# Performance work log

Measured on AMD Instinct MI355X. Metric: run time of the kernel, lower is better.

Reference implementation:

```python
"""Two layers of a hybrid diffusion / flow-matching backbone over latent tokens with an un-noised context prefix.

Each layer applies, to both the context tokens and the latent tokens with the SAME weights:
  adaLN-modulated RMSNorm -> one combined input projection whose columns are split between two parallel head groups:
    group A: bidirectional Gated Linear Attention (GLA, low-rank per-key-dim decay, chunked form), 4 heads
    group B: bidirectional Gated DeltaNet (centred short conv on q/k/v, per-head decay, delta rule, chunked WY form), 4 heads
  -> per-head RMSNorm * SiLU output gate per group -> concat over head groups -> one output projection -> gated residual add
  adaLN-modulated RMSNorm -> squared-ReLU MLP (4 * D_MODEL) -> gated residual add.
Latent tokens are modulated by c, context tokens by c_ctx. Context scans start from zero state; each latent scan
starts from the final context state of its own direction. Final RMSNorm on the latent stream.

Inputs:  x (BATCH, SEQ, D_MODEL), c (BATCH, D_MODEL), ctx (BATCH, CTX_LEN, D_MODEL), c_ctx (D_MODEL,), layer weights.
Output:  (BATCH, SEQ, D_MODEL) latent stream.
"""
import math
import jax, jax.numpy as jnp
from jax import lax
import numpy as np

D_MODEL = 1024
BATCH = 8
SEQ = 4096
DEPTH = 2

GRID_W = 64
CTX_LEN = 256
EPS = 1e-6

GLA_HEADS = 4
GLA_DK = D_MODEL // 16
GLA_DV = D_MODEL // 8
GLA_QK = GLA_HEADS * GLA_DK
GLA_V = GLA_HEADS * GLA_DV
GLA_RANK = 16
GLA_TAU = 16.0
GLA_CHUNK = 16

GDN_HEADS = 4
GDN_DK = D_MODEL // 8
GDN_DV = D_MODEL // 8
GDN_QK = GDN_HEADS * GDN_DK
GDN_V = GDN_HEADS * GDN_DV
GDN_CONV_DIM = 2 * GDN_QK + GDN_V
CONV_W = 3
GDN_CHUNK = 64

D_MIX = GLA_V + GDN_V
D_FF = 4 * D_MODEL
PROJ_WIDTHS = (GLA_QK, GLA_QK, GLA_V, GLA_V, GLA_RANK, GDN_CONV_DIM, GDN_V, 2 * GDN_HEADS, 2 * GDN_HEADS)
PROJ_DIM = GLA_QK * 2 + GLA_V * 2 + GLA_RANK + GDN_CONV_DIM + GDN_V + 4 * GDN_HEADS


def rmsnorm(x, g):
    xf = x.astype(jnp.float32)
    y = xf * lax.rsqrt(jnp.mean(xf * xf, axis=-1, keepdims=True) + EPS)
    return (y * g.astype(jnp.float32)).astype(x.dtype)


def l2norm(x):
    return x * lax.rsqrt(jnp.sum(x * x, axis=-1, keepdims=True) + EPS)


def _heads(u, n_heads):
    B, T, _ = u.shape
    return u.reshape(B, T, n_heads, -1).transpose(0, 2, 1, 3)


def short_conv(u, w, rows):
    B, T, C = u.shape
    if rows is not None:
        u = u.reshape(B, rows, GRID_W, C)
    pad = CONV_W // 2
    up = jnp.pad(u, [(0, 0)] * (u.ndim - 2) + [(pad, pad), (0, 0)])
    L = u.shape[-2]
    y = sum(w[i] * up[..., i:i + L, :] for i in range(CONV_W))
    return y.reshape(B, T, C)


def gla_chunked(q, k, v, log_a, S0):
    """GLA recurrence S_t = diag(a_t) S_{t-1} + k_t^T v_t, o_t = q_t S_t, chunked.
    q, k, log_a: (B,H,T,DK); v: (B,H,T,DV); S0: (B,H,DK,DV). Returns o (B,H,T,DV), S_T."""
    B, H, T, DK = q.shape
    DV = v.shape[-1]
    C = GLA_CHUNK
    N = T // C
    q = q.reshape(B, H, N, C, DK)
    k = k.reshape(B, H, N, C, DK)
    v = v.reshape(B, H, N, C, DV)
    b = jnp.cumsum(log_a.reshape(B, H, N, C, DK), axis=3)
    b_last = b[:, :, :, -1:, :]
    causal = jnp.tril(jnp.ones((C, C), dtype=bool))[:, :, None]
    diff = b[:, :, :, :, None, :] - b[:, :, :, None, :, :]
    decay = jnp.exp(jnp.where(causal, diff, -jnp.inf))
    scores = jnp.sum(q[:, :, :, :, None, :] * k[:, :, :, None, :, :] * decay, axis=-1)
    intra = jnp.einsum('bhnij,bhnje->bhnie', scores, v)
    dS = jnp.einsum('bhnjd,bhnje->bhnde', k * jnp.exp(b_last - b), v)
    a_chunk = jnp.exp(b_last[:, :, :, 0, :])

    def step(S, inp):
        a_n, dS_n = inp
        return a_n[..., None] * S + dS_n, S

    S_fin, S_prev = lax.scan(step, S0, (jnp.moveaxis(a_chunk, 2, 0), jnp.moveaxis(dS, 2, 0)))
    S_prev = jnp.moveaxis(S_prev, 0, 2)
    inter = jnp.einsum('bhnid,bhnde->bhnie', q * jnp.exp(b), S_prev)
    return (intra + inter).reshape(B, H, T, DV), S_fin


def gdn_chunked(q, k, v, log_alpha, beta, S0):
    """Gated delta rule S_t = a_t (I - b_t k_t k_t^T) S_{t-1} + b_t k_t v_t^T, o_t = S_t^T q_t, chunked (WY form).
    q, k: (B,H,T,DK); v: (B,H,T,DV); log_alpha, beta: (B,H,T); S0: (B,H,DK,DV)."""
    B, H, T, DK = q.shape
    DV = v.shape[-1]
    C = GDN_CHUNK
    N = T // C
    q = q.reshape(B, H, N, C, DK)
    k = k.reshape(B, H, N, C, DK)
    v = v.reshape(B, H, N, C, DV)
    beta = beta.reshape(B, H, N, C)
    g = jnp.cumsum(log_alpha.reshape(B, H, N, C), axis=-1)
    g_last = g[..., -1:]
    strict = jnp.tril(jnp.ones((C, C), dtype=bool), -1)
    incl = jnp.tril(jnp.ones((C, C), dtype=bool))
    gdiff = g[..., :, None] - g[..., None, :]
    kk = jnp.einsum('bhnid,bhnjd->bhnij', k, k)
    L = jnp.where(strict, beta[..., :, None] * kk * jnp.exp(jnp.where(strict, gdiff, 0.0)), 0.0)
    A = jnp.eye(C, dtype=L.dtype) + L
    U = lax.linalg.triangular_solve(A, beta[..., None] * v, left_side=True, lower=True, unit_diagonal=True)
    W = lax.linalg.triangular_solve(A, (beta * jnp.exp(g))[..., None] * k, left_side=True, lower=True,
                                    unit_diagonal=True)
    qk = jnp.einsum('bhnid,bhnjd->bhnij', q, k)
    Aqk = jnp.where(incl, qk * jnp.exp(jnp.where(incl, gdiff, 0.0)), 0.0)
    q_dec = q * jnp.exp(g)[..., None]
    k_dec = k * jnp.exp(g_last - g)[..., None]
    a_chunk = jnp.exp(g_last[..., 0])

    def step(S, inp):
        U_n, W_n, Aqk_n, qd_n, kd_n, a_n = inp
        delta = U_n - jnp.einsum('bhcd,bhde->bhce', W_n, S)
        o = jnp.einsum('bhcd,bhde->bhce', qd_n, S) + jnp.einsum('bhij,bhje->bhie', Aqk_n, delta)
        S_new = a_n[..., None, None] * S + jnp.einsum('bhcd,bhce->bhde', kd_n, delta)
        return S_new, o

    xs = tuple(jnp.moveaxis(t, 2, 0) for t in (U, W, Aqk, q_dec, k_dec, a_chunk))
    S_fin, o = lax.scan(step, S0, xs)
    return jnp.moveaxis(o, 0, 2).reshape(B, H, T, DV), S_fin


def prepare_mixers(h, w_in, w_lr, b_lr, conv_w, a_log, dt_bias, rows):
    f32 = jnp.float32
    B, T, _ = h.shape
    p = h @ w_in
    splits = np.cumsum(PROJ_WIDTHS)[:-1].tolist()
    q_a, k_a, v_a, g_a, r_a, qkv_b, g_b, a_b, beta_b = jnp.split(p, splits, axis=-1)
    gla_q = _heads(q_a.astype(f32), GLA_HEADS) * GLA_DK ** -0.5
    gla_k = _heads(k_a.astype(f32), GLA_HEADS)
    gla_v = _heads(v_a.astype(f32), GLA_HEADS)
    lr = jnp.einsum('btr,zrk->zbtk', r_a, w_lr) + b_lr[:, None, None, :]
    gla_log_a = (jax.nn.log_sigmoid(lr.astype(f32)) / GLA_TAU)
    gla_log_a = gla_log_a.reshape(2, B, T, GLA_HEADS, GLA_DK).transpose(0, 1, 3, 2, 4)
    qkv = jax.nn.silu(short_conv(qkv_b, conv_w, rows)).astype(f32)
    q_b, k_b, v_b = jnp.split(qkv, [GDN_QK, 2 * GDN_QK], axis=-1)
    gdn_q = l2norm(_heads(q_b, GDN_HEADS)) * GDN_DK ** -0.5
    gdn_k = l2norm(_heads(k_b, GDN_HEADS))
    gdn_v = _heads(v_b, GDN_HEADS)
    a = a_b.astype(f32).reshape(B, T, 2, GDN_HEADS)
    log_alpha = -jnp.exp(a_log.astype(f32)) * jax.nn.softplus(a + dt_bias.astype(f32))
    gdn_log_alpha = log_alpha.transpose(2, 0, 3, 1)
    gdn_beta = jax.nn.sigmoid(beta_b.astype(f32).reshape(B, T, 2, GDN_HEADS)).transpose(2, 0, 3, 1)
    return dict(gla_q=gla_q, gla_k=gla_k, gla_v=gla_v, gla_log_a=gla_log_a, gla_g=g_a.astype(f32),
                gdn_q=gdn_q, gdn_k=gdn_k, gdn_v=gdn_v, gdn_log_alpha=gdn_log_alpha, gdn_beta=gdn_beta,
                gdn_g=g_b.astype(f32))


def run_mixers(p, init):
    B = p['gla_q'].shape[0]
    if init is None:
        zg = jnp.zeros((B, GLA_HEADS, GLA_DK, GLA_DV), jnp.float32)
        zd = jnp.zeros((B, GDN_HEADS, GDN_DK, GDN_DV), jnp.float32)
        init = (zg, zg, zd, zd)
    o_gla, o_gdn, fin_gla, fin_gdn = 0.0, 0.0, [], []
    for d in range(2):
        f = (lambda u: jnp.flip(u, axis=2)) if d == 1 else (lambda u: u)
        oa, sa = gla_chunked(f(p['gla_q']), f(p['gla_k']), f(p['gla_v']), f(p['gla_log_a'][d]), init[d])
        ob, sb = gdn_chunked(f(p['gdn_q']), f(p['gdn_k']), f(p['gdn_v']), f(p['gdn_log_alpha'][d]),
                             f(p['gdn_beta'][d]), init[2 + d])
        o_gla = o_gla + f(oa)
        o_gdn = o_gdn + f(ob)
        fin_gla.append(sa)
        fin_gdn.append(sb)
    return o_gla, o_gdn, (fin_gla[0], fin_gla[1], fin_gdn[0], fin_gdn[1])


def merge_heads(o_gla, o_gdn, p, gla_norm_g, gdn_norm_g, w_out, dtype):
    B, _, T, _ = o_gla.shape
    ya = rmsnorm(o_gla, gla_norm_g).transpose(0, 2, 1, 3).reshape(B, T, GLA_V) * jax.nn.silu(p['gla_g'])
    yb = rmsnorm(o_gdn, gdn_norm_g).transpose(0, 2, 1, 3).reshape(B, T, GDN_V) * jax.nn.silu(p['gdn_g'])
    return jnp.concatenate([ya, yb], axis=-1).astype(dtype) @ w_out


def sq_relu_mlp(h, w1, w2):
    return jnp.square(jax.nn.relu(h @ w1)) @ w2


def setup_inputs(seed: int = 0) -> dict:
    key = jax.random.key(seed)
    ks = jax.random.split(key, 20)
    f32 = jnp.float32

    def nrm(k, shape, scale):
        return jax.random.normal(k, shape, f32) * scale

    x = nrm(ks[0], (BATCH, SEQ, D_MODEL), 1.0)
    c = nrm(ks[1], (BATCH, D_MODEL), 1.0)
    ctx = nrm(ks[2], (BATCH, CTX_LEN, D_MODEL), 1.0)
    c_ctx = nrm(ks[3], (D_MODEL,), 1.0)
    w_ada = nrm(ks[4], (DEPTH, D_MODEL, 6 * D_MODEL), 0.5 * D_MODEL ** -0.5)
    b_ada = nrm(ks[5], (DEPTH, 6 * D_MODEL), 0.01)
    norm1_g = 1.0 + nrm(ks[6], (DEPTH, D_MODEL), 0.02)
    norm2_g = 1.0 + nrm(ks[7], (DEPTH, D_MODEL), 0.02)
    w_in = nrm(ks[8], (DEPTH, D_MODEL, PROJ_DIM), D_MODEL ** -0.5)
    gla_w_lr = nrm(ks[9], (DEPTH, 2, GLA_RANK, GLA_QK), GLA_RANK ** -0.5)
    gla_b_lr = nrm(ks[10], (DEPTH, 2, GLA_QK), 0.1)
    gdn_conv_w = nrm(ks[11], (DEPTH, CONV_W, GDN_CONV_DIM), CONV_W ** -0.5)
    gdn_a_log = jnp.log(jax.random.uniform(ks[12], (DEPTH, 2, GDN_HEADS), f32, 1.0, 16.0))
    dt = jnp.exp(jax.random.uniform(ks[13], (DEPTH, 2, GDN_HEADS), f32, math.log(1e-3), math.log(1e-1)))
    gdn_dt_bias = dt + jnp.log(-jnp.expm1(-dt))
    gla_norm_g = 1.0 + nrm(ks[14], (DEPTH, GLA_DV), 0.02)
    gdn_norm_g = 1.0 + nrm(ks[15], (DEPTH, GDN_DV), 0.02)
    w_out = nrm(ks[16], (DEPTH, D_MIX, D_MODEL), D_MIX ** -0.5)
    w_ff1 = nrm(ks[17], (DEPTH, D_MODEL, D_FF), D_MODEL ** -0.5)
    w_ff2 = nrm(ks[18], (DEPTH, D_FF, D_MODEL), D_FF ** -0.5)
    final_norm_g = 1.0 + nrm(ks[19], (D_MODEL,), 0.02)
    return {"x": x, "c": c, "ctx": ctx, "c_ctx": c_ctx, "w_ada": w_ada, "b_ada": b_ada,
            "norm1_g": norm1_g, "norm2_g": norm2_g, "w_in": w_in, "gla_w_lr": gla_w_lr,
            "gla_b_lr": gla_b_lr, "gdn_conv_w": gdn_conv_w, "gdn_a_log": gdn_a_log,
            "gdn_dt_bias": gdn_dt_bias, "gla_norm_g": gla_norm_g, "gdn_norm_g": gdn_norm_g,
            "w_out": w_out, "w_ff1": w_ff1, "w_ff2": w_ff2, "final_norm_g": final_norm_g}


def reference(x, c, ctx, c_ctx, w_ada, b_ada, norm1_g, norm2_g, w_in, gla_w_lr, gla_b_lr, gdn_conv_w,
              gdn_a_log, gdn_dt_bias, gla_norm_g, gdn_norm_g, w_out, w_ff1, w_ff2, final_norm_g):
    B, T, _ = x.shape
    rows = T // GRID_W
    xc = ctx
    silu_c = jax.nn.silu(c)
    silu_cc = jax.nn.silu(c_ctx)
    for l in range(DEPTH):
        last = l == DEPTH - 1
        mod_x = (silu_c @ w_ada[l] + b_ada[l])[:, None, :]
        mod_c = silu_cc @ w_ada[l] + b_ada[l]
        sh1x, sc1x, gt1x, sh2x, sc2x, gt2x = jnp.split(mod_x, 6, axis=-1)
        sh1c, sc1c, gt1c, sh2c, sc2c, gt2c = jnp.split(mod_c, 6, axis=-1)
        hx = rmsnorm(x, norm1_g[l]) * (1.0 + sc1x) + sh1x
        hc = rmsnorm(xc, norm1_g[l]) * (1.0 + sc1c) + sh1c
        args = (w_in[l], gla_w_lr[l], gla_b_lr[l], gdn_conv_w[l], gdn_a_log[l], gdn_dt_bias[l])
        p_c = prepare_mixers(hc, *args, None)
        p_x = prepare_mixers(hx, *args, rows)
        oc_gla, oc_gdn, ctx_states = run_mixers(p_c, None)
        ox_gla, ox_gdn, _ = run_mixers(p_x, ctx_states)
        x = x + gt1x * merge_heads(ox_gla, ox_gdn, p_x, gla_norm_g[l], gdn_norm_g[l], w_out[l], x.dtype)
        hx2 = rmsnorm(x, norm2_g[l]) * (1.0 + sc2x) + sh2x
        x = x + gt2x * sq_relu_mlp(hx2, w_ff1[l], w_ff2[l])
        if not last:
            xc = xc + gt1c * merge_heads(oc_gla, oc_gdn, p_c, gla_norm_g[l], gdn_norm_g[l], w_out[l], xc.dtype)
            hc2 = rmsnorm(xc, norm2_g[l]) * (1.0 + sc2c) + sh2c
            xc = xc + gt2c * sq_relu_mlp(hc2, w_ff1[l], w_ff2[l])
    return rmsnorm(x, final_norm_g)
```

## Files before the change

### kernel.hip

```cpp
#ifndef EMU
#include <hip/hip_runtime.h>
#include <hip/hip_cooperative_groups.h>
#include <cstdio>
#include <cstdint>
namespace cg = cooperative_groups;
typedef short bf16x8 __attribute__((ext_vector_type(8)));
typedef short s16x4 __attribute__((ext_vector_type(4)));
typedef float f32x4 __attribute__((ext_vector_type(4)));
typedef float f32x2 __attribute__((ext_vector_type(2)));
typedef unsigned u32x4 __attribute__((ext_vector_type(4)));
typedef unsigned u32x2 __attribute__((ext_vector_type(2)));
#define LAS __attribute__((address_space(3)))
#define DEV __device__ __forceinline__
#define MDEV __device__ __forceinline__
#else
#define LAS
#define DEV static inline __attribute__((always_inline))
#define MDEV inline __attribute__((always_inline))
#endif
typedef unsigned short bf16_t;

#ifndef CFG_BATCH
#define CFG_BATCH 8
#define CFG_SEQ 4096
#define CFG_CTX 256
#endif
constexpr int D = 1024, NB = CFG_BATCH, SEQ = CFG_SEQ, CTX = CFG_CTX, FF = 4096, NP = 3840, NPROJ = 3616;
constexpr int RL = NB * SEQ, RC = NB * CTX, ROWS = RL + RC;
constexpr int NCL = SEQ / 64, NCC = CTX / 64, NCH = ROWS / 64;
constexpr int NMOD = NB + 1;
constexpr bool SKIP_CTX_LAST = (RL % 256 == 0);
constexpr int M_LAST = SKIP_CTX_LAST ? RL : ROWS;
constexpr float EPSN = 1e-6f;
static_assert(ROWS % 256 == 0 && SEQ % 64 == 0 && CTX % 64 == 0, "shape");
constexpr int NT = 512, NWAVE = 8;

constexpr size_t al256(size_t x) { return (x + 255) & ~(size_t)255; }
constexpr size_t WS_CTL = 0;                                   constexpr size_t CTL_BYTES = 65536;
constexpr size_t WS_MOD = WS_CTL + CTL_BYTES;                  constexpr size_t MOD_BYTES = al256((size_t)2 * NMOD * 6 * D * 4);
constexpr size_t WS_GS = WS_MOD + MOD_BYTES;                   constexpr size_t GS_BYTES = al256((size_t)2 * 2 * NMOD * D * 4);
constexpr size_t WS_SHW1 = WS_GS + GS_BYTES;                   constexpr size_t SHW1_BYTES = al256((size_t)2 * NMOD * NP * 4);
constexpr size_t WS_SHW2 = WS_SHW1 + SHW1_BYTES;               constexpr size_t SHW2_BYTES = al256((size_t)2 * NMOD * FF * 4);
constexpr size_t WS_SUMSQ = WS_SHW2 + SHW2_BYTES;              constexpr size_t SUMSQ_BYTES = al256((size_t)5 * ROWS * 4);
constexpr size_t WS_GATE = WS_SUMSQ + SUMSQ_BYTES;             constexpr size_t GATE_BYTES = al256((size_t)ROWS * 32 * 4);
constexpr size_t WS_XC = WS_GATE + GATE_BYTES;                 constexpr size_t XC_BYTES = al256((size_t)RC * D * 4);
constexpr size_t WS_WIN = WS_XC + XC_BYTES;                    constexpr size_t WIN_BYTES = al256((size_t)NP * D * 2);
constexpr size_t WS_WOUT = WS_WIN + 2 * WIN_BYTES;             constexpr size_t WOUT_BYTES = al256((size_t)D * D * 2);
constexpr size_t WS_WFF1 = WS_WOUT + WOUT_BYTES;               constexpr size_t WFF1_BYTES = al256((size_t)FF * D * 2);
constexpr size_t WS_WFF2 = WS_WFF1 + WFF1_BYTES;               constexpr size_t WFF2_BYTES = al256((size_t)D * FF * 2);
constexpr size_t WS_QKVNC = WS_WFF2 + WFF2_BYTES;              constexpr size_t QKVNC_BYTES = al256((size_t)RC * 1536 * 2);
constexpr size_t WS_YC = WS_QKVNC + QKVNC_BYTES;               constexpr size_t YC_BYTES = al256((size_t)RC * D * 2);
constexpr size_t WS_TEMP = WS_YC + YC_BYTES;
constexpr size_t SZA = (size_t)ROWS * D * 2;
constexpr size_t TAQK_ITEM = 8192 + 8192 + 1024;
constexpr size_t T_A = WS_TEMP;
constexpr size_t T_PG = WS_TEMP + SZA;
constexpr size_t T_PGLAQK = WS_TEMP + 2 * SZA;
constexpr size_t T_PGLAV = T_PGLAQK + SZA / 2;
constexpr size_t T_PGDN = WS_TEMP + 3 * SZA;
constexpr size_t T_TAQK = T_PGDN + SZA + SZA / 2;
constexpr size_t TAQK_BYTES = al256((size_t)NCH * 8 * TAQK_ITEM);
constexpr size_t T_OGDN = T_TAQK + TAQK_BYTES;
constexpr size_t T_OGLA = T_A;
constexpr size_t T_Y = T_PGLAQK;
constexpr size_t T_HID = T_PG;
constexpr size_t WS_END = T_OGDN + SZA;
static_assert(T_HID + (size_t)ROWS * FF * 2 <= WS_END, "hid fits");
static_assert(WS_END <= (size_t)512 * 1024 * 1024, "workspace budget (512 MiB)");

constexpr int LDS_BYTES = 163840;
constexpr int LDS_RING = 0;

#ifndef EMU
DEV f32x4 mfma16(bf16x8 a, bf16x8 b, f32x4 c) { return __builtin_amdgcn_mfma_f32_16x16x32_bf16(a, b, c, 0, 0, 0); }
DEV f32x4 mfma4f32(float a, float b, f32x4 c) { return __builtin_amdgcn_mfma_f32_16x16x4f32(a, b, c, 0, 0, 0); }
DEV void block_sync() { __syncthreads(); }
DEV float wshfl_xor(float v, int m) { return __shfl_xor(v, m); }
DEV float wshfl_up(float v, int d) { return __shfl_up(v, d); }
DEV float wshfl(float v, int l) { return __shfl(v, l); }
DEV s16x4 lds_tr16(const LAS unsigned char* p) { return __builtin_amdgcn_ds_read_tr16_b64_v4i16((LAS s16x4*)p); }
DEV void atomic_addf(float* p, float v) { atomicAdd(p, v); }
DEV float fexp(float x) { return __builtin_amdgcn_exp2f(x * 1.4426950408889634f); }
DEV float flog(float x) { return __builtin_amdgcn_logf(x) * 0.6931471805599453f; }
DEV float frcp(float x) { return __builtin_amdgcn_rcpf(x); }
DEV float frsq(float x) { return __builtin_amdgcn_rsqf(x); }
DEV float fexp_raw(float x) { return __builtin_amdgcn_exp2f(x * 1.4426950408889634f); }
DEV float flog_raw(float x) { return __builtin_amdgcn_logf(x) * 0.6931471805599453f; }
DEV int uniform_i(int x) { return __builtin_amdgcn_readfirstlane(x); }
DEV int opaque_i(int x) { asm volatile("" : "+v"(x)); return x; }
DEV void wave_sync() { asm volatile("s_waitcnt lgkmcnt(0)" ::: "memory"); __builtin_amdgcn_wave_barrier(); }
DEV int tidx() { return opaque_i((int)threadIdx.x); }
#else
DEV f32x4 mfma16(bf16x8 a, bf16x8 b, f32x4 c) { return emu_mfma16(a, b, c); }
DEV f32x4 mfma4f32(float a, float b, f32x4 c) { return emu_mfma4f32(a, b, c); }
DEV void block_sync() { emu_syncthreads(); }
DEV float wshfl_xor(float v, int m) { return emu_shfl_xor(v, m); }
DEV float wshfl_up(float v, int d) { return emu_shfl_up(v, d); }
DEV float wshfl(float v, int l) { return emu_shfl(v, l); }
DEV s16x4 lds_tr16(const unsigned char* p) { return emu_ds_read_tr16(p); }
DEV void atomic_addf(float* p, float v) { emu_atomic_add(p, v); }
DEV float fexp(float x) { return expf(x); }
DEV float flog(float x) { return logf(x); }
DEV float frcp(float x) { return 1.0f / x; }
DEV float frsq(float x) { return 1.0f / sqrtf(x); }
DEV float fexp_raw(float x) { return expf(x); }
DEV float flog_raw(float x) { return logf(x); }
DEV int uniform_i(int x) { return x; }
DEV int opaque_i(int x) { return x; }
DEV void wave_sync() { int z = 0; (void)emu_wave_exchange(&z, 4); }
DEV int tidx() { return (int)threadIdx.x; }
#endif
#ifndef EMU
#define VM_DRAIN() asm volatile("s_waitcnt vmcnt(0)" ::: "memory")
#define LGKM_DRAIN() asm volatile("s_waitcnt lgkmcnt(0)" ::: "memory")
#define RAW_BAR() __builtin_amdgcn_s_barrier()
#define SCHED_FENCE() __builtin_amdgcn_sched_barrier(0)
#else
#define VM_DRAIN()
#define LGKM_DRAIN()
#define RAW_BAR() emu_syncthreads()
#define SCHED_FENCE()
#endif
DEV unsigned f2bf(float f) { unsigned u = __builtin_bit_cast(unsigned, f); return (u + 0x7fffu + ((u >> 16) & 1u)) >> 16; }
#ifndef EMU
typedef __bf16 hwbf16x2 __attribute__((ext_vector_type(2)));
DEV unsigned pk2(float lo, float hi) { const f32x2 f = {lo, hi}; return __builtin_bit_cast(unsigned, __builtin_convertvector(f, hwbf16x2)); }
#else
DEV unsigned pk2(float lo, float hi) { return f2bf(lo) | (f2bf(hi) << 16); }
#endif
DEV float bf2f(unsigned short s) { return __builtin_bit_cast(float, (unsigned)s << 16); }
DEV float bflo(unsigned u) { return __builtin_bit_cast(float, u << 16); }
DEV float bfhi(unsigned u) { return __builtin_bit_cast(float, u & 0xffff0000u); }
DEV float silu_f(float x) { return x * frcp(1.f + fexp(-x)); }
DEV float sigmoid_f(float x) { return frcp(1.f + fexp(-x)); }
DEV float logsigmoid_f(float x) { return fminf(x, 0.f) - flog(1.f + fexp(-fabsf(x))); }
DEV float softplus_f(float x) { return fmaxf(x, 0.f) + log1pf(fexp(-fabsf(x))); }
DEV float wave_sum(float v) {
#pragma unroll
    for (int o = 1; o < 64; o <<= 1) v += wshfl_xor(v, o);
    return v;
}
DEV int mod_of_row(int row) { return row < RL ? row / SEQ : NB; }
DEV int win_src_col(int n) {
    if (n < 1536) return n;
    if (n < 3584) return n + 16;
    if (n < 3600) return n - 3584 + 1536;
    if (n < 3616) return n;
    return -1;
}

#define PROF_B(t)
#define PROF_E(t)
struct Params {
    const float *x, *c, *ctx, *c_ctx, *w_ada, *b_ada, *norm1_g, *norm2_g, *w_in, *gla_w_lr, *gla_b_lr, *gdn_conv_w, *gdn_a_log, *gdn_dt_bias,
        *gla_norm_g, *gdn_norm_g, *w_out, *w_ff1, *w_ff2, *final_norm_g;
    float* out; unsigned char* ws;
};

template <class VecFn, class ColFn>
DEV void gemv_item(LAS unsigned char* lds, VecFn vecfn, const float* W, int ldw, ColFn colfn, int n0, const float* bias, float* out, int ldo) {
    LAS float* vec = (LAS float*)lds;
    LAS float* red = (LAS float*)(lds + NMOD * D * 4);
    const int tid = tidx(), wave = tid >> 6, lane = tid & 63;
    static_assert((NMOD * D) % NT == 0, "vec staging");
    { float tmp[NMOD * D / NT];
#pragma unroll
      for (int u = 0; u < NMOD * D / NT; ++u) { const int i = tid + u * NT; tmp[u] = vecfn(i / D, i % D); }
#pragma unroll
      for (int u = 0; u < NMOD * D / NT; ++u) vec[tid + u * NT] = tmp[u]; }
    block_sync();
    const int sc = colfn(n0 + lane);
    float acc[NMOD];
#pragma unroll
    for (int b = 0; b < NMOD; ++b) acc[b] = 0.f;
    const int k0 = wave * (D / 8);
    const float* wp = W + (sc >= 0 ? sc : 0);
    const float wm = sc >= 0 ? 1.f : 0.f;
#pragma unroll 1
    for (int k = k0; k < k0 + D / 8; k += 64) {
        float w[64];
#pragma unroll
        for (int u = 0; u < 64; ++u) w[u] = wp[(size_t)(k + u) * ldw];
#pragma unroll
        for (int u = 0; u < 64; ++u) { const float wv = w[u] * wm;
#pragma unroll
            for (int b = 0; b < NMOD; ++b) acc[b] += vec[b * D + k + u] * wv; }
    }
#pragma unroll
    for (int b = 0; b < NMOD; ++b) red[(wave * NMOD + b) * 64 + lane] = acc[b];
    block_sync();
    for (int i = tid; i < NMOD * 64; i += NT) {
        const int b = i >> 6, ln = i & 63; float s = 0.f;
#pragma unroll
        for (int w = 0; w < 8; ++w) s += red[(w * NMOD + b) * 64 + ln];
        const int sc2 = colfn(n0 + ln);
        if (bias && sc2 >= 0) s += bias[sc2];
        out[(size_t)b * ldo + n0 + ln] = s;
    }
    block_sync();
}
struct CvItem { const float* W; bf16_t* WT; int K, ldw, nblk, r; bool win; };
DEV int cv_src_col(const CvItem& c, int n) { return c.win ? win_src_col(n) : n; }
DEV void cv_load(const CvItem& c, f32x4 (&tv)[16], int lane) {
    const int kb = c.r / c.nblk, nb = c.r % c.nblk, k0 = 64 * kb, n0 = 64 * nb;
    const int c4 = lane & 15, kr = lane >> 4;
    const int sc = cv_src_col(c, n0 + 4 * c4);
    const float* wp = c.W + (sc >= 0 ? sc : 0);
#pragma unroll
    for (int i = 0; i < 16; ++i) tv[i] = *(const f32x4*)(wp + (size_t)(k0 + kr + 4 * i) * c.ldw);
}
DEV void cv_finish(const CvItem& c, const f32x4 (&tv)[16], LAS float* scr, int lane) {
    const int kb = c.r / c.nblk, nb = c.r % c.nblk, k0 = 64 * kb, n0 = 64 * nb;
    const int c4 = lane & 15, kr = lane >> 4;
    const float wm = cv_src_col(c, n0 + 4 * c4) >= 0 ? 1.f : 0.f;
#pragma unroll
    for (int i = 0; i < 16; ++i) { LAS float* d = scr + (kr + 4 * i) * 65 + 4 * c4; const f32x4 v = tv[i] * wm; d[0] = v[0]; d[1] = v[1]; d[2] = v[2]; d[3] = v[3]; }
    wave_sync();
    const int cc = lane & 7;
#pragma unroll
    for (int j = 0; j < 8; ++j) { const int n = (lane >> 3) + 8 * j; const LAS float* sp = scr + (8 * cc) * 65 + n;
        u32x4 o; o.x = pk2(sp[0 * 65], sp[1 * 65]); o.y = pk2(sp[2 * 65], sp[3 * 65]); o.z = pk2(sp[4 * 65], sp[5 * 65]); o.w = pk2(sp[6 * 65], sp[7 * 65]);
        *(u32x4*)(c.WT + (size_t)(n0 + n) * c.K + k0 + 8 * cc) = o; }
    wave_sync();
}
struct ColId { MDEV int operator()(int n) const { return n; } };
struct ColWin { MDEV int operator()(int n) const { return win_src_col(n); } };

DEV CvItem cv_decode(const Params& P, int l, int it) {
    constexpr int I_IN = (D / 64) * (NP / 64), I_OUT = (D / 64) * (D / 64), I_F1 = (D / 64) * (FF / 64);
    int r = it; CvItem c;
    if (l == 0) {
        if (r < I_IN) { c.W = P.w_in; c.WT = (bf16_t*)(P.ws + WS_WIN); c.K = D; c.ldw = NPROJ; c.nblk = NP / 64; c.r = r; c.win = true; return c; } r -= I_IN;
        if (r < I_IN) { c.W = P.w_in + (size_t)D * NPROJ; c.WT = (bf16_t*)(P.ws + WS_WIN + WIN_BYTES); c.K = D; c.ldw = NPROJ; c.nblk = NP / 64; c.r = r; c.win = true; return c; } r -= I_IN;
    }
    c.win = false;
    if (r < I_OUT) { c.W = P.w_out + (size_t)l * D * D; c.WT = (bf16_t*)(P.ws + WS_WOUT); c.K = D; c.ldw = D; c.nblk = D / 64; c.r = r; return c; } r -= I_OUT;
    if (r < I_F1) { c.W = P.w_ff1 + (size_t)l * D * FF; c.WT = (bf16_t*)(P.ws + WS_WFF1); c.K = D; c.ldw = FF; c.nblk = FF / 64; c.r = r; return c; } r -= I_F1;
    c.W = P.w_ff2 + (size_t)l * FF * D; c.WT = (bf16_t*)(P.ws + WS_WFF2); c.K = FF; c.ldw = D; c.nblk = D / 64; c.r = r; return c;
}
DEV void convert_weights(const Params& P, LAS unsigned char* lds, int vb, int nvb, int layer_set) {
    const int tid = tidx(), wave = tid >> 6, lane = tid & 63;
    LAS float* scr = (LAS float*)(lds + wave * 16896);
    const int gw = vb * NWAVE + wave, NGW = nvb * NWAVE;
    constexpr int I_IN = (D / 64) * (NP / 64), I_OUT = (D / 64) * (D / 64), I_F1 = (D / 64) * (FF / 64), I_F2 = (FF / 64) * (D / 64);
    const int l = layer_set;
    const int nitems = (l == 0 ? 2 * I_IN : 0) + I_OUT + I_F1 + I_F2;
    int it = gw;
    if (it >= nitems) return;
    f32x4 ta[16], tb[16];
    CvItem ca = cv_decode(P, l, it), cb = ca;
    cv_load(ca, ta, lane);
#pragma unroll 1
    for (;;) {
        int itn = it + NGW; bool hn = itn < nitems;
        if (hn) { cb = cv_decode(P, l, itn); cv_load(cb, tb, lane); }
        cv_finish(ca, ta, scr, lane);
        if (!hn) break;
        it = itn; itn = it + NGW; hn = itn < nitems;
        if (hn) { ca = cv_decode(P, l, itn); cv_load(ca, ta, lane); }
        cv_finish(cb, tb, scr, lane);
        if (!hn) break;
        it = itn;
    }
}

DEV void phase0a(const Params& P, LAS unsigned char* lds, int vb, int nvb) {
    const int tid = tidx();
    { float* ss = (float*)(P.ws + WS_SUMSQ); for (size_t i = (size_t)vb * NT + tid; i < (size_t)5 * ROWS; i += (size_t)nvb * NT) ss[i] = 0.f; }
    float* MOD = (float*)(P.ws + WS_MOD);
    constexpr int NBLK = 6 * D / 64;
    for (int it = vb; it < 2 * NBLK; it += nvb) {
        const int l = it / NBLK, nb = it % NBLK;
        auto vf = [&](int b, int k) { const float v = b < NB ? P.c[(size_t)b * D + k] : P.c_ctx[k]; return silu_f(v); };
        gemv_item(lds, vf, P.w_ada + (size_t)l * D * 6 * D, 6 * D, ColId(), nb * 64, P.b_ada + (size_t)l * 6 * D, MOD + (size_t)l * NMOD * 6 * D, 6 * D);
    }
    block_sync();
    convert_weights(P, lds, vb, nvb, 0);
}

DEV void phase0b(const Params& P, LAS unsigned char* lds, int vb, int nvb) {
    const int tid = tidx(), wave = tid >> 6, lane = tid & 63;
    const float* MOD = (const float*)(P.ws + WS_MOD);
    { float* GS = (float*)(P.ws + WS_GS);
      for (int i = vb * NT + tid; i < 2 * 2 * NMOD * D; i += nvb * NT) {
          const int k = i % D, b = (i / D) % NMOD, wh = (i / (D * NMOD)) & 1, l = i / (D * NMOD * 2);
          const float g = (wh ? P.norm2_g : P.norm1_g)[l * D + k];
          GS[i] = g * (1.f + MOD[((size_t)l * NMOD + b) * 6 * D + (wh ? 4 : 1) * D + k]);
      } }
    constexpr int NB1 = NP / 64, NB2 = FF / 64;
    for (int it = vb; it < 2 * (NB1 + NB2); it += nvb) {
        const int l = it / (NB1 + NB2), r = it % (NB1 + NB2);
        if (r < NB1) {
            auto vf = [&](int b, int k) { return MOD[((size_t)l * NMOD + b) * 6 * D + 0 * D + k]; };
            gemv_item(lds, vf, P.w_in + (size_t)l * D * NPROJ, NPROJ, ColWin(), r * 64, nullptr, (float*)(P.ws + WS_SHW1) + (size_t)l * NMOD * NP, NP);
        } else {
            auto vf = [&](int b, int k) { return MOD[((size_t)l * NMOD + b) * 6 * D + 3 * D + k]; };
            gemv_item(lds, vf, P.w_ff1 + (size_t)l * D * FF, FF, ColId(), (r - NB1) * 64, nullptr, (float*)(P.ws + WS_SHW2) + (size_t)l * NMOD * FF, FF);
        }
    }
    bf16_t* A = (bf16_t*)(P.ws + T_A); float* ss = (float*)(P.ws + WS_SUMSQ);
    constexpr int NQ = ROWS / 4;
    const int gw = vb * NWAVE + wave, NGW = nvb * NWAVE;
    const int q_b = (int)(((long)gw * NQ) / NGW), q_e = (int)(((long)(gw + 1) * NQ) / NGW);
    f32x4 gsr[4]; int gs_b9 = -1;
#pragma unroll
    for (int j = 0; j < 4; ++j) gsr[j] = (f32x4){0.f, 0.f, 0.f, 0.f};
    auto loadq = [&](f32x4 (&v)[4][4], int q) {
#pragma unroll
        for (int u = 0; u < 4; ++u) { const int row = 4 * q + u;
            const float* xr = row < RL ? P.x + (size_t)row * D : P.ctx + (size_t)(row - RL) * D;
#pragma unroll
            for (int j = 0; j < 4; ++j) v[u][j] = *(const f32x4*)(xr + 4 * (64 * j + lane)); }
    };
    auto procq = [&](const f32x4 (&v)[4][4], int q) {
        const int b9 = mod_of_row(4 * q);
        if (b9 != gs_b9) { gs_b9 = b9;
#pragma unroll
            for (int j = 0; j < 4; ++j) { const int col = 4 * (64 * j + lane);
                const f32x4 g = *(const f32x4*)(P.norm1_g + col); const f32x4 c = *(const f32x4*)(MOD + (size_t)b9 * 6 * D + 1 * D + col);
                gsr[j] = g * (1.f + c); } }
#pragma unroll
        for (int u = 0; u < 4; ++u) { const int row = 4 * q + u; float s = 0.f;
#pragma unroll
            for (int j = 0; j < 4; ++j) {
                const int col = 4 * (64 * j + lane);
                const f32x4 x = v[u][j]; const f32x4 y = x * gsr[j];
                s += (x[0] * x[0] + x[1] * x[1]) + (x[2] * x[2] + x[3] * x[3]);
                u32x2 o; o.x = pk2(y[0], y[1]); o.y = pk2(y[2], y[3]);
                *(u32x2*)(A + (size_t)row * D + col) = o;
            }
            s = wave_sum(s);
            if (lane == 0) ss[row] = s; }
    };
    f32x4 va[4][4], vb2[4][4];
    if (q_b < q_e) loadq(va, q_b);
#pragma unroll 1
    for (int q = q_b; q < q_e; q += 2) {
        const bool h1 = q + 1 < q_e;
        if (h1) loadq(vb2, q + 1);
        procq(va, q);
        if (!h1) break;
        if (q + 2 < q_e) loadq(va, q + 2);
        procq(vb2, q + 1);
    }
}

namespace pg8 {
constexpr int BM = 256, BK = 64, HALF = 128, HTB = HALF * BK * 2, STAGE_BYTES = 8 * HTB, NXCD = 8, WGM = 8;
DEV int lds_byte(int r, int c) { const int st = (r >> 4) * 2 + (c >> 5), rr = r & 15, cc = c & 31, ob = rr * 64 + cc * 2; return st * 1024 + (ob ^ (((ob >> 9) & 1) << 5)); }
DEV void stage_rc(int b, int& R, int& C) { const int st = b / 1024, sb = b % 1024, swz = sb ^ (((sb >> 9) & 1) << 5); R = (st >> 1) * 16 + swz / 64; C = (st & 1) * 32 + (swz % 64) / 2; }
DEV int perm32(int rho) { const int n = rho >> 4, i = rho & 15; return 8 * (i >> 2) + 4 * n + (i & 3); }
struct Unit { int pm, pn; };
struct Gemm { const bf16_t* A; const bf16_t* Bt; int M, N, K; };
struct StaticOrder {
    int nM, nN, nwg, G, c;
    MDEV void init(int M, int N, int G_, int c_) { nM = M / BM; nN = N / BM; nwg = nM * nN; G = G_; c = c_; }
    MDEV void tile_of(long L, Unit& u) const {
        int wgid = (int)L; { const int q = nwg / NXCD, r = nwg % NXCD, xcd = wgid % NXCD, off = wgid / NXCD; wgid = (xcd < r ? xcd * (q + 1) : r * (q + 1) + (xcd - r) * q) + off; }
        const int nig = WGM * nN, gid = wgid / nig, fm = gid * WGM, gsz = (nM - fm) < WGM ? (nM - fm) : WGM;
        u.pm = fm + ((wgid % nig) % gsz); u.pn = (wgid % nig) / gsz;
    }
    MDEV bool next(int i, Unit& u) const { const long L = (long)i * G + c; if (L >= nwg) return false; tile_of(L, u); return true; }
};
struct SegOrder {
    StaticOrder so; int pm0, l0, lstride, lcount;
    MDEV void init(int pm0_, int npm, int N, int l0_, int lstride_, int lcount_) { so.init(npm * BM, N, 1, 0); pm0 = pm0_; l0 = l0_; lstride = lstride_; lcount = lcount_; }
    MDEV bool next(int i, Unit& u) const { if (i >= lcount) return false; const long L = (long)l0 + (long)i * lstride; if (L >= so.nwg) return false; so.tile_of(L, u); u.pm += pm0; return true; }
};
#ifndef EMU
DEV unsigned cvt_pk_bf16(float lo, float hi) { return pk2(lo, hi); }
DEV void glds16(const void* g, LAS unsigned char* l) { __builtin_amdgcn_global_load_lds((const unsigned*)g, (LAS unsigned*)l, 16, 0, 0); }
#define PG8_WAIT_V(n) asm volatile("s_waitcnt vmcnt(" #n ")" ::: "memory")
#define PG8_WAIT_L(n) asm volatile("s_waitcnt lgkmcnt(" #n ")" ::: "memory")
#define PG8_BAR __builtin_amdgcn_s_barrier()
#define PG8_SCHED __builtin_amdgcn_sched_barrier(0)
#define PG8_PRIO(x) __builtin_amdgcn_s_setprio(x)
#else
DEV unsigned cvt_pk_bf16(float lo, float hi) { return pk2(lo, hi); }
DEV void glds16(const void* g, unsigned char* l) { memcpy(l + (threadIdx.x & 63) * 16, g, 16); }
#define PG8_WAIT_V(n)
#define PG8_WAIT_L(n)
#define PG8_BAR emu_syncthreads()
#define PG8_SCHED
#define PG8_PRIO(x)
#endif

template <class Epi, class Sched>
DEV void gemm_phase(LAS unsigned char* lds, const Gemm g, const Sched& S, const Epi& E) {
    const int tid = tidx(), wid = uniform_i(tid >> 6), lane = tid & 63, wr = wid >> 2, wc = wid & 3, fr = lane & 15, fq = lane >> 4;
    const int K = g.K, nt = K / BK;
    unsigned voffA[2], voffB[2];
#pragma unroll
    for (int i = 0; i < 2; ++i) { int R, C; stage_rc(tid * 16 + i * 8192, R, C); const int Rb = Epi::PERM ? ((R & ~31) + perm32(R & 31)) : R;
        voffA[i] = (unsigned)(R * K + C) * 2u; voffB[i] = (unsigned)(Rb * K + C) * 2u; }
    const size_t kstep = (size_t)(BK * 2);
    const size_t hstep = (size_t)HALF * K * 2;
    const size_t tstep = 2 * hstep;
    const unsigned ldsw = (unsigned)wid * 1024u;
    const int aoff = lds_byte(wr * 64 + fr, fq * 8), boff = lds_byte(wc * 32 + fr, fq * 8);
#define PG8_SA(b, h) (((b) * 2 + (h)) * HTB)
#define PG8_SB(b, h) ((4 + (b) * 2 + (h)) * HTB)
#define PG8_STAGE(bufoff, gbase, voff) do { _Pragma("unroll") for (int _i = 0; _i < 2; ++_i) \
        glds16((const char*)(gbase) + (voff)[_i], lds + (bufoff) + ldsw + _i * 8192); } while (0)
#define PG8_LDA(dst, b, h) do { _Pragma("unroll") for (int m = 0; m < 4; ++m) _Pragma("unroll") for (int k = 0; k < 2; ++k) dst[m][k] = *(const LAS bf16x8*)(lds + PG8_SA(b, h) + aoff + m * 2048 + k * 1024); } while (0)
#define PG8_LDB(dst, b, h) do { _Pragma("unroll") for (int n = 0; n < 2; ++n) _Pragma("unroll") for (int k = 0; k < 2; ++k) dst[n][k] = *(const LAS bf16x8*)(lds + PG8_SB(b, h) + boff + n * 2048 + k * 1024); } while (0)
#define PG8_MMA(ai, bj, At, Bt) do { PG8_PRIO(1); _Pragma("unroll") for (int m = 0; m < 4; ++m) _Pragma("unroll") for (int n = 0; n < 2; ++n) _Pragma("unroll") for (int k = 0; k < 2; ++k) \
        acc[ai][bj][m][n] = mfma16(Bt[n][k], At[m][k], acc[ai][bj][m][n]); PG8_PRIO(0); } while (0)
    Unit cur, nxt; int ui = 0;
    if (!S.next(0, cur)) return;
    f32x4 acc[2][2][4][2];
#pragma unroll
    for (int a = 0; a < 2; ++a)
#pragma unroll
        for (int b = 0; b < 2; ++b)
#pragma unroll
            for (int m = 0; m < 4; ++m)
#pragma unroll
                for (int n = 0; n < 2; ++n) acc[a][b][m][n] = (f32x4){0.f, 0.f, 0.f, 0.f};
    bf16x8 At[4][2], B0[2][2], B1[2][2];
    const char* cA = (const char*)g.A + (size_t)cur.pm * tstep; const char* cB = (const char*)g.Bt + (size_t)cur.pn * tstep;
    PG8_STAGE(PG8_SB(0, 0), cB, voffB); PG8_STAGE(PG8_SB(0, 1), cB + hstep, voffB); PG8_STAGE(PG8_SA(0, 0), cA, voffA); PG8_STAGE(PG8_SA(0, 1), cA + hstep, voffA);
    if (wr == 1) PG8_BAR;
    PG8_WAIT_V(2); PG8_BAR;
    PG8_STAGE(PG8_SB(1, 0), cB + kstep, voffB); PG8_STAGE(PG8_SA(1, 0), cA + kstep, voffA); PG8_STAGE(PG8_SB(1, 1), cB + hstep + kstep, voffB);
    PG8_WAIT_V(6); PG8_BAR;
    for (;;) {
        const bool has_next = S.next(ui + 1, nxt);
        const char* nA = has_next ? (const char*)g.A + (size_t)nxt.pm * tstep : cA; const char* nB = has_next ? (const char*)g.Bt + (size_t)nxt.pn * tstep : cB;
        for (int t = 0; t < nt; t += 2) {
            const bool last = (t == nt - 2);
            const char* a1 = cA + (size_t)(t + 1) * kstep;
            const char* a2 = last ? nA : cA + (size_t)(t + 2) * kstep; const char* b2 = last ? nB : cB + (size_t)(t + 2) * kstep;
            const char* a3 = a2 + kstep; const char* b3 = b2 + kstep;
            PG8_LDB(B0, 0, 0); PG8_LDB(B1, 0, 1); PG8_SCHED; PG8_LDA(At, 0, 0); PG8_STAGE(PG8_SA(1, 1), a1 + hstep, voffA);
            PG8_WAIT_V(8); PG8_WAIT_L(0); PG8_BAR; PG8_MMA(0, 0, At, B0); PG8_MMA(0, 1, At, B1); PG8_BAR; PG8_SCHED;
            PG8_LDA(At, 0, 1); PG8_STAGE(PG8_SB(0, 0), b2, voffB); PG8_STAGE(PG8_SB(0, 1), b2 + hstep, voffB); PG8_STAGE(PG8_SA(0, 0), a2, voffA);
            PG8_WAIT_V(8); PG8_WAIT_L(0); PG8_BAR; PG8_MMA(1, 0, At, B0); PG8_MMA(1, 1, At, B1); PG8_BAR; PG8_SCHED;
            PG8_LDB(B0, 1, 0); PG8_LDB(B1, 1, 1); PG8_SCHED; PG8_LDA(At, 1, 0); PG8_STAGE(PG8_SA(0, 1), a2 + hstep, voffA);
            PG8_WAIT_V(8); PG8_WAIT_L(0); PG8_BAR; PG8_MMA(0, 0, At, B0); PG8_MMA(0, 1, At, B1); PG8_BAR; PG8_SCHED;
            PG8_LDA(At, 1, 1); PG8_STAGE(PG8_SB(1, 0), b3, voffB); PG8_STAGE(PG8_SB(1, 1), b3 + hstep, voffB); PG8_STAGE(PG8_SA(1, 0), a3, voffA);
            PG8_WAIT_V(8); PG8_WAIT_L(0); PG8_BAR; PG8_MMA(1, 0, At, B0); PG8_MMA(1, 1, At, B1); PG8_BAR; PG8_SCHED;
        }
        if (wr == 0) PG8_BAR;
        E(acc, cur, wr, wc, fr, fq);
        if (!has_next) break;
#pragma unroll
        for (int a = 0; a < 2; ++a)
#pragma unroll
            for (int b = 0; b < 2; ++b)
#pragma unroll
                for (int m = 0; m < 4; ++m)
#pragma unroll
                    for (int n = 0; n < 2; ++n) acc[a][b][m][n] = (f32x4){0.f, 0.f, 0.f, 0.f};
        cur = nxt; cA = nA; cB = nB; ++ui;
        if (wr == 1) PG8_BAR;
    }
    PG8_WAIT_V(0);
    PG8_BAR;
#undef PG8_SA
#undef PG8_SB
#undef PG8_STAGE
#undef PG8_LDA
#undef PG8_LDB
#undef PG8_MMA
}

struct EpiIn {
    static constexpr bool PERM = true;
    const float* sumsq; const float* shw; unsigned char* ws;
    MDEV void operator()(const f32x4 (&acc)[2][2][4][2], const Unit& u, int wr, int wc, int fr, int fq) const {
        const int pn = u.pn;
        bf16_t* base; int ld, cofs;
        if (pn < 2) { base = (bf16_t*)(ws + T_PGLAQK); ld = 512; cofs = pn * 256; }
        else if (pn < 4) { base = (bf16_t*)(ws + T_PGLAV); ld = 512; cofs = (pn - 2) * 256; }
        else if (pn < 6) { base = (bf16_t*)(ws + T_PG); ld = 1024; cofs = (pn - 4) * 256; }
        else if (pn < 12) { base = (bf16_t*)(ws + T_PGDN); ld = 1536; cofs = (pn - 6) * 256; }
        else if (pn < 14) { base = (bf16_t*)(ws + T_PG); ld = 1024; cofs = 512 + (pn - 12) * 256; }
        else { base = nullptr; ld = 0; cofs = 0; }
        const int lc = wc * 32 + 8 * fq;
        const int r0 = u.pm * BM + wr * 64 + fr;
        const int b9t = mod_of_row(u.pm * BM); const bool uni = b9t == mod_of_row(u.pm * BM + BM - 1);
        float ssv[2][4];
#pragma unroll
        for (int ai = 0; ai < 2; ++ai)
#pragma unroll
            for (int m = 0; m < 4; ++m) ssv[ai][m] = sumsq[r0 + ai * HALF + m * 16];
        f32x4 bv[2][2];
        { const float* sh = shw + (size_t)b9t * NP + pn * BM + lc;
#pragma unroll
          for (int bj = 0; bj < 2; ++bj) { bv[bj][0] = *(const f32x4*)(sh + bj * HALF); bv[bj][1] = *(const f32x4*)(sh + bj * HALF + 4); } }
#pragma unroll
        for (int ai = 0; ai < 2; ++ai)
#pragma unroll
            for (int m = 0; m < 4; ++m) {
                const int row = r0 + ai * HALF + m * 16;
                const float rstd = frsq(ssv[ai][m] * (1.0f / D) + EPSN);
                if (!uni) { const float* sh = shw + (size_t)mod_of_row(row) * NP + pn * BM + lc;
#pragma unroll
                    for (int bj = 0; bj < 2; ++bj) { bv[bj][0] = *(const f32x4*)(sh + bj * HALF); bv[bj][1] = *(const f32x4*)(sh + bj * HALF + 4); } }
                if (base) {
#pragma unroll
                    for (int bj = 0; bj < 2; ++bj) {
                        const f32x4 v0 = acc[ai][bj][m][0] * rstd + bv[bj][0], v1 = acc[ai][bj][m][1] * rstd + bv[bj][1];
                        u32x4 w; w.x = cvt_pk_bf16(v0[0], v0[1]); w.y = cvt_pk_bf16(v0[2], v0[3]); w.z = cvt_pk_bf16(v1[0], v1[1]); w.w = cvt_pk_bf16(v1[2], v1[3]);
                        *(u32x4*)(base + (size_t)row * ld + cofs + lc + bj * HALF) = w;
                    }
                } else if (wc == 0) {
                    float* gp = (float*)(ws + WS_GATE) + (size_t)row * 32 + lc;
                    *(f32x4*)gp = acc[ai][0][m][0] * rstd + bv[0][0]; *(f32x4*)(gp + 4) = acc[ai][0][m][1] * rstd + bv[0][1];
                }
            }
    }
};
struct EpiFF1 {
    static constexpr bool PERM = true;
    const float* sumsq; const float* shw; bf16_t* hid;
    MDEV void operator()(const f32x4 (&acc)[2][2][4][2], const Unit& u, int wr, int wc, int fr, int fq) const {
        const int c0 = u.pn * BM + wc * 32 + 8 * fq;
        const int r0 = u.pm * BM + wr * 64 + fr;
        const int b9t = mod_of_row(u.pm * BM); const bool uni = b9t == mod_of_row(u.pm * BM + BM - 1);
        float ssv[2][4];
#pragma unroll
        for (int ai = 0; ai < 2; ++ai)
#pragma unroll
            for (int m = 0; m < 4; ++m) ssv[ai][m] = sumsq[r0 + ai * HALF + m * 16];
        f32x4 bv[2][2];
        { const float* sh = shw + (size_t)b9t * FF + c0;
#pragma unroll
          for (int bj = 0; bj < 2; ++bj) { bv[bj][0] = *(const f32x4*)(sh + bj * HALF); bv[bj][1] = *(const f32x4*)(sh + bj * HALF + 4); } }
#pragma unroll
        for (int ai = 0; ai < 2; ++ai)
#pragma unroll
            for (int m = 0; m < 4; ++m) {
                const int row = r0 + ai * HALF + m * 16;
                const float rstd = frsq(ssv[ai][m] * (1.0f / D) + EPSN);
                if (!uni) { const float* sh = shw + (size_t)mod_of_row(row) * FF + c0;
#pragma unroll
                    for (int bj = 0; bj < 2; ++bj) { bv[bj][0] = *(const f32x4*)(sh + bj * HALF); bv[bj][1] = *(const f32x4*)(sh + bj * HALF + 4); } }
#pragma unroll
                for (int bj = 0; bj < 2; ++bj) {
                    f32x4 v0 = acc[ai][bj][m][0] * rstd + bv[bj][0], v1 = acc[ai][bj][m][1] * rstd + bv[bj][1];
#pragma unroll
                    for (int e = 0; e < 4; ++e) { const float a = fmaxf(v0[e], 0.f), b = fmaxf(v1[e], 0.f); v0[e] = a * a; v1[e] = b * b; }
                    u32x4 w; w.x = cvt_pk_bf16(v0[0], v0[1]); w.y = cvt_pk_bf16(v0[2], v0[3]); w.z = cvt_pk_bf16(v1[0], v1[1]); w.w = cvt_pk_bf16(v1[2], v1[3]);
                    *(u32x4*)(hid + (size_t)row * FF + c0 + bj * HALF) = w;
                }
            }
    }
};
struct EpiRes {
    static constexpr bool PERM = false;
    const float* res_lat; const float* res_ctx;
    float* out_lat; float* out_ctx;
    const float* gt;
    const float* gsn;
    bf16_t* anext; float* ssn;
    MDEV void operator()(const f32x4 (&acc)[2][2][4][2], const Unit& u, int wr, int wc, int fr, int fq) const {
        const int c0 = u.pn * BM + wc * 32 + 4 * fq;
        float part[2][4];
        const int b9t = mod_of_row(u.pm * BM); const bool uni = b9t == mod_of_row(u.pm * BM + BM - 1);
        f32x4 gtv[2][2], gsv[2][2];
#pragma unroll
        for (int bj = 0; bj < 2; ++bj)
#pragma unroll
            for (int n = 0; n < 2; ++n) { const int col = c0 + bj * HALF + n * 16;
                gtv[bj][n] = *(const f32x4*)(gt + (size_t)b9t * 6 * D + col); gsv[bj][n] = gsn ? *(const f32x4*)(gsn + (size_t)b9t * D + col) : (f32x4){0.f, 0.f, 0.f, 0.f}; }
#pragma unroll
        for (int aim = 0; aim < 4; ++aim) {
            const int ai = aim >> 1;
            f32x4 rv[2][2][2];
#pragma unroll
            for (int m2 = 0; m2 < 2; ++m2) { const int m = 2 * (aim & 1) + m2; const int row = u.pm * BM + ai * HALF + wr * 64 + m * 16 + fr;
                const float* rp = row < RL ? res_lat + (size_t)row * D : res_ctx + (size_t)(row - RL) * D;
#pragma unroll
                for (int bj = 0; bj < 2; ++bj)
#pragma unroll
                    for (int n = 0; n < 2; ++n) rv[m2][bj][n] = *(const f32x4*)(rp + c0 + bj * HALF + n * 16); }
#pragma unroll
            for (int m2 = 0; m2 < 2; ++m2) {
                const int m = 2 * (aim & 1) + m2;
                const int row = u.pm * BM + ai * HALF + wr * 64 + m * 16 + fr;
                float* op = row < RL ? out_lat + (size_t)row * D : out_ctx + (size_t)(row - RL) * D;
                if (!uni) { const int b9 = mod_of_row(row);
#pragma unroll
                    for (int bj = 0; bj < 2; ++bj)
#pragma unroll
                        for (int n = 0; n < 2; ++n) { const int col = c0 + bj * HALF + n * 16;
                            gtv[bj][n] = *(const f32x4*)(gt + (size_t)b9 * 6 * D + col); if (gsn) gsv[bj][n] = *(const f32x4*)(gsn + (size_t)b9 * D + col); } }
                float s = 0.f;
#pragma unroll
                for (int bj = 0; bj < 2; ++bj)
#pragma unroll
                    for (int n = 0; n < 2; ++n) {
                        const int col = c0 + bj * HALF + n * 16;
                        const f32x4 xn = rv[m2][bj][n] + gtv[bj][n] * acc[ai][bj][m][n];
                        *(f32x4*)(op + col) = xn;
                        s += (xn[0] * xn[0] + xn[1] * xn[1]) + (xn[2] * xn[2] + xn[3] * xn[3]);
                        if (gsn) { const f32x4 gs = gsv[bj][n]; u32x2 w; w.x = cvt_pk_bf16(xn[0] * gs[0], xn[1] * gs[1]); w.y = cvt_pk_bf16(xn[2] * gs[2], xn[3] * gs[3]);
                            *(u32x2*)(anext + (size_t)row * D + col) = w; }
                    }
                part[ai][m] = s;
            }
        }
        if (ssn) {
#pragma unroll
            for (int ai = 0; ai < 2; ++ai) {
                float v[4];
#pragma unroll
                for (int m = 0; m < 4; ++m) { float s = part[ai][m]; s += wshfl_xor(s, 16); s += wshfl_xor(s, 32); v[m] = s; }
                const float mine = fq == 0 ? v[0] : fq == 1 ? v[1] : fq == 2 ? v[2] : v[3];
                atomic_addf(ssn + u.pm * BM + ai * HALF + wr * 64 + fq * 16 + fr, mine);
            }
        }
    }
};
}

DEV int swz256(int row, int chunk16) { return row * 256 + (((chunk16) ^ (row & 15)) << 4); }
DEV bf16_t* gdn_qkvn_row(unsigned char* ws, int row) {
    return row < RL ? (bf16_t*)(ws + T_PGDN) + (size_t)row * 1536 : (bf16_t*)(ws + WS_QKVNC) + (size_t)(row - RL) * 1536;
}
#ifndef EMU
DEV unsigned row_ror1(unsigned v) { return (unsigned)__builtin_amdgcn_update_dpp(0, (int)v, 0x121, 0xf, 0xf, false); }
DEV unsigned row_ror15(unsigned v) { return (unsigned)__builtin_amdgcn_update_dpp(0, (int)v, 0x12f, 0xf, 0xf, false); }
#else
DEV unsigned row_ror1(unsigned v) { const int l = threadIdx.x & 63; return __builtin_bit_cast(unsigned, emu_shfl(__builtin_bit_cast(float, v), (l & ~15) | ((l - 1) & 15))); }
DEV unsigned row_ror15(unsigned v) { const int l = threadIdx.x & 63; return __builtin_bit_cast(unsigned, emu_shfl(__builtin_bit_cast(float, v), (l & ~15) | ((l + 1) & 15))); }
#endif
DEV u32x4 ror1x4(const u32x4 v) { const unsigned a = v.x, b = v.y, c = v.z, d = v.w; u32x4 r; r.x = row_ror1(a); r.y = row_ror1(b); r.z = row_ror1(c); r.w = row_ror1(d); return r; }
DEV u32x4 ror15x4(const u32x4 v) { const unsigned a = v.x, b = v.y, c = v.z, d = v.w; u32x4 r; r.x = row_ror15(a); r.y = row_ror15(b); r.z = row_ror15(c); r.w = row_ror15(d); return r; }
DEV u32x4 shfl4(const u32x4 v, int src) {
    const unsigned a = v.x, b = v.y, c = v.z, d = v.w;
    u32x4 r;
    r.x = __builtin_bit_cast(unsigned, wshfl(__builtin_bit_cast(float, a), src));
    r.y = __builtin_bit_cast(unsigned, wshfl(__builtin_bit_cast(float, b), src));
    r.z = __builtin_bit_cast(unsigned, wshfl(__builtin_bit_cast(float, c), src));
    r.w = __builtin_bit_cast(unsigned, wshfl(__builtin_bit_cast(float, d), src));
    return r;
}
DEV void gdn_conv_unit(const Params& P, const LAS float* cwl, int l, int gc, int h, int part, int lane) {
    const int fr = lane & 15, fq = lane >> 4;
    const int row0 = gc * 64; const bool is_ctx = row0 >= RL;
    const bf16_t* raw = (const bf16_t*)(P.ws + T_PGDN) + part * 512 + h * 128 + 8 * fq;
    u32x4 c0[4][4], hp[4], hn[4];
#pragma unroll
    for (int it = 0; it < 4; ++it)
#pragma unroll
        for (int s4 = 0; s4 < 4; ++s4) c0[it][s4] = *(const u32x4*)(raw + (size_t)(row0 + 16 * it + fr) * 1536 + 32 * s4);
    { bool hasp = false, hasn = false;
      if (is_ctx) { const int pos0 = (row0 - RL) % CTX; hasp = pos0 > 0; hasn = pos0 + 64 < CTX; }
      const unsigned mp = hasp ? 0xffffffffu : 0u, mn = hasn ? 0xffffffffu : 0u;
      const bf16_t* rp = raw + (size_t)(hasp ? row0 - 1 : row0) * 1536; const bf16_t* rn = raw + (size_t)(hasn ? row0 + 64 : row0) * 1536;
#pragma unroll
      for (int s4 = 0; s4 < 4; ++s4) { hp[s4] = *(const u32x4*)(rp + 32 * s4) & mp; hn[s4] = *(const u32x4*)(rn + 32 * s4) & mn; } }
    const LAS float* cwp = cwl + part * 512 + h * 128 + 8 * fq;
#pragma unroll
    for (int it = 0; it < 4; ++it) {
        float y[4][8]; float ssq = 0.f;
#pragma unroll
        for (int s4 = 0; s4 < 4; ++s4) {
            const u32x4 up = ror1x4(c0[it][s4]), dn = ror15x4(c0[it][s4]);
            u32x4 upb, dnb;
            if (it > 0) upb = ror1x4(c0[it > 0 ? it - 1 : 0][s4]); else upb = hp[s4];
            if (it < 3) dnb = ror15x4(c0[it < 3 ? it + 1 : 3][s4]); else dnb = hn[s4];
            const u32x4 cm = fr > 0 ? up : upb, cp = fr < 15 ? dn : dnb, cc = c0[it][s4];
            const LAS float* cw = cwp + 32 * s4;
            f32x4 w0[2], w1[2], w2[2];
#pragma unroll
            for (int e = 0; e < 2; ++e) { w0[e] = *(const LAS f32x4*)(cw + 4 * e); w1[e] = *(const LAS f32x4*)(cw + 1536 + 4 * e); w2[e] = *(const LAS f32x4*)(cw + 3072 + 4 * e); }
#pragma unroll
            for (int j = 0; j < 4; ++j) {
                const int e = j >> 1, o = (j & 1) * 2;
                const float a = w0[e][o] * bflo(cm[j]) + w1[e][o] * bflo(cc[j]) + w2[e][o] * bflo(cp[j]);
                const float b = w0[e][o + 1] * bfhi(cm[j]) + w1[e][o + 1] * bfhi(cc[j]) + w2[e][o + 1] * bfhi(cp[j]);
                const float sa = silu_f(a), sb = silu_f(b);
                y[s4][2 * j] = sa; y[s4][2 * j + 1] = sb; ssq += sa * sa + sb * sb;
            }
        }
        float scale = 1.f;
        if (part < 2) { ssq += wshfl_xor(ssq, 16); ssq += wshfl_xor(ssq, 32); scale = 1.0f / sqrtf(ssq + EPSN); if (part == 0) scale *= 0.08838834764831845f; }
        bf16_t* orow = gdn_qkvn_row(P.ws, row0 + 16 * it + fr) + part * 512 + h * 128 + 8 * fq;
#pragma unroll
        for (int s4 = 0; s4 < 4; ++s4) { u32x4 w;
#pragma unroll
            for (int j = 0; j < 4; ++j) w[j] = pk2(y[s4][2 * j] * scale, y[s4][2 * j + 1] * scale);
            *(u32x4*)(orow + 32 * s4) = w; }
        SCHED_FENCE();
    }
}
DEV void gdn_mat_unit(const Params& P, LAS unsigned char* slot, LAS float* gb, int l, int gc, int h, int dir, int lane) {
    const int fr = lane & 15, fq = lane >> 4;
    const int row0 = gc * 64;
    unsigned char* item = P.ws + T_TAQK + (size_t)((gc * 4 + h) * 2 + dir) * TAQK_ITEM;
    bf16x8 Qf[4][4], Kf[4][4];
    { const bf16_t* qn0 = gdn_qkvn_row(P.ws, row0 + fr) + h * 128 + 8 * fq;
#pragma unroll
      for (int it = 0; it < 4; ++it)
#pragma unroll
        for (int s4 = 0; s4 < 4; ++s4) { Qf[it][s4] = *(const bf16x8*)(qn0 + (size_t)it * 16 * 1536 + 32 * s4); Kf[it][s4] = *(const bf16x8*)(qn0 + 512 + (size_t)it * 16 * 1536 + 32 * s4); } }
    { const int tok = dir ? 63 - lane : lane;
      const float* gr = (const float*)(P.ws + WS_GATE) + (size_t)(row0 + tok) * 32;
      const float av = gr[16 + dir * 4 + h], bbv = gr[24 + dir * 4 + h];
      const float la = -fexp(P.gdn_a_log[(l * 2 + dir) * 4 + h]) * softplus_f(av + P.gdn_dt_bias[(l * 2 + dir) * 4 + h]);
      const float beta = sigmoid_f(bbv);
      float g = la;
#pragma unroll
      for (int o = 1; o < 64; o <<= 1) { const float t = wshfl_up(g, o); if (lane >= o) g += t; }
      const float gl = wshfl(g, 63);
      gb[tok] = g; gb[64 + tok] = beta;
      float* sc = (float*)(item + 16384);
      sc[tok] = fexp(g); sc[64 + tok] = fexp(gl - g); sc[128 + tok] = beta; sc[192 + tok] = fexp(gl); }
    wave_sync();
    float gi[4][4], bi[4][4], gjv[4];
#pragma unroll
    for (int it = 0; it < 4; ++it) { const f32x4 gv = *(const LAS f32x4*)(gb + 16 * it + 4 * fq), bv = *(const LAS f32x4*)(gb + 64 + 16 * it + 4 * fq);
#pragma unroll
        for (int r = 0; r < 4; ++r) { gi[it][r] = gv[r]; bi[it][r] = bv[r]; } }
#pragma unroll
    for (int jt = 0; jt < 4; ++jt) gjv[jt] = gb[16 * jt + fr];
#pragma unroll
    for (int it = 0; it < 4; ++it)
#pragma unroll
        for (int jt = 0; jt < 4; ++jt) {
            f32x4 c = {0.f, 0.f, 0.f, 0.f};
            if (dir ? jt >= it : jt <= it) {
#pragma unroll
            for (int s4 = 0; s4 < 4; ++s4) c = mfma16(Qf[it][s4], Kf[jt][s4], c);
            }
            const int j = 16 * jt + fr; const float gj = gjv[jt];
#pragma unroll
            for (int r = 0; r < 4; ++r) { const int i = 16 * it + 4 * fq + r; const bool keep = dir ? j >= i : j <= i;
                const float v = c[r] * fexp(fminf(gi[it][r] - gj, 0.f)) * (keep ? 1.f : 0.f);
                *(LAS bf16_t*)(slot + (i * 64 + j) * 2) = (bf16_t)f2bf(v); }
        }
    wave_sync();
#pragma unroll 1
    for (int q = 0; q < 8; ++q) { const int off = (lane + 64 * q) * 16; *(u32x4*)(item + 8192 + off) = *(const LAS u32x4*)(slot + off); }
    wave_sync();
    LAS float* W = (LAS float*)slot;
#pragma unroll
    for (int it = 0; it < 4; ++it)
#pragma unroll
        for (int jt = 0; jt < 4; ++jt) {
            f32x4 c = {0.f, 0.f, 0.f, 0.f};
            if (dir ? jt >= it : jt <= it) {
#pragma unroll
            for (int s4 = 0; s4 < 4; ++s4) c = mfma16(Kf[it][s4], Kf[jt][s4], c);
            }
            const int j = 16 * jt + fr, jp = dir ? 63 - j : j; const float gj = gjv[jt];
#pragma unroll
            for (int r = 0; r < 4; ++r) { const int i = 16 * it + 4 * fq + r, ip = dir ? 63 - i : i;
                W[jp * 64 + ip] = bi[it][r] * c[r] * fexp(fminf(gi[it][r] - gj, 0.f)) * (jp < ip ? 1.f : 0.f); }
        }
    wave_sync();
    const int nj = dir ? 63 - lane : lane;
#pragma unroll
    for (int bk = 0; bk < 4; ++bk) {
        if (bk > 0) {
#pragma unroll
            for (int nt = 0; nt < bk; ++nt) {
                f32x4 acc = {0.f, 0.f, 0.f, 0.f};
#pragma unroll
                for (int m0 = 16 * nt; m0 < 16 * bk; m0 += 4) {
                    const int m = m0 + fq;
                    const float av = W[m * 64 + 16 * bk + fr];
                    const float xv = W[m * 64 + 16 * nt + fr];
                    const float bvv = (16 * nt + fr <= m) ? xv : 0.f;
                    acc = mfma4f32(av, bvv, acc);
                }
                wave_sync();
#pragma unroll
                for (int r = 0; r < 4; ++r) W[(16 * bk + 4 * fq + r) * 64 + 16 * nt + fr] = acc[r];
            }
            wave_sync();
        }
        float v[16];
#pragma unroll
        for (int r = 0; r < 16; ++r) { const float a = (bk > 0 && lane < 16 * bk) ? W[(16 * bk + r) * 64 + lane] : 0.f; v[r] = ((16 * bk + r == lane) ? 1.f : 0.f) - a; }
#pragma unroll
        for (int rp = 0; rp < 15; ++rp) {
            const float xp = v[rp];
            const LAS float* lrow = W + (16 * bk + rp) * 64 + 16 * bk;
#pragma unroll
            for (int q4 = (rp + 1) / 4; q4 < 4; ++q4) { const f32x4 lv = *(const LAS f32x4*)(lrow + 4 * q4);
#pragma unroll
                for (int e = 0; e < 4; ++e) if (4 * q4 + e > rp) v[4 * q4 + e] -= lv[e] * xp; }
        }
        wave_sync();
#pragma unroll
        for (int r = 0; r < 16; ++r) if (lane <= 16 * bk + r) W[(16 * bk + r) * 64 + lane] = v[r];
        wave_sync();
    }
    float x[64];
#pragma unroll
    for (int i = 0; i < 64; ++i) x[i] = lane <= i ? W[i * 64 + lane] : 0.f;
    wave_sync();
#pragma unroll
    for (int i = 0; i < 64; ++i) { const int ni = dir ? 63 - i : i; *(LAS bf16_t*)(slot + (ni * 64 + nj) * 2) = (bf16_t)f2bf(x[i]); }
    wave_sync();
#pragma unroll 1
    for (int q = 0; q < 8; ++q) { const int off = (lane + 64 * q) * 16; *(u32x4*)(item + off) = *(const LAS u32x4*)(slot + off); }
    wave_sync();
}
constexpr int PREP_CW = 0, PREP_SLOT0 = 18432, PREP_SLOT_STRIDE = 17408;
constexpr size_t CTL_QUEUE_OFS = 20480;
DEV int queue_pull(const Params& P, int inst, int vb, int first, int total, int lane) {
    unsigned* head = (unsigned*)(P.ws + WS_CTL + CTL_QUEUE_OFS + (size_t)(inst * 8 + (vb & 7)) * 256);
    unsigned k = 0;
#ifndef EMU
    if (lane == 0) k = __hip_atomic_fetch_add(head, 1u, __ATOMIC_RELAXED, __HIP_MEMORY_SCOPE_AGENT);
    k = (unsigned)__builtin_amdgcn_readfirstlane((int)k);
#else
    if (lane == 0) k = __atomic_fetch_add(head, 1u, __ATOMIC_SEQ_CST);
    k = __builtin_bit_cast(unsigned, wshfl(__builtin_bit_cast(float, k), 0));
#endif
    const long u = (long)first + (vb & 7) + 8l * k;
    return u < total ? (int)u : -1;
}
constexpr int GDN_ITEMS = NB * 16, GLA_ITEMS = NB * 8;
DEV void phase_prep_a(const Params& P, LAS unsigned char* lds, int l, int vb, int nvb) {
    const int tid = tidx(), wave = uniform_i(tid >> 6), lane = tid & 63;
    LAS float* cwl = (LAS float*)(lds + PREP_CW);
    { float tmp[9];
#pragma unroll
      for (int u = 0; u < 9; ++u) tmp[u] = P.gdn_conv_w[(size_t)l * 3 * 1536 + tid + u * NT];
#pragma unroll
      for (int u = 0; u < 9; ++u) cwl[tid + u * NT] = tmp[u]; }
    block_sync();
#pragma unroll 1
    for (int it = vb * NWAVE + wave; it >= 0 && it < NCH * 12; it = queue_pull(P, 2 * l, vb, nvb * NWAVE, NCH * 12, lane)) { const int part = it % 3, gh = it / 3; gdn_conv_unit(P, cwl, l, gh >> 2, gh & 3, part, opaque_i(lane)); }
    block_sync();
    if (l == 1 && nvb <= GDN_ITEMS + GLA_ITEMS) convert_weights(P, lds, vb, nvb, 1);
}
DEV void phase_prep_b(const Params& P, LAS unsigned char* lds, int l, int vb, int nvb) {
    const int tid = tidx(), wave = uniform_i(tid >> 6), lane = tid & 63;
    LAS unsigned char* slot = lds + wave * PREP_SLOT_STRIDE;
#pragma unroll 1
    for (int it = vb * NWAVE + wave; it >= 0 && it < NCH * 8; it = queue_pull(P, 2 * l + 1, vb, nvb * NWAVE, NCH * 8, lane)) gdn_mat_unit(P, slot, (LAS float*)(slot + 16384), l, it >> 3, (it >> 1) & 3, it & 1, opaque_i(lane));
    block_sync();
}

DEV int swz128(int row, int chunk16) { return row * 128 + (((chunk16) ^ ((row >> 1) & 7)) << 4); }
DEV bf16x8 pack_bf8(const f32x4& a, const f32x4& b) {
    u32x4 w; w.x = pk2(a[0], a[1]); w.y = pk2(a[2], a[3]); w.z = pk2(b[0], b[1]); w.w = pk2(b[2], b[3]); return __builtin_bit_cast(bf16x8, w);
}
DEV bf16x8 join_s4(const s16x4& a, const s16x4& b) { return (bf16x8){a[0], a[1], a[2], a[3], b[0], b[1], b[2], b[3]}; }
DEV bf16x8 afrag_pi256(const LAS unsigned char* tile, int row, int s, int fq) {
    const u32x2 lo = *(const LAS u32x2*)(tile + swz256(row, 4 * s + (fq >> 1)) + (fq & 1) * 8);
    const u32x2 hi = *(const LAS u32x2*)(tile + swz256(row, 4 * s + 2 + (fq >> 1)) + (fq & 1) * 8);
    return __builtin_bit_cast(bf16x8, (u32x4){lo.x, lo.y, hi.x, hi.y});
}
DEV bf16x8 afrag_pi128(const LAS unsigned char* tile, int row, int s, int fq) {
    const u32x2 lo = *(const LAS u32x2*)(tile + swz128(row, 4 * s + (fq >> 1)) + (fq & 1) * 8);
    const u32x2 hi = *(const LAS u32x2*)(tile + swz128(row, 4 * s + 2 + (fq >> 1)) + (fq & 1) * 8);
    return __builtin_bit_cast(bf16x8, (u32x4){lo.x, lo.y, hi.x, hi.y});
}
constexpr int GB_K = 0, GB_Q = 16384, GB_T = 32768, GB_AQ = 40960, GB_V = 49152, GB_SC = 57344, GB_SIZE = 58368;

DEV void gdn_chunk_of_step(int b, int dir, int s, int& gc) {
    if (s < NCC) { const int c = dir ? NCC - 1 - s : s; gc = RL / 64 + b * NCC + c; }
    else { const int c2 = s - NCC; const int c = dir ? NCL - 1 - c2 : c2; gc = b * NCL + c; }
}
DEV void gdn_issue_loads(const Params& P, LAS unsigned char* buf, int lw, int lane, int gc, int h, int dir, int dvh);
DEV void gdn_issue_loads(const Params& P, LAS unsigned char* buf, int lw, int lane, int gc, int h, int dir, int dvh) {
    const int row0 = gc * 64;
    const unsigned char* item = P.ws + T_TAQK + (size_t)((gc * 4 + h) * 2 + dir) * TAQK_ITEM;
#pragma unroll
    for (int jj = 0; jj < 4; ++jj) { const int j = 4 * jj + lw, r = 4 * j + (lane >> 4), ch = (lane & 15) ^ (r & 15);
        const bf16_t* rp = gdn_qkvn_row(P.ws, row0 + r) + h * 128 + ch * 8;
        pg8::glds16(rp, buf + GB_Q + 1024 * j); pg8::glds16(rp + 512, buf + GB_K + 1024 * j); }
#pragma unroll
    for (int jj = 0; jj < 2; ++jj) { const int j = 4 * jj + lw, r = 8 * j + (lane >> 3), pos = lane & 7, ch = pos ^ ((r >> 1) & 7);
        pg8::glds16(item + (r * 64 + ch * 8) * 2, buf + GB_T + 1024 * j); pg8::glds16(item + 8192 + (r * 64 + ch * 8) * 2, buf + GB_AQ + 1024 * j);
        pg8::glds16(gdn_qkvn_row(P.ws, row0 + r) + 1024 + h * 128 + dvh * 64 + pos * 8, buf + GB_V + 1024 * j); }
    if (lw == 0) pg8::glds16(item + 16384 + lane * 16, buf + GB_SC);
}
DEV void gdn_scan_item(const Params& P, LAS unsigned char* lds, int item, bool ctx_out) {
    const int tid = tidx(), wave = uniform_i(tid >> 6), lane0 = tid & 63;
    const int b = item % NB, rest = item / NB, h = rest >> 2, dir = (rest >> 1) & 1, dvh = rest & 1;
    constexpr int NS = NCC + NCL;
    const bool loader = wave >= 4; const int lw = wave - 4;
    int gc;
    if (loader) { gdn_chunk_of_step(b, dir, 0, gc); gdn_issue_loads(P, lds, lw, lane0, gc, h, dir, dvh); }
    f32x4 S[8];
#pragma unroll
    for (int i = 0; i < 8; ++i) S[i] = (f32x4){0.f, 0.f, 0.f, 0.f};
    if (loader) VM_DRAIN();
    RAW_BAR();
    for (int s = 0; s < NS; ++s) {
        LAS unsigned char* buf = lds + (s & 1) * GB_SIZE;
        if (loader) {
            if (s + 1 < NS) { gdn_chunk_of_step(b, dir, s + 1, gc); gdn_issue_loads(P, lds + ((s + 1) & 1) * GB_SIZE, lw, opaque_i(lane0), gc, h, dir, dvh); }
        } else {
            gdn_chunk_of_step(b, dir, s, gc);
            const int row0 = gc * 64, n0 = 16 * wave;
            const int lane = opaque_i(lane0), fr = lane & 15, fq = lane >> 4;
            const LAS float* SC = (const LAS float*)(buf + GB_SC);
            bf16x8 Sb[4];
#pragma unroll
            for (int k = 0; k < 4; ++k) Sb[k] = pack_bf8(S[2 * k], S[2 * k + 1]);
            f32x4 rr[4];
            { bf16x8 Af[4][4];
#pragma unroll
              for (int mt = 0; mt < 4; ++mt)
#pragma unroll
                for (int k = 0; k < 4; ++k) Af[mt][k] = afrag_pi256(buf + GB_K, 16 * mt + fr, k, fq);
              f32x4 acc[4];
#pragma unroll
              for (int mt = 0; mt < 4; ++mt) acc[mt] = (f32x4){0.f, 0.f, 0.f, 0.f};
#pragma unroll
              for (int k = 0; k < 4; ++k)
#pragma unroll
                for (int mt = 0; mt < 4; ++mt) acc[mt] = mfma16(Af[mt][k], Sb[k], acc[mt]);
#pragma unroll
              for (int mt = 0; mt < 4; ++mt) {
                const f32x4 eg = *(const LAS f32x4*)(SC + 16 * mt + 4 * fq), be = *(const LAS f32x4*)(SC + 128 + 16 * mt + 4 * fq);
#pragma unroll
                for (int j = 0; j < 4; ++j) { const float v = bf2f(*(const LAS bf16_t*)(buf + GB_V + (16 * mt + 4 * fq + j) * 128 + (n0 + fr) * 2)); rr[mt][j] = be[j] * (v - eg[j] * acc[mt][j]); }
              } }
            SCHED_FENCE();
            bf16x8 Rb[2] = {pack_bf8(rr[0], rr[1]), pack_bf8(rr[2], rr[3])};
            f32x4 dl[4];
            { bf16x8 Tf[4][2];
#pragma unroll
              for (int it = 0; it < 4; ++it)
#pragma unroll
                for (int k = 0; k < 2; ++k) Tf[it][k] = afrag_pi128(buf + GB_T, 16 * it + fr, k, fq);
#pragma unroll
              for (int it = 0; it < 4; ++it) dl[it] = (f32x4){0.f, 0.f, 0.f, 0.f};
#pragma unroll
              for (int k = 0; k < 2; ++k)
#pragma unroll
                for (int it = 0; it < 4; ++it) dl[it] = mfma16(Tf[it][k], Rb[k], dl[it]); }
            SCHED_FENCE();
            bf16x8 Db[2] = {pack_bf8(dl[0], dl[1]), pack_bf8(dl[2], dl[3])};
            { f32x4 ds[4];
#pragma unroll
              for (int mt = 0; mt < 4; ++mt) { const f32x4 el = *(const LAS f32x4*)(SC + 64 + 16 * mt + 4 * fq); ds[mt] = dl[mt] * el; }
              bf16x8 Dp[2] = {pack_bf8(ds[0], ds[1]), pack_bf8(ds[2], ds[3])};
              const float ach = SC[192];
#pragma unroll
              for (int dkt = 0; dkt < 8; ++dkt) S[dkt] = S[dkt] * ach;
#pragma unroll
              for (int hf = 0; hf < 2; ++hf) {
                  bf16x8 Kt[4][2];
#pragma unroll
                  for (int d4 = 0; d4 < 4; ++d4)
#pragma unroll
                    for (int k = 0; k < 2; ++k) {
                        const int dkt = 4 * hf + d4;
                        const int row = 32 * k + 4 * fq + ((lane >> 2) & 3), ch = 2 * dkt + ((lane & 3) >> 1), off = (lane & 1) * 8;
                        Kt[d4][k] = join_s4(lds_tr16(buf + GB_K + swz256(row, ch) + off), lds_tr16(buf + GB_K + swz256(row + 16, ch) + off));
                    }
#pragma unroll
                  for (int k = 0; k < 2; ++k)
#pragma unroll
                    for (int d4 = 0; d4 < 4; ++d4) S[4 * hf + d4] = mfma16(Kt[d4][k], Dp[k], S[4 * hf + d4]);
                  SCHED_FENCE();
              } }
            SCHED_FENCE();
            const bool want_o = ctx_out || row0 < RL;
            if (want_o) {
                LAS unsigned char* ost = lds + 2 * GB_SIZE + wave * 2048;
                f32x4 oa[4];
                { bf16x8 Qf[4][4];
#pragma unroll
                  for (int it = 0; it < 4; ++it)
#pragma unroll
                    for (int k = 0; k < 4; ++k) Qf[it][k] = afrag_pi256(buf + GB_Q, 16 * it + fr, k, fq);
#pragma unroll
                  for (int it = 0; it < 4; ++it) oa[it] = (f32x4){0.f, 0.f, 0.f, 0.f};
#pragma unroll
                  for (int k = 0; k < 4; ++k)
#pragma unroll
                    for (int it = 0; it < 4; ++it) oa[it] = mfma16(Qf[it][k], Sb[k], oa[it]); }
                SCHED_FENCE();
                { bf16x8 Gf[4][2];
#pragma unroll
                  for (int it = 0; it < 4; ++it)
#pragma unroll
                    for (int k = 0; k < 2; ++k) Gf[it][k] = afrag_pi128(buf + GB_AQ, 16 * it + fr, k, fq);
#pragma unroll
                  for (int it = 0; it < 4; ++it) oa[it] = oa[it] * *(const LAS f32x4*)(SC + 16 * it + 4 * fq);
#pragma unroll
                  for (int k = 0; k < 2; ++k)
#pragma unroll
                    for (int it = 0; it < 4; ++it) oa[it] = mfma16(Gf[it][k], Db[k], oa[it]); }
#pragma unroll
                for (int it = 0; it < 4; ++it)
#pragma unroll
                    for (int j = 0; j < 4; ++j) *(LAS bf16_t*)(ost + (16 * it + 4 * fq + j) * 32 + fr * 2) = (bf16_t)f2bf(oa[it][j]);
                wave_sync();
                bf16_t* og = (bf16_t*)(P.ws + T_OGDN) + ((size_t)dir * ROWS + row0) * 512 + h * 128 + dvh * 64 + n0;
#pragma unroll
                for (int i = 0; i < 2; ++i) { const int c = lane + 64 * i, row = c >> 1, half = c & 1;
                    *(u32x4*)(og + (size_t)row * 512 + half * 8) = *(const LAS u32x4*)(ost + row * 32 + half * 16); }
            }
        }
        if (loader) VM_DRAIN(); else LGKM_DRAIN();
        RAW_BAR();
    }
    VM_DRAIN(); block_sync();
}

constexpr int GL_RAW = 0, GL_RA = 32768, GL_V = 40960, GL_QK = 73728, GL_P = 106496, GL_VEC = 114688, GL_OST = 116736;
struct GlaDmaOff { unsigned qk[2], v[4], ra; };
DEV void gla_dma_offsets(GlaDmaOff& o, int pw, int lane) {
#pragma unroll
    for (int jj = 0; jj < 2; ++jj) { const int j = 4 * jj + pw, r = 8 * j + (lane >> 3), ch = (lane & 7) ^ ((r >> 1) & 7); o.qk[jj] = (unsigned)(r * 512 + ch * 8) * 2u; }
#pragma unroll
    for (int jj = 0; jj < 4; ++jj) { const int j = 4 * jj + pw, r = 4 * j + (lane >> 4), ch = (lane & 15) ^ (r & 15); o.v[jj] = (unsigned)(r * 512 + ch * 8) * 2u; }
    { const int idx = pw * 64 + lane, r = idx >> 2, c4 = idx & 3; o.ra = (unsigned)(r * 32 + c4 * 4) * 4u; }
}
DEV void gla_issue_raw(const Params& P, LAS unsigned char* lds, int slot, int pw, const GlaDmaOff& o, int gc, int h) {
    const size_t row0 = (size_t)gc * 64;
    const unsigned char* qk = P.ws + T_PGLAQK + (row0 * 512 + h * 64) * 2;
    LAS unsigned char* dst = lds + GL_RAW + slot * 16384;
#pragma unroll
    for (int jj = 0; jj < 2; ++jj) { const int j = 4 * jj + pw; pg8::glds16(qk + o.qk[jj], dst + 1024 * j); pg8::glds16(qk + 512 + o.qk[jj], dst + 8192 + 1024 * j); }
    pg8::glds16(P.ws + WS_GATE + row0 * 128 + o.ra, lds + GL_RA + slot * 4096 + 1024 * pw);
}
DEV void gla_issue_v(const Params& P, LAS unsigned char* lds, int slot, int pw, const GlaDmaOff& o, int gc, int h) {
    const unsigned char* vp = P.ws + T_PGLAV + ((size_t)gc * 64 * 512 + h * 128) * 2;
#pragma unroll
    for (int jj = 0; jj < 4; ++jj) { const int j = 4 * jj + pw; pg8::glds16(vp + o.v[jj], lds + GL_V + slot * 16384 + 1024 * j); }
}
template <bool BARB, int DIRC>
DEV void gla_alpha(LAS unsigned char* lds, int rslot, int oslot, int pw, int lane, const float (&wb)[4], float blr, const int (&offr)[4]) {
    constexpr int dir = DIRC, mtstep = DIRC ? -2048 : 2048;
    const int c = lane & 15, g = lane >> 4, dk = 16 * pw + c;
    const LAS float* RA = (const LAS float*)(lds + GL_RA + rslot * 4096);
    float bcs[4][4]; float toff = 0.f, bmid = 0.f;
    const int ra0 = (dir ? 63 - c : c) * 16 + g, rastep = dir ? -256 : 256;
#pragma unroll
    for (int mt = 0; mt < 4; ++mt) {
        f32x4 acc = {0.f, 0.f, 0.f, 0.f};
#pragma unroll
        for (int kk = 0; kk < 4; ++kk) acc = mfma4f32(RA[ra0 + mt * rastep + 4 * kk], wb[kk], acc);
        float run = 0.f;
#pragma unroll
        for (int r = 0; r < 4; ++r) { const float x = acc[r] + blr; run += (fminf(x, 0.f) - flog_raw(1.f + fexp_raw(-fabsf(x)))) * (1.0f / 16.0f); bcs[mt][r] = run; }
        const float t0 = wshfl(run, c), t1 = wshfl(run, c + 16), t2 = wshfl(run, c + 32), t3 = wshfl(run, c + 48);
        const float goff = (g > 0 ? t0 : 0.f) + (g > 1 ? t1 : 0.f) + (g > 2 ? t2 : 0.f);
#pragma unroll
        for (int r = 0; r < 4; ++r) bcs[mt][r] += toff + goff;
        toff += (t0 + t1) + (t2 + t3);
        if (mt == 1) bmid = toff;
    }
    const float blast = toff;
    if (BARB) { LGKM_DRAIN(); PROF_B(10); RAW_BAR(); PROF_E(10); }
    const LAS unsigned char* rq = lds + GL_RAW + rslot * 16384; LAS unsigned char* oq = lds + GL_QK + oslot * 16384;
    bf16_t qr[4][4], kr[4][4];
#pragma unroll
    for (int mt = 0; mt < 4; ++mt)
#pragma unroll
        for (int r = 0; r < 4; ++r) { const int off = offr[r] + mt * mtstep; qr[mt][r] = *(const LAS bf16_t*)(rq + off); kr[mt][r] = *(const LAS bf16_t*)(rq + 8192 + off); }
#pragma unroll
    for (int mt = 0; mt < 4; ++mt)
#pragma unroll
        for (int r = 0; r < 4; ++r) { const float bb = bcs[mt][r];
            const int off = offr[r] + mt * mtstep;
            const float ef = fexp_raw(bb - bmid), eb = frcp(ef);
            const float qv = bf2f(qr[mt][r]) * 0.125f * ef, kv = bf2f(kr[mt][r]) * eb;
            const unsigned pr = pk2(qv, kv);
            *(LAS bf16_t*)(oq + off) = (bf16_t)(pr & 0xffffu); *(LAS bf16_t*)(oq + 8192 + off) = (bf16_t)(pr >> 16); }
    if (g == 0) { LAS float* VEC = (LAS float*)(lds + GL_VEC + oslot * 1024); VEC[dk] = fexp_raw(bmid); VEC[64 + dk] = fexp_raw(blast - bmid); VEC[128 + dk] = fexp_raw(blast); }
}
DEV void gla_scan_item(const Params& P, LAS unsigned char* lds, int l, int item, bool ctx_out) {
    const int tid = tidx(), wave = uniform_i(tid >> 6), lane0 = tid & 63;
    const int b = item % NB, rest = item / NB, h = rest >> 1, dir = rest & 1;
    constexpr int NS = NCC + NCL;
    const bool producer = wave >= 4; const int pw = wave - 4, cw = wave;
    int gc;
    if (producer) {
        float wl[4];
        { const int dk = 16 * pw + (lane0 & 15);
#pragma unroll
          for (int kk = 0; kk < 4; ++kk) wl[kk] = P.gla_w_lr[(((size_t)l * 2 + dir) * 16 + 4 * kk + (lane0 >> 4)) * 256 + h * 64 + dk]; }
        const float blr = P.gla_b_lr[((size_t)l * 2 + dir) * 256 + h * 64 + 16 * pw + (lane0 & 15)];
        int offr[4];
        { const int dk = 16 * pw + (lane0 & 15), g = lane0 >> 4;
#pragma unroll
          for (int r = 0; r < 4; ++r) { const int ip = 4 * g + r, tok = dir ? 63 - ip : ip; offr[r] = swz128(tok, dk >> 3) + (dk & 7) * 2; } }
        GlaDmaOff dmo; gla_dma_offsets(dmo, pw, lane0);
        gdn_chunk_of_step(b, dir, 0, gc); gla_issue_raw(P, lds, 0, pw, dmo, gc, h); gla_issue_v(P, lds, 0, pw, dmo, gc, h);
        if (NS > 1) { gdn_chunk_of_step(b, dir, 1, gc); gla_issue_raw(P, lds, 1, pw, dmo, gc, h); }
        VM_DRAIN(); RAW_BAR();
        if (dir) gla_alpha<false, 1>(lds, 0, 0, pw, lane0, wl, blr, offr); else gla_alpha<false, 0>(lds, 0, 0, pw, lane0, wl, blr, offr);
        LGKM_DRAIN(); RAW_BAR();
#pragma unroll 1
        for (int s = 0; s < NS; ++s) {
            const int lane = opaque_i(lane0);
            if (s + 2 < NS) { gdn_chunk_of_step(b, dir, s + 2, gc); gla_issue_raw(P, lds, s & 1, pw, dmo, gc, h); }
            if (s + 1 < NS) { gdn_chunk_of_step(b, dir, s + 1, gc); gla_issue_v(P, lds, (s + 1) & 1, pw, dmo, gc, h);
                if (dir) gla_alpha<true, 1>(lds, (s + 1) & 1, (s + 1) & 1, pw, lane, wl, blr, offr); else gla_alpha<true, 0>(lds, (s + 1) & 1, (s + 1) & 1, pw, lane, wl, blr, offr); }
            else { RAW_BAR(); }
            PROF_B(12); VM_DRAIN(); PROF_E(12); LGKM_DRAIN(); PROF_B(11); RAW_BAR(); PROF_E(11);
        }
    } else {
        f32x4 S[4][2];
#pragma unroll
        for (int i = 0; i < 4; ++i) { S[i][0] = (f32x4){0.f, 0.f, 0.f, 0.f}; S[i][1] = (f32x4){0.f, 0.f, 0.f, 0.f}; }
        RAW_BAR(); RAW_BAR();
#pragma unroll 1
        for (int s = 0; s < NS; ++s) {
            const int lane = opaque_i(lane0), fr = lane & 15, fq = lane >> 4;
            gdn_chunk_of_step(b, dir, s, gc); const int row0 = gc * 64;
            const LAS unsigned char* QT = lds + GL_QK + (s & 1) * 16384; const LAS unsigned char* KT = QT + 8192;
            const LAS unsigned char* VT = lds + GL_V + (s & 1) * 16384; const LAS float* VEC = (const LAS float*)(lds + GL_VEC + (s & 1) * 1024);
            { const int it = cw;
              bf16x8 qa[2] = {*(const LAS bf16x8*)(QT + swz128(16 * it + fr, fq)), *(const LAS bf16x8*)(QT + swz128(16 * it + fr, 4 + fq))};
              bf16x8 kb[4][2];
#pragma unroll
              for (int jt = 0; jt < 4; ++jt)
#pragma unroll
                  for (int k = 0; k < 2; ++k) kb[jt][k] = *(const LAS bf16x8*)(KT + swz128(16 * jt + fr, 4 * k + fq));
              f32x4 pa[4];
#pragma unroll
              for (int jt = 0; jt < 4; ++jt) { pa[jt] = (f32x4){0.f, 0.f, 0.f, 0.f};
#pragma unroll
                  for (int k = 0; k < 2; ++k) pa[jt] = mfma16(qa[k], kb[jt][k], pa[jt]); }
#pragma unroll
              for (int jt = 0; jt < 4; ++jt)
#pragma unroll
                  for (int r = 0; r < 4; ++r) { const int i = 16 * it + 4 * fq + r, j = 16 * jt + fr; const bool keep = dir ? j >= i : j <= i;
                      *(LAS bf16_t*)(lds + GL_P + swz128(i, j >> 3) + (j & 7) * 2) = (bf16_t)f2bf(keep ? pa[jt][r] : 0.f); }
            }
            LGKM_DRAIN(); PROF_B(20); RAW_BAR(); PROF_E(20);
            bf16x8 Vb[2][2], Sb[2][2];
#pragma unroll
            for (int nt = 0; nt < 2; ++nt)
#pragma unroll
                for (int k = 0; k < 2; ++k) { const int row = 32 * k + 8 * fq + ((lane >> 2) & 3), ch = 4 * cw + 2 * nt + ((lane & 3) >> 1), off = (lane & 1) * 8;
                    Vb[nt][k] = join_s4(lds_tr16(VT + swz256(row, ch) + off), lds_tr16(VT + swz256(row + 4, ch) + off)); }
#pragma unroll
            for (int nt = 0; nt < 2; ++nt)
#pragma unroll
                for (int k = 0; k < 2; ++k) { const f32x4 e0 = *(const LAS f32x4*)(VEC + 32 * k + 4 * fq), e1 = *(const LAS f32x4*)(VEC + 32 * k + 16 + 4 * fq);
                    Sb[nt][k] = pack_bf8(S[2 * k][nt] * e0, S[2 * k + 1][nt] * e1); }
            if (ctx_out || row0 < RL) {
                LAS unsigned char* ost = lds + GL_OST + cw * 4096;
                f32x4 oacc[4][2];
#pragma unroll
                for (int it = 0; it < 4; ++it) {
                    const bf16x8 pf0 = *(const LAS bf16x8*)(lds + GL_P + swz128(16 * it + fr, fq)), pf1 = *(const LAS bf16x8*)(lds + GL_P + swz128(16 * it + fr, 4 + fq));
                    const bf16x8 qp0 = afrag_pi128(QT, 16 * it + fr, 0, fq), qp1 = afrag_pi128(QT, 16 * it + fr, 1, fq);
#pragma unroll
                    for (int nt = 0; nt < 2; ++nt) { f32x4 a = {0.f, 0.f, 0.f, 0.f};
                        a = mfma16(pf0, Vb[nt][0], a); a = mfma16(pf1, Vb[nt][1], a); a = mfma16(qp0, Sb[nt][0], a); a = mfma16(qp1, Sb[nt][1], a);
                        oacc[it][nt] = a; }
                }
#pragma unroll
                for (int it = 0; it < 4; ++it)
#pragma unroll
                    for (int nt = 0; nt < 2; ++nt)
#pragma unroll
                        for (int j = 0; j < 4; ++j) *(LAS bf16_t*)(ost + (16 * it + 4 * fq + j) * 64 + (16 * nt + fr) * 2) = (bf16_t)f2bf(oacc[it][nt][j]);
                wave_sync();
                bf16_t* og = (bf16_t*)(P.ws + T_OGLA) + ((size_t)dir * ROWS + row0) * 512 + h * 128 + 32 * cw;
#pragma unroll
                for (int i = 0; i < 4; ++i) { const int c = lane + 64 * i, row = c >> 2, q4 = c & 3;
                    *(u32x4*)(og + (size_t)row * 512 + q4 * 8) = *(const LAS u32x4*)(ost + row * 64 + q4 * 16); }
            }
#pragma unroll
            for (int dkt = 0; dkt < 4; ++dkt) {
                bf16x8 kt[2];
#pragma unroll
                for (int k = 0; k < 2; ++k) { const int row = 32 * k + 8 * fq + ((lane >> 2) & 3), ch = 2 * dkt + ((lane & 3) >> 1), off = (lane & 1) * 8;
                    kt[k] = join_s4(lds_tr16(KT + swz128(row, ch) + off), lds_tr16(KT + swz128(row + 4, ch) + off)); }
                const f32x4 ac = *(const LAS f32x4*)(VEC + 128 + 16 * dkt + 4 * fq), el = *(const LAS f32x4*)(VEC + 64 + 16 * dkt + 4 * fq);
#pragma unroll
                for (int nt = 0; nt < 2; ++nt) { f32x4 a = {0.f, 0.f, 0.f, 0.f};
                    a = mfma16(kt[0], Vb[nt][0], a); a = mfma16(kt[1], Vb[nt][1], a);
                    S[dkt][nt] = S[dkt][nt] * ac + a * el; }
            }
            LGKM_DRAIN(); PROF_B(21); RAW_BAR(); PROF_E(21);
        }
    }
    VM_DRAIN(); block_sync();
}
DEV void phase_scan(const Params& P, LAS unsigned char* lds, int l, int vb, int nvb) {
    const bool ctx_out = (l == 0);
    for (int it = vb; it < GDN_ITEMS + GLA_ITEMS; it += nvb) {
        if (it < GDN_ITEMS) gdn_scan_item(P, lds, it, ctx_out); else gla_scan_item(P, lds, l, it - GDN_ITEMS, ctx_out);
    }
    if (l == 1 && nvb > GDN_ITEMS + GLA_ITEMS && vb >= GDN_ITEMS + GLA_ITEMS) convert_weights(P, lds, vb - (GDN_ITEMS + GLA_ITEMS), nvb - (GDN_ITEMS + GLA_ITEMS), 1);
}

DEV void phase_merge(const Params& P, int l, int vb, int nvb) {
    const int tid = tidx(), wave = tid >> 6, lane = tid & 63;
    const int nrows = l == 1 ? M_LAST : ROWS;
    const bool gdn = lane >= 32; const int c0 = 16 * (lane & 31);
    const bf16_t* O = (const bf16_t*)(P.ws + (gdn ? T_OGDN : T_OGLA));
    float ngv[16];
    { const float* ng = (gdn ? P.gdn_norm_g : P.gla_norm_g) + l * 128 + (c0 & 127);
#pragma unroll
      for (int c = 0; c < 16; ++c) ngv[c] = ng[c]; }
    constexpr int RPI = 2;
    for (int rowb = RPI * (vb * NWAVE + wave); rowb < nrows; rowb += RPI * nvb * NWAVE) {
        u32x4 av[RPI][2], bv[RPI][2], gv[RPI][2];
#pragma unroll
        for (int u = 0; u < RPI; ++u) { const int row = rowb + u < nrows ? rowb + u : nrows - 1;
            const bf16_t* gp = (const bf16_t*)(P.ws + T_PG) + (size_t)row * 1024 + 16 * lane;
#pragma unroll
            for (int e = 0; e < 2; ++e) { av[u][e] = *(const u32x4*)(O + (size_t)row * 512 + c0 + 8 * e); bv[u][e] = *(const u32x4*)(O + ((size_t)ROWS + row) * 512 + c0 + 8 * e); gv[u][e] = *(const u32x4*)(gp + 8 * e); } }
#pragma unroll
        for (int u = 0; u < RPI; ++u) { const int row = rowb + u;
            float o[16]; float ssq = 0.f;
#pragma unroll
            for (int e = 0; e < 2; ++e)
#pragma unroll
                for (int j = 0; j < 4; ++j) { const float x0 = bflo(av[u][e][j]) + bflo(bv[u][e][j]), x1 = bfhi(av[u][e][j]) + bfhi(bv[u][e][j]); o[8 * e + 2 * j] = x0; o[8 * e + 2 * j + 1] = x1; ssq += x0 * x0 + x1 * x1; }
            ssq += wshfl_xor(ssq, 1); ssq += wshfl_xor(ssq, 2); ssq += wshfl_xor(ssq, 4);
            const float rs = frsq(ssq * (1.0f / 128.0f) + EPSN);
            if (row < nrows) {
                bf16_t* yp = ((row < RL || !SKIP_CTX_LAST) ? (bf16_t*)(P.ws + T_Y) + (size_t)row * 1024 : (bf16_t*)(P.ws + WS_YC) + (size_t)(row - RL) * 1024) + 16 * lane;
#pragma unroll
                for (int e = 0; e < 2; ++e) { u32x4 w;
#pragma unroll
                    for (int j = 0; j < 4; ++j) { const int c = 8 * e + 2 * j;
                        w[j] = pk2(o[c] * rs * ngv[c] * silu_f(bflo(gv[u][e][j])), o[c + 1] * rs * ngv[c + 1] * silu_f(bfhi(gv[u][e][j]))); }
                    *(u32x4*)(yp + 8 * e) = w; }
            }
        }
    }
}

DEV void phase_final(const Params& P, int vb, int nvb) {
    const int tid = tidx(), wave = tid >> 6, lane = tid & 63;
    const float* ss = (const float*)(P.ws + WS_SUMSQ) + (size_t)4 * ROWS;
    f32x4 g[4];
#pragma unroll
    for (int j = 0; j < 4; ++j) g[j] = *(const f32x4*)(P.final_norm_g + 4 * (64 * j + lane));
    for (int rowb = 2 * (vb * NWAVE + wave); rowb < RL; rowb += 2 * nvb * NWAVE) {
        f32x4 v[2][4]; float sv[2];
#pragma unroll
        for (int u = 0; u < 2; ++u) { const int row = rowb + u < RL ? rowb + u : RL - 1; sv[u] = ss[row + (lane & 0)];
#pragma unroll
            for (int j = 0; j < 4; ++j) v[u][j] = *(const f32x4*)(P.out + (size_t)row * D + 4 * (64 * j + lane)); }
#pragma unroll
        for (int u = 0; u < 2; ++u) { const int row = rowb + u; if (row < RL) { const float rs = frsq(sv[u] * (1.0f / D) + EPSN);
#pragma unroll
            for (int j = 0; j < 4; ++j) *(f32x4*)(P.out + (size_t)row * D + 4 * (64 * j + lane)) = v[u][j] * rs * g[j]; } }
    }
}

constexpr size_t CTL_CTXCNT = 16384;
static_assert(CTL_QUEUE_OFS + 4 * 8 * 256 <= CTL_BYTES && CTL_QUEUE_OFS > CTL_CTXCNT + 256, "control words");
#ifndef EMU
DEV void handoff_publish(unsigned* cnt) {
    asm volatile("s_waitcnt vmcnt(0)" ::: "memory"); __syncthreads();
    if (threadIdx.x == 0) { __builtin_amdgcn_fence(__ATOMIC_RELEASE, "agent"); asm volatile("s_waitcnt vmcnt(0)" ::: "memory"); __hip_atomic_fetch_add(cnt, 1u, __ATOMIC_RELAXED, __HIP_MEMORY_SCOPE_AGENT); }
}
DEV void handoff_wait(unsigned* cnt, unsigned need) {
    if (threadIdx.x == 0) { unsigned sp = 0; while (__hip_atomic_load(cnt, __ATOMIC_RELAXED, __HIP_MEMORY_SCOPE_AGENT) < need) { __builtin_amdgcn_s_sleep(4); if (++sp > (1u << 24)) break; }
        __builtin_amdgcn_fence(__ATOMIC_ACQUIRE, "agent"); asm volatile("s_waitcnt vmcnt(0)" ::: "memory"); }
    __syncthreads();
}
#else
DEV void handoff_publish(unsigned* cnt) { emu_syncthreads(); if (threadIdx.x == 0) __atomic_fetch_add(cnt, 1u, __ATOMIC_SEQ_CST); }
DEV void handoff_wait(unsigned* cnt, unsigned need) { if (threadIdx.x == 0) { while (__atomic_load_n(cnt, __ATOMIC_SEQ_CST) < need) sched_yield(); } emu_syncthreads(); }
#endif
constexpr int N_PHASES = 19;
DEV void run_phase(const Params& P, LAS unsigned char* lds, int ph, int vb, int nvb) {
    float* ss = (float*)(P.ws + WS_SUMSQ); const float* MOD = (const float*)(P.ws + WS_MOD); const float* GS = (const float*)(P.ws + WS_GS);
    if (ph == 0) { phase0a(P, lds, vb, nvb); return; }
    if (ph == 1) { phase0b(P, lds, vb, nvb); return; }
    if (ph == N_PHASES - 1) { phase_final(P, vb, nvb); return; }
    const int l = (ph - 2) / 8, sub = (ph - 2) % 8;
    const int Mx = l == 1 ? M_LAST : ROWS;
    float* xc = (float*)(P.ws + WS_XC);
    constexpr int PML = RL / 256, PMC = RC / 256;
    const bool defer = SKIP_CTX_LAST;
    if (sub == 0) {
        pg8::Gemm g{(const bf16_t*)(P.ws + T_A), (const bf16_t*)(P.ws + WS_WIN + (size_t)l * WIN_BYTES), ROWS, NP, D};
        pg8::EpiIn E{ss + (size_t)(2 * l) * ROWS, (const float*)(P.ws + WS_SHW1) + (size_t)l * NMOD * NP, P.ws};
        if (l == 0 || !defer) {
            pg8::StaticOrder S; S.init(ROWS, NP, nvb, vb);
            pg8::gemm_phase(lds + LDS_RING, g, S, E);
        } else {
            unsigned* cnt = (unsigned*)(P.ws + WS_CTL + CTL_CTXCNT);
            const int nct = PMC * (D / 256), nhb = nct < nvb ? nct : nvb;
            { pg8::Gemm g2{(const bf16_t*)(P.ws + T_HID), (const bf16_t*)(P.ws + WS_WFF2), ROWS, D, FF};
              pg8::SegOrder S; S.init(PML, PMC, D, vb, nvb, 1 << 20);
              pg8::EpiRes E2{P.out, xc, P.out, xc, MOD + 5 * D, GS + (size_t)(2) * NMOD * D, (bf16_t*)(P.ws + T_A), ss + (size_t)2 * ROWS};
              pg8::gemm_phase(lds + LDS_RING, g2, S, E2);
              if (vb < nhb) handoff_publish(cnt); }
            { const int ntot = PML * (NP / 256), nlight = nvb - nhb;
              const int per_light = nlight > 0 ? (ntot + 4 * nhb + nvb - 1) / nvb : 0, per_heavy = per_light > 4 ? per_light - 4 : 0;
              pg8::SegOrder S;
              if (vb >= nhb) S.init(0, PML, NP, vb - nhb, nlight, per_light); else S.init(0, PML, NP, nlight * per_light + vb, nhb, nlight > 0 ? per_heavy : 1 << 20);
              pg8::gemm_phase(lds + LDS_RING, g, S, E); }
            { pg8::SegOrder S; S.init(PML, PMC, NP, nvb - 1 - vb, nvb, 1 << 20);
              pg8::Unit u0; if (S.next(0, u0)) handoff_wait(cnt, (unsigned)nhb);
              pg8::gemm_phase(lds + LDS_RING, g, S, E); }
        }
    } else if (sub == 1) { phase_prep_a(P, lds, l, vb, nvb);
    } else if (sub == 2) { phase_prep_b(P, lds, l, vb, nvb);
    } else if (sub == 3) { phase_scan(P, lds, l, vb, nvb);
    } else if (sub == 4) { phase_merge(P, l, vb, nvb);
    } else if (sub == 5) {
        pg8::Gemm g{(const bf16_t*)(P.ws + T_Y), (const bf16_t*)(P.ws + WS_WOUT), Mx, D, D};
        pg8::EpiRes E{l == 0 ? P.x : P.out, l == 0 ? P.ctx : xc, P.out, xc, MOD + (size_t)l * NMOD * 6 * D + 2 * D, GS + (size_t)(l * 2 + 1) * NMOD * D,
                      (bf16_t*)(P.ws + T_A), ss + (size_t)(2 * l + 1) * ROWS};
        if (l == 0 && defer) { pg8::SegOrder S; S.init(0, PML, D, vb, nvb, 1 << 20); pg8::gemm_phase(lds + LDS_RING, g, S, E); }
        else { pg8::StaticOrder S; S.init(Mx, D, nvb, vb); pg8::gemm_phase(lds + LDS_RING, g, S, E); }
    } else if (sub == 6) {
        pg8::Gemm g{(const bf16_t*)(P.ws + T_A), (const bf16_t*)(P.ws + WS_WFF1), Mx, FF, D};
        pg8::EpiFF1 E{ss + (size_t)(2 * l + 1) * ROWS, (const float*)(P.ws + WS_SHW2) + (size_t)l * NMOD * FF, (bf16_t*)(P.ws + T_HID)};
        if (l == 0 && defer) {
            { pg8::Gemm g2{(const bf16_t*)(P.ws + WS_YC) - (size_t)RL * D, (const bf16_t*)(P.ws + WS_WOUT), ROWS, D, D};
              pg8::EpiRes E2{P.x, P.ctx, P.out, xc, MOD + 2 * D, GS + (size_t)(1) * NMOD * D, (bf16_t*)(P.ws + T_A), ss + (size_t)1 * ROWS};
              pg8::SegOrder S; S.init(PML, PMC, D, nvb - 1 - vb, nvb, 1 << 20); pg8::gemm_phase(lds + LDS_RING, g2, S, E2); }
            { pg8::SegOrder S; S.init(0, PML, FF, vb, nvb, 1 << 20); pg8::gemm_phase(lds + LDS_RING, g, S, E); }
        } else { pg8::StaticOrder S; S.init(Mx, FF, nvb, vb); pg8::gemm_phase(lds + LDS_RING, g, S, E); }
    } else {
        pg8::Gemm g{(const bf16_t*)(P.ws + T_HID), (const bf16_t*)(P.ws + WS_WFF2), Mx, D, FF};
        pg8::EpiRes E{P.out, xc, P.out, xc, MOD + (size_t)l * NMOD * 6 * D + 5 * D, l == 0 ? GS + (size_t)(2) * NMOD * D : nullptr,
                      (bf16_t*)(P.ws + T_A), ss + (size_t)(l == 0 ? 2 : 4) * ROWS};
        if (l == 0 && defer) {
            { pg8::Gemm g2{(const bf16_t*)(P.ws + T_A), (const bf16_t*)(P.ws + WS_WFF1), ROWS, FF, D};
              pg8::EpiFF1 E2{ss + (size_t)1 * ROWS, (const float*)(P.ws + WS_SHW2), (bf16_t*)(P.ws + T_HID)};
              pg8::SegOrder S; S.init(PML, PMC, FF, nvb - 1 - vb, nvb, 1 << 20); pg8::gemm_phase(lds + LDS_RING, g2, S, E2); }
            { pg8::SegOrder S; S.init(0, PML, D, vb, nvb, 1 << 20); pg8::gemm_phase(lds + LDS_RING, g, S, E); }
        } else { pg8::StaticOrder S; S.init(Mx, D, nvb, vb); pg8::gemm_phase(lds + LDS_RING, g, S, E); }
    }
}

#ifndef EMU
#define XB_TMO      128
#define XB_XCNT(j)  (256  + 64 * (j))
#define XB_XSUB(j)  (1280 + 64 * (j))
#define XB_XGEN(j)  (2304 + 64 * (j))
#define XB_TOP      3328
#define XB_TOPGEN   3392
#define XCD_BAR_WORDS 3456
#define XB_SPIN_CAP (1u << 22)
__device__ __forceinline__ unsigned xb_ld(unsigned* p)              { return __hip_atomic_load(p, __ATOMIC_RELAXED, __HIP_MEMORY_SCOPE_AGENT); }
__device__ __forceinline__ unsigned xb_add(unsigned* p, unsigned v) { return __hip_atomic_fetch_add(p, v, __ATOMIC_RELAXED, __HIP_MEMORY_SCOPE_AGENT); }
__device__ __forceinline__ unsigned xb_xcc_id() { return (unsigned)__builtin_amdgcn_s_getreg((3 << 11) | 20) & 0xFu; }
#define XB_SPIN(cond, bar) do { unsigned _sp = 0; while (cond) { __builtin_amdgcn_s_sleep(1); \
    if ((++_sp & 255u) == 0u) { if (xb_ld(&(bar)[XB_TMO])) break; if (_sp > XB_SPIN_CAP) { atomicAdd(&(bar)[XB_TMO], 1u); break; } } } } while (0)
struct XcdBarrier { unsigned* bar; unsigned x; volatile LAS unsigned* st; };
__device__ __forceinline__ XcdBarrier xcd_barrier_post(unsigned* bar, volatile LAS unsigned* st) {
    XcdBarrier b; b.bar = bar; b.x = xb_xcc_id(); b.st = st;
    if (threadIdx.x == 0) (void)xb_add(&bar[XB_XCNT(b.x)], 1u);
    return b;
}
__device__ __forceinline__ void xcd_barrier_complete(unsigned* bar, unsigned x, unsigned& nloc, unsigned& nx) {
    const unsigned G = gridDim.x * gridDim.y * gridDim.z;
    unsigned sum, cnt, mine, sp = 0u;
    for (;;) {
        sum = 0u; cnt = 0u; mine = 0u;
#pragma unroll
        for (unsigned j = 0; j < 16; ++j) { const unsigned c = xb_ld(&bar[XB_XCNT(j)]); sum += c; cnt += (c > 0u) ? 1u : 0u; mine = (j == x) ? c : mine; }
        if (sum == G) break;
        __builtin_amdgcn_s_sleep(1);
        if ((++sp & 255u) == 0u) { if (xb_ld(&bar[XB_TMO])) break; if (sp > XB_SPIN_CAP) { atomicAdd(&bar[XB_TMO], 1u); break; } }
    }
    nloc = mine > 0u ? mine : 1u; nx = cnt > 0u ? cnt : 1u;
}
__device__ __forceinline__ void xcd_barrier(const XcdBarrier& b) {
    asm volatile("s_waitcnt vmcnt(0)" ::: "memory");
    __syncthreads();
    if (threadIdx.x == 0) {
        unsigned* bar = b.bar;
        __builtin_amdgcn_s_waitcnt(0);
        unsigned nloc = b.st[0], nx = b.st[1];
        if (nloc == 0u) { xcd_barrier_complete(bar, b.x, nloc, nx); b.st[0] = nloc; b.st[1] = nx; }
        const unsigned old = xb_add(&bar[XB_XSUB(b.x)], 1u);
        const unsigned gen = old / nloc;
        if (old + 1u == (gen + 1u) * nloc) {
            __builtin_amdgcn_fence(__ATOMIC_RELEASE, "agent");
            asm volatile("s_waitcnt vmcnt(0)" ::: "memory");
            const unsigned og = xb_add(&bar[XB_TOP], 1u);
            const unsigned tg = og / nx;
            if (og + 1u == (tg + 1u) * nx) xb_add(&bar[XB_TOPGEN], 1u);
            else XB_SPIN(xb_ld(&bar[XB_TOPGEN]) == tg, bar);
            __builtin_amdgcn_fence(__ATOMIC_ACQUIRE, "agent");
            xb_add(&bar[XB_XGEN(b.x)], 1u);
            asm volatile("s_waitcnt vmcnt(0)" ::: "memory");
        } else {
            XB_SPIN(xb_ld(&bar[XB_XGEN(b.x)]) == gen, bar);
            __builtin_amdgcn_fence(__ATOMIC_ACQUIRE, "agent");
            asm volatile("s_waitcnt vmcnt(0)" ::: "memory");
        }
    }
    __syncthreads();
}
constexpr int LDS_MISC = 163840 - 256;

__global__ void __launch_bounds__(NT, 2) k_mega(Params P) {
    extern __shared__ __attribute__((aligned(16))) unsigned char lds_raw[];
    LAS unsigned char* lds = (LAS unsigned char*)lds_raw;
    cg::grid_group grid = cg::this_grid();
    if (threadIdx.x < 64) ((LAS unsigned*)(lds + LDS_MISC))[threadIdx.x] = 0u;
    __syncthreads();
    XcdBarrier bar = xcd_barrier_post((unsigned*)(P.ws + WS_CTL), (volatile LAS unsigned*)(lds + LDS_MISC));
    for (int ph = 0; ph < N_PHASES; ++ph) {
        run_phase(P, lds, ph, (int)blockIdx.x, (int)gridDim.x);
        if (ph == 0) grid.sync();
        else if (ph + 1 < N_PHASES) xcd_barrier(bar);
    }
}

extern "C" void kernel_launch(void* const* d_in, const int* in_sizes, int n_in, void* d_out, int out_size, void* d_ws, size_t ws_size, hipStream_t stream) {
    static int grid = 0;
    if (grid == 0) {
        int dev = 0, cus = 0, per_cu = 0;
        (void)hipGetDevice(&dev); (void)hipDeviceGetAttribute(&cus, hipDeviceAttributeMultiprocessorCount, dev);
        (void)hipFuncSetAttribute((const void*)k_mega, hipFuncAttributeMaxDynamicSharedMemorySize, LDS_BYTES);
        (void)hipOccupancyMaxActiveBlocksPerMultiprocessor(&per_cu, (const void*)k_mega, NT, LDS_BYTES);
        if (per_cu < 1) { fprintf(stderr, "kernel_launch: occupancy query says %d blocks per CU\n", per_cu); per_cu = 1; }
        if (per_cu > 1) per_cu = 1;
        grid = (cus > 0 ? cus : 256) * per_cu;
        if (ws_size < WS_END) { fprintf(stderr, "kernel_launch: workspace too small: %zu < %zu\n", ws_size, (size_t)WS_END); grid = -1; }
    }
    if (grid < 0) return;
    Params P{};
    const float** pp = (const float**)&P;
    for (int i = 0; i < 20; ++i) pp[i] = (const float*)d_in[i];
    P.out = (float*)d_out; P.ws = (unsigned char*)d_ws;
    (void)hipMemsetAsync((char*)d_ws + WS_CTL, 0, CTL_BYTES, stream);
    void* args[] = {&P};
    hipError_t e = hipLaunchCooperativeKernel((const void*)k_mega, dim3(grid), dim3(NT), args, LDS_BYTES, stream);
    if (e != hipSuccess) fprintf(stderr, "cooperative launch failed: %s (grid %d)\n", hipGetErrorString(e), grid);
}
#endif
```

Measured before the change: 2.884 ms.

## Store residual stream in bf16, stage GEMM epilogues through LDS, split adaLN gemv

Several changes land together. The residual stream (out and context) is kept as bf16 in a padded layout rather than fp32, and the GEMM epilogues for the input projection and FF1 now stage tiles through LDS so global stores are coalesced, using a wider B-permutation. Row sum-of-squares goes into four partial slots per row, which removes atomics and contention. The adaLN modulation gemv is split into K-slabs whose partials are reduced later, and weight conversion is rescheduled to overlap with the scan phases. The aim is less memory traffic and better store efficiency, at the cost of bf16 rounding in the residual and a more complex schedule.

```diff
diff --git a/kernel.hip b/kernel.hip
--- a/kernel.hip
+++ b/kernel.hip
@@ -41,7 +41,7 @@
 constexpr size_t WS_GS = WS_MOD + MOD_BYTES;                   constexpr size_t GS_BYTES = al256((size_t)2 * 2 * NMOD * D * 4);
 constexpr size_t WS_SHW1 = WS_GS + GS_BYTES;                   constexpr size_t SHW1_BYTES = al256((size_t)2 * NMOD * NP * 4);
 constexpr size_t WS_SHW2 = WS_SHW1 + SHW1_BYTES;               constexpr size_t SHW2_BYTES = al256((size_t)2 * NMOD * FF * 4);
-constexpr size_t WS_SUMSQ = WS_SHW2 + SHW2_BYTES;              constexpr size_t SUMSQ_BYTES = al256((size_t)5 * ROWS * 4);
+constexpr size_t WS_SUMSQ = WS_SHW2 + SHW2_BYTES;              constexpr size_t SUMSQ_BYTES = al256((size_t)5 * 4 * ROWS * 4);
 constexpr size_t WS_GATE = WS_SUMSQ + SUMSQ_BYTES;             constexpr size_t GATE_BYTES = al256((size_t)ROWS * 32 * 4);
 constexpr size_t WS_XC = WS_GATE + GATE_BYTES;                 constexpr size_t XC_BYTES = al256((size_t)RC * D * 4);
 constexpr size_t WS_WIN = WS_XC + XC_BYTES;                    constexpr size_t WIN_BYTES = al256((size_t)NP * D * 2);
@@ -65,11 +65,16 @@
 constexpr size_t T_Y = T_PGLAQK;
 constexpr size_t T_HID = T_PG;
 constexpr size_t WS_END = T_OGDN + SZA;
+constexpr int MODN = 2 * NMOD * 6 * D;
+constexpr size_t WS_MODP = T_OGDN;
+static_assert((size_t)4 * MODN * 4 <= SZA, "modp fits");
 static_assert(T_HID + (size_t)ROWS * FF * 2 <= WS_END, "hid fits");
 static_assert(WS_END <= (size_t)512 * 1024 * 1024, "workspace budget (512 MiB)");
 
 constexpr int LDS_BYTES = 163840;
 constexpr int LDS_RING = 0;
+constexpr int LDS_EPIRED = 131072;
+constexpr int LDS_EPISTG = 135168;
 
 #ifndef EMU
 DEV f32x4 mfma16(bf16x8 a, bf16x8 b, f32x4 c) { return __builtin_amdgcn_mfma_f32_16x16x32_bf16(a, b, c, 0, 0, 0); }
@@ -151,6 +156,7 @@
 
 #define PROF_B(t)
 #define PROF_E(t)
+constexpr int GDN_ITEMS = NB * 16, GLA_ITEMS = NB * 8;
 struct Params {
     const float *x, *c, *ctx, *c_ctx, *w_ada, *b_ada, *norm1_g, *norm2_g, *w_in, *gla_w_lr, *gla_b_lr, *gdn_conv_w, *gdn_a_log, *gdn_dt_bias,
         *gla_norm_g, *gdn_norm_g, *w_out, *w_ff1, *w_ff2, *final_norm_g;
@@ -199,6 +205,38 @@
     }
     block_sync();
 }
+constexpr int GV_KS = 256, GV_NSLAB = D / GV_KS;
+template <class VecFn, class ColFn>
+DEV void gemv_slab_item(LAS unsigned char* lds, VecFn vecfn, const float* W, int ldw, ColFn colfn, int n0, int ks, float* out, int ldo) {
+    LAS float* vec = (LAS float*)lds;
+    LAS float* red = (LAS float*)(lds + NMOD * GV_KS * 4);
+    const int tid = tidx(), wave = tid >> 6, lane = tid & 63;
+    for (int i = tid; i < NMOD * GV_KS; i += NT) vec[i] = vecfn(i / GV_KS, ks * GV_KS + i % GV_KS);
+    const int sc = colfn(n0 + 4 * lane);
+    const float* wp = W + (sc >= 0 ? sc : 0) + (size_t)(ks * GV_KS + wave * 32) * ldw;
+    const float wm = sc >= 0 ? 1.f : 0.f;
+    f32x4 w[32];
+#pragma unroll
+    for (int u = 0; u < 32; ++u) w[u] = *(const f32x4*)(wp + (size_t)u * ldw);
+    block_sync();
+    f32x4 acc[NMOD];
+#pragma unroll
+    for (int b = 0; b < NMOD; ++b) acc[b] = (f32x4){0.f, 0.f, 0.f, 0.f};
+#pragma unroll
+    for (int u = 0; u < 32; ++u) { const f32x4 wv = w[u] * wm;
+#pragma unroll
+        for (int b = 0; b < NMOD; ++b) acc[b] += wv * vec[b * GV_KS + wave * 32 + u]; }
+#pragma unroll
+    for (int b = 0; b < NMOD; ++b) *(LAS f32x4*)(red + (wave * NMOD + b) * 256 + 4 * lane) = acc[b];
+    block_sync();
+    for (int i = tid; i < NMOD * 256; i += NT) {
+        const int b = i >> 8, c = i & 255; float sum = 0.f;
+#pragma unroll
+        for (int wv = 0; wv < 8; ++wv) sum += red[(wv * NMOD + b) * 256 + c];
+        out[(size_t)b * ldo + n0 + c] = sum;
+    }
+    block_sync();
+}
 struct CvItem { const float* W; bf16_t* WT; int K, ldw, nblk, r; bool win; };
 DEV int cv_src_col(const CvItem& c, int n) { return c.win ? win_src_col(n) : n; }
 DEV void cv_load(const CvItem& c, f32x4 (&tv)[16], int lane) {
@@ -226,13 +264,14 @@
 struct ColId { MDEV int operator()(int n) const { return n; } };
 struct ColWin { MDEV int operator()(int n) const { return win_src_col(n); } };
 
-DEV CvItem cv_decode(const Params& P, int l, int it) {
+DEV CvItem cv_decode(const Params& P, int set, int it) {
     constexpr int I_IN = (D / 64) * (NP / 64), I_OUT = (D / 64) * (D / 64), I_F1 = (D / 64) * (FF / 64);
     int r = it; CvItem c;
-    if (l == 0) {
-        if (r < I_IN) { c.W = P.w_in; c.WT = (bf16_t*)(P.ws + WS_WIN); c.K = D; c.ldw = NPROJ; c.nblk = NP / 64; c.r = r; c.win = true; return c; } r -= I_IN;
+    if (set == 0) { c.W = P.w_in; c.WT = (bf16_t*)(P.ws + WS_WIN); c.K = D; c.ldw = NPROJ; c.nblk = NP / 64; c.r = r; c.win = true; return c; }
+    if (set == 1) {
         if (r < I_IN) { c.W = P.w_in + (size_t)D * NPROJ; c.WT = (bf16_t*)(P.ws + WS_WIN + WIN_BYTES); c.K = D; c.ldw = NPROJ; c.nblk = NP / 64; c.r = r; c.win = true; return c; } r -= I_IN;
     }
+    const int l = set == 2 ? 1 : 0;
     c.win = false;
     if (r < I_OUT) { c.W = P.w_out + (size_t)l * D * D; c.WT = (bf16_t*)(P.ws + WS_WOUT); c.K = D; c.ldw = D; c.nblk = D / 64; c.r = r; return c; } r -= I_OUT;
     if (r < I_F1) { c.W = P.w_ff1 + (size_t)l * D * FF; c.WT = (bf16_t*)(P.ws + WS_WFF1); c.K = D; c.ldw = FF; c.nblk = FF / 64; c.r = r; return c; } r -= I_F1;
@@ -244,7 +283,7 @@
     const int gw = vb * NWAVE + wave, NGW = nvb * NWAVE;
     constexpr int I_IN = (D / 64) * (NP / 64), I_OUT = (D / 64) * (D / 64), I_F1 = (D / 64) * (FF / 64), I_F2 = (FF / 64) * (D / 64);
     const int l = layer_set;
-    const int nitems = (l == 0 ? 2 * I_IN : 0) + I_OUT + I_F1 + I_F2;
+    const int nitems = l == 0 ? I_IN : (l == 1 ? I_IN : 0) + I_OUT + I_F1 + I_F2;
     int it = gw;
     if (it >= nitems) return;
     f32x4 ta[16], tb[16];
@@ -266,35 +305,39 @@
 
 DEV void phase0a(const Params& P, LAS unsigned char* lds, int vb, int nvb) {
     const int tid = tidx();
-    { float* ss = (float*)(P.ws + WS_SUMSQ); for (size_t i = (size_t)vb * NT + tid; i < (size_t)5 * ROWS; i += (size_t)nvb * NT) ss[i] = 0.f; }
-    float* MOD = (float*)(P.ws + WS_MOD);
-    constexpr int NBLK = 6 * D / 64;
+    { float* ss = (float*)(P.ws + WS_SUMSQ); for (size_t i = (size_t)vb * NT + tid; i < (size_t)5 * 4 * ROWS; i += (size_t)nvb * NT) ss[i] = 0.f; }
+    constexpr int NBLK = (6 * D / 256) * GV_NSLAB;
     for (int it = vb; it < 2 * NBLK; it += nvb) {
-        const int l = it / NBLK, nb = it % NBLK;
+        const int l = it / NBLK, nb = (it % NBLK) / GV_NSLAB, ks = it % GV_NSLAB;
         auto vf = [&](int b, int k) { const float v = b < NB ? P.c[(size_t)b * D + k] : P.c_ctx[k]; return silu_f(v); };
-        gemv_item(lds, vf, P.w_ada + (size_t)l * D * 6 * D, 6 * D, ColId(), nb * 64, P.b_ada + (size_t)l * 6 * D, MOD + (size_t)l * NMOD * 6 * D, 6 * D);
+        gemv_slab_item(lds, vf, P.w_ada + (size_t)l * D * 6 * D, 6 * D, ColId(), nb * 256, ks, (float*)(P.ws + WS_MODP) + (size_t)ks * MODN + (size_t)l * NMOD * 6 * D, 6 * D);
     }
     block_sync();
     convert_weights(P, lds, vb, nvb, 0);
+    if (nvb <= GDN_ITEMS + GLA_ITEMS) convert_weights(P, lds, vb, nvb, 1);
 }
 
 DEV void phase0b(const Params& P, LAS unsigned char* lds, int vb, int nvb) {
     const int tid = tidx(), wave = tid >> 6, lane = tid & 63;
-    const float* MOD = (const float*)(P.ws + WS_MOD);
+    const float* MODP = (const float*)(P.ws + WS_MODP);
+    auto modv = [&](size_t i) { const int l = (int)(i / ((size_t)NMOD * 6 * D)), c = (int)(i % (6 * D));
+        return (((MODP[i] + MODP[MODN + i]) + MODP[2 * (size_t)MODN + i]) + MODP[3 * (size_t)MODN + i]) + P.b_ada[(size_t)l * 6 * D + c]; };
+    { float* MODW = (float*)(P.ws + WS_MOD);
+      for (int i = vb * NT + tid; i < MODN; i += nvb * NT) MODW[i] = modv((size_t)i); }
     { float* GS = (float*)(P.ws + WS_GS);
       for (int i = vb * NT + tid; i < 2 * 2 * NMOD * D; i += nvb * NT) {
           const int k = i % D, b = (i / D) % NMOD, wh = (i / (D * NMOD)) & 1, l = i / (D * NMOD * 2);
           const float g = (wh ? P.norm2_g : P.norm1_g)[l * D + k];
-          GS[i] = g * (1.f + MOD[((size_t)l * NMOD + b) * 6 * D + (wh ? 4 : 1) * D + k]);
+          GS[i] = g * (1.f + modv(((size_t)l * NMOD + b) * 6 * D + (wh ? 4 : 1) * D + k));
       } }
     constexpr int NB1 = NP / 64, NB2 = FF / 64;
     for (int it = vb; it < 2 * (NB1 + NB2); it += nvb) {
         const int l = it / (NB1 + NB2), r = it % (NB1 + NB2);
         if (r < NB1) {
-            auto vf = [&](int b, int k) { return MOD[((size_t)l * NMOD + b) * 6 * D + 0 * D + k]; };
+            auto vf = [&](int b, int k) { return modv(((size_t)l * NMOD + b) * 6 * D + 0 * D + k); };
             gemv_item(lds, vf, P.w_in + (size_t)l * D * NPROJ, NPROJ, ColWin(), r * 64, nullptr, (float*)(P.ws + WS_SHW1) + (size_t)l * NMOD * NP, NP);
         } else {
-            auto vf = [&](int b, int k) { return MOD[((size_t)l * NMOD + b) * 6 * D + 3 * D + k]; };
+            auto vf = [&](int b, int k) { return modv(((size_t)l * NMOD + b) * 6 * D + 3 * D + k); };
             gemv_item(lds, vf, P.w_ff1 + (size_t)l * D * FF, FF, ColId(), (r - NB1) * 64, nullptr, (float*)(P.ws + WS_SHW2) + (size_t)l * NMOD * FF, FF);
         }
     }
@@ -317,7 +360,8 @@
         if (b9 != gs_b9) { gs_b9 = b9;
 #pragma unroll
             for (int j = 0; j < 4; ++j) { const int col = 4 * (64 * j + lane);
-                const f32x4 g = *(const f32x4*)(P.norm1_g + col); const f32x4 c = *(const f32x4*)(MOD + (size_t)b9 * 6 * D + 1 * D + col);
+                const f32x4 g = *(const f32x4*)(P.norm1_g + col); const size_t mi = (size_t)b9 * 6 * D + 1 * D + col;
+                const f32x4 c = {modv(mi), modv(mi + 1), modv(mi + 2), modv(mi + 3)};
                 gsr[j] = g * (1.f + c); } }
 #pragma unroll
         for (int u = 0; u < 4; ++u) { const int row = 4 * q + u; float s = 0.f;
@@ -330,7 +374,7 @@
                 *(u32x2*)(A + (size_t)row * D + col) = o;
             }
             s = wave_sum(s);
-            if (lane == 0) ss[row] = s; }
+            if (lane == 0) ss[(size_t)row * 4] = s; }
     };
     f32x4 va[4][4], vb2[4][4];
     if (q_b < q_e) loadq(va, q_b);
@@ -391,10 +435,11 @@
     const int K = g.K, nt = K / BK;
     unsigned voffA[2], voffB[2];
 #pragma unroll
-    for (int i = 0; i < 2; ++i) { int R, C; stage_rc(tid * 16 + i * 8192, R, C); const int Rb = Epi::PERM ? ((R & ~31) + perm32(R & 31)) : R;
+    for (int i = 0; i < 2; ++i) { int R, C; stage_rc(tid * 16 + i * 8192, R, C); const int Rb = Epi::PERM ? (Epi::WIDE ? (((R >> 5) & 3) * 64 + perm32(R & 31)) : ((R & ~31) + perm32(R & 31))) : R;
         voffA[i] = (unsigned)(R * K + C) * 2u; voffB[i] = (unsigned)(Rb * K + C) * 2u; }
     const size_t kstep = (size_t)(BK * 2);
     const size_t hstep = (size_t)HALF * K * 2;
+    const size_t hstepB = (Epi::PERM && Epi::WIDE) ? (size_t)32 * K * 2 : hstep;
     const size_t tstep = 2 * hstep;
     const unsigned ldsw = (unsigned)wid * 1024u;
     const int aoff = lds_byte(wr * 64 + fr, fq * 8), boff = lds_byte(wc * 32 + fr, fq * 8);
@@ -419,10 +464,10 @@
                 for (int n = 0; n < 2; ++n) acc[a][b][m][n] = (f32x4){0.f, 0.f, 0.f, 0.f};
     bf16x8 At[4][2], B0[2][2], B1[2][2];
     const char* cA = (const char*)g.A + (size_t)cur.pm * tstep; const char* cB = (const char*)g.Bt + (size_t)cur.pn * tstep;
-    PG8_STAGE(PG8_SB(0, 0), cB, voffB); PG8_STAGE(PG8_SB(0, 1), cB + hstep, voffB); PG8_STAGE(PG8_SA(0, 0), cA, voffA); PG8_STAGE(PG8_SA(0, 1), cA + hstep, voffA);
+    PG8_STAGE(PG8_SB(0, 0), cB, voffB); PG8_STAGE(PG8_SB(0, 1), cB + hstepB, voffB); PG8_STAGE(PG8_SA(0, 0), cA, voffA); PG8_STAGE(PG8_SA(0, 1), cA + hstep, voffA);
     if (wr == 1) PG8_BAR;
     PG8_WAIT_V(2); PG8_BAR;
-    PG8_STAGE(PG8_SB(1, 0), cB + kstep, voffB); PG8_STAGE(PG8_SA(1, 0), cA + kstep, voffA); PG8_STAGE(PG8_SB(1, 1), cB + hstep + kstep, voffB);
+    PG8_STAGE(PG8_SB(1, 0), cB + kstep, voffB); PG8_STAGE(PG8_SA(1, 0), cA + kstep, voffA); PG8_STAGE(PG8_SB(1, 1), cB + hstepB + kstep, voffB);
     PG8_WAIT_V(6); PG8_BAR;
     for (;;) {
         const bool has_next = S.next(ui + 1, nxt);
@@ -434,11 +479,11 @@
             const char* a3 = a2 + kstep; const char* b3 = b2 + kstep;
             PG8_LDB(B0, 0, 0); PG8_LDB(B1, 0, 1); PG8_SCHED; PG8_LDA(At, 0, 0); PG8_STAGE(PG8_SA(1, 1), a1 + hstep, voffA);
             PG8_WAIT_V(8); PG8_WAIT_L(0); PG8_BAR; PG8_MMA(0, 0, At, B0); PG8_MMA(0, 1, At, B1); PG8_BAR; PG8_SCHED;
-            PG8_LDA(At, 0, 1); PG8_STAGE(PG8_SB(0, 0), b2, voffB); PG8_STAGE(PG8_SB(0, 1), b2 + hstep, voffB); PG8_STAGE(PG8_SA(0, 0), a2, voffA);
+            PG8_LDA(At, 0, 1); PG8_STAGE(PG8_SB(0, 0), b2, voffB); PG8_STAGE(PG8_SB(0, 1), b2 + hstepB, voffB); PG8_STAGE(PG8_SA(0, 0), a2, voffA);
             PG8_WAIT_V(8); PG8_WAIT_L(0); PG8_BAR; PG8_MMA(1, 0, At, B0); PG8_MMA(1, 1, At, B1); PG8_BAR; PG8_SCHED;
             PG8_LDB(B0, 1, 0); PG8_LDB(B1, 1, 1); PG8_SCHED; PG8_LDA(At, 1, 0); PG8_STAGE(PG8_SA(0, 1), a2 + hstep, voffA);
             PG8_WAIT_V(8); PG8_WAIT_L(0); PG8_BAR; PG8_MMA(0, 0, At, B0); PG8_MMA(0, 1, At, B1); PG8_BAR; PG8_SCHED;
-            PG8_LDA(At, 1, 1); PG8_STAGE(PG8_SB(1, 0), b3, voffB); PG8_STAGE(PG8_SB(1, 1), b3 + hstep, voffB); PG8_STAGE(PG8_SA(1, 0), a3, voffA);
+            PG8_LDA(At, 1, 1); PG8_STAGE(PG8_SB(1, 0), b3, voffB); PG8_STAGE(PG8_SB(1, 1), b3 + hstepB, voffB); PG8_STAGE(PG8_SA(1, 0), a3, voffA);
             PG8_WAIT_V(8); PG8_WAIT_L(0); PG8_BAR; PG8_MMA(1, 0, At, B0); PG8_MMA(1, 1, At, B1); PG8_BAR; PG8_SCHED;
         }
         if (wr == 0) PG8_BAR;
@@ -466,8 +511,8 @@
 }
 
 struct EpiIn {
-    static constexpr bool PERM = true;
-    const float* sumsq; const float* shw; unsigned char* ws;
+    static constexpr bool PERM = true, WIDE = true;
+    const float* sumsq; const float* shw; unsigned char* ws; LAS unsigned char* stg;
     MDEV void operator()(const f32x4 (&acc)[2][2][4][2], const Unit& u, int wr, int wc, int fr, int fq) const {
         const int pn = u.pn;
         bf16_t* base; int ld, cofs;
@@ -477,18 +522,20 @@
         else if (pn < 12) { base = (bf16_t*)(ws + T_PGDN); ld = 1536; cofs = (pn - 6) * 256; }
         else if (pn < 14) { base = (bf16_t*)(ws + T_PG); ld = 1024; cofs = 512 + (pn - 12) * 256; }
         else { base = nullptr; ld = 0; cofs = 0; }
-        const int lc = wc * 32 + 8 * fq;
+        const int lc = wc * 64 + 8 * fq;
         const int r0 = u.pm * BM + wr * 64 + fr;
         const int b9t = mod_of_row(u.pm * BM); const bool uni = b9t == mod_of_row(u.pm * BM + BM - 1);
         float ssv[2][4];
 #pragma unroll
         for (int ai = 0; ai < 2; ++ai)
 #pragma unroll
-            for (int m = 0; m < 4; ++m) ssv[ai][m] = sumsq[r0 + ai * HALF + m * 16];
+            for (int m = 0; m < 4; ++m) { const f32x4 sp = *(const f32x4*)(sumsq + (size_t)(r0 + ai * HALF + m * 16) * 4); ssv[ai][m] = ((sp[0] + sp[1]) + sp[2]) + sp[3]; }
         f32x4 bv[2][2];
         { const float* sh = shw + (size_t)b9t * NP + pn * BM + lc;
 #pragma unroll
-          for (int bj = 0; bj < 2; ++bj) { bv[bj][0] = *(const f32x4*)(sh + bj * HALF); bv[bj][1] = *(const f32x4*)(sh + bj * HALF + 4); } }
+          for (int bj = 0; bj < 2; ++bj) { bv[bj][0] = *(const f32x4*)(sh + bj * 32); bv[bj][1] = *(const f32x4*)(sh + bj * 32 + 4); } }
+        LAS unsigned char* sw = stg + (wr * 4 + wc) * 2048;
+        const int lane = fq * 16 + fr, rr = lane >> 3, cc = lane & 7;
 #pragma unroll
         for (int ai = 0; ai < 2; ++ai)
 #pragma unroll
@@ -497,14 +544,20 @@
                 const float rstd = frsq(ssv[ai][m] * (1.0f / D) + EPSN);
                 if (!uni) { const float* sh = shw + (size_t)mod_of_row(row) * NP + pn * BM + lc;
 #pragma unroll
-                    for (int bj = 0; bj < 2; ++bj) { bv[bj][0] = *(const f32x4*)(sh + bj * HALF); bv[bj][1] = *(const f32x4*)(sh + bj * HALF + 4); } }
+                    for (int bj = 0; bj < 2; ++bj) { bv[bj][0] = *(const f32x4*)(sh + bj * 32); bv[bj][1] = *(const f32x4*)(sh + bj * 32 + 4); } }
                 if (base) {
 #pragma unroll
                     for (int bj = 0; bj < 2; ++bj) {
                         const f32x4 v0 = acc[ai][bj][m][0] * rstd + bv[bj][0], v1 = acc[ai][bj][m][1] * rstd + bv[bj][1];
                         u32x4 w; w.x = cvt_pk_bf16(v0[0], v0[1]); w.y = cvt_pk_bf16(v0[2], v0[3]); w.z = cvt_pk_bf16(v1[0], v1[1]); w.w = cvt_pk_bf16(v1[2], v1[3]);
-                        *(u32x4*)(base + (size_t)row * ld + cofs + lc + bj * HALF) = w;
+                        *(LAS u32x4*)(sw + fr * 128 + (((bj * 4 + fq) ^ (fr >> 1)) & 7) * 16) = w;
                     }
+                    wave_sync();
+                    bf16_t* op = base + (size_t)(u.pm * BM + wr * 64 + ai * HALF + m * 16) * ld + cofs + wc * 64 + cc * 8;
+#pragma unroll
+                    for (int i = 0; i < 2; ++i) { const int r = rr + 8 * i;
+                        *(u32x4*)(op + (size_t)r * ld) = *(const LAS u32x4*)(sw + r * 128 + ((cc ^ (r >> 1)) & 7) * 16); }
+                    wave_sync();
                 } else if (wc == 0) {
                     float* gp = (float*)(ws + WS_GATE) + (size_t)row * 32 + lc;
                     *(f32x4*)gp = acc[ai][0][m][0] * rstd + bv[0][0]; *(f32x4*)(gp + 4) = acc[ai][0][m][1] * rstd + bv[0][1];
@@ -513,21 +566,23 @@
     }
 };
 struct EpiFF1 {
-    static constexpr bool PERM = true;
-    const float* sumsq; const float* shw; bf16_t* hid;
+    static constexpr bool PERM = true, WIDE = true;
+    const float* sumsq; const float* shw; bf16_t* hid; LAS unsigned char* stg;
     MDEV void operator()(const f32x4 (&acc)[2][2][4][2], const Unit& u, int wr, int wc, int fr, int fq) const {
-        const int c0 = u.pn * BM + wc * 32 + 8 * fq;
+        const int c0 = u.pn * BM + wc * 64 + 8 * fq;
         const int r0 = u.pm * BM + wr * 64 + fr;
         const int b9t = mod_of_row(u.pm * BM); const bool uni = b9t == mod_of_row(u.pm * BM + BM - 1);
         float ssv[2][4];
 #pragma unroll
         for (int ai = 0; ai < 2; ++ai)
 #pragma unroll
-            for (int m = 0; m < 4; ++m) ssv[ai][m] = sumsq[r0 + ai * HALF + m * 16];
+            for (int m = 0; m < 4; ++m) { const f32x4 sp = *(const f32x4*)(sumsq + (size_t)(r0 + ai * HALF + m * 16) * 4); ssv[ai][m] = ((sp[0] + sp[1]) + sp[2]) + sp[3]; }
         f32x4 bv[2][2];
         { const float* sh = shw + (size_t)b9t * FF + c0;
 #pragma unroll
-          for (int bj = 0; bj < 2; ++bj) { bv[bj][0] = *(const f32x4*)(sh + bj * HALF); bv[bj][1] = *(const f32x4*)(sh + bj * HALF + 4); } }
+          for (int bj = 0; bj < 2; ++bj) { bv[bj][0] = *(const f32x4*)(sh + bj * 32); bv[bj][1] = *(const f32x4*)(sh + bj * 32 + 4); } }
+        LAS unsigned char* sw = stg + (wr * 4 + wc) * 2048;
+        const int lane = fq * 16 + fr, rr = lane >> 3, cc = lane & 7;
 #pragma unroll
         for (int ai = 0; ai < 2; ++ai)
 #pragma unroll
@@ -536,81 +591,125 @@
                 const float rstd = frsq(ssv[ai][m] * (1.0f / D) + EPSN);
                 if (!uni) { const float* sh = shw + (size_t)mod_of_row(row) * FF + c0;
 #pragma unroll
-                    for (int bj = 0; bj < 2; ++bj) { bv[bj][0] = *(const f32x4*)(sh + bj * HALF); bv[bj][1] = *(const f32x4*)(sh + bj * HALF + 4); } }
+                    for (int bj = 0; bj < 2; ++bj) { bv[bj][0] = *(const f32x4*)(sh + bj * 32); bv[bj][1] = *(const f32x4*)(sh + bj * 32 + 4); } }
 #pragma unroll
                 for (int bj = 0; bj < 2; ++bj) {
                     f32x4 v0 = acc[ai][bj][m][0] * rstd + bv[bj][0], v1 = acc[ai][bj][m][1] * rstd + bv[bj][1];
 #pragma unroll
                     for (int e = 0; e < 4; ++e) { const float a = fmaxf(v0[e], 0.f), b = fmaxf(v1[e], 0.f); v0[e] = a * a; v1[e] = b * b; }
                     u32x4 w; w.x = cvt_pk_bf16(v0[0], v0[1]); w.y = cvt_pk_bf16(v0[2], v0[3]); w.z = cvt_pk_bf16(v1[0], v1[1]); w.w = cvt_pk_bf16(v1[2], v1[3]);
-                    *(u32x4*)(hid + (size_t)row * FF + c0 + bj * HALF) = w;
+                    *(LAS u32x4*)(sw + fr * 128 + (((bj * 4 + fq) ^ (fr >> 1)) & 7) * 16) = w;
                 }
+                wave_sync();
+                bf16_t* hp = hid + (size_t)(u.pm * BM + wr * 64 + ai * HALF + m * 16) * FF + u.pn * BM + wc * 64 + cc * 8;
+#pragma unroll
+                for (int i = 0; i < 2; ++i) { const int r = rr + 8 * i;
+                    *(u32x4*)(hp + (size_t)r * FF) = *(const LAS u32x4*)(sw + r * 128 + ((cc ^ (r >> 1)) & 7) * 16); }
+                wave_sync();
             }
     }
 };
+constexpr int XLD = 2 * D, XOFS = D;
+template <bool RES_BF>
 struct EpiRes {
-    static constexpr bool PERM = false;
-    const float* res_lat; const float* res_ctx;
-    float* out_lat; float* out_ctx;
+    static constexpr bool PERM = true, WIDE = true;
+    const void* res_lat; const void* res_ctx;
+    bf16_t* out_lat; bf16_t* out_ctx;
     const float* gt;
     const float* gsn;
     bf16_t* anext; float* ssn;
+    LAS float* red;
+    LAS unsigned char* stg;
     MDEV void operator()(const f32x4 (&acc)[2][2][4][2], const Unit& u, int wr, int wc, int fr, int fq) const {
-        const int c0 = u.pn * BM + wc * 32 + 4 * fq;
+        const int c0 = u.pn * BM + wc * 64 + 8 * fq;
+        LAS unsigned char* sw = stg + (wr * 4 + wc) * 2048;
+        const int lane = fq * 16 + fr, rr = lane >> 3, cc = lane & 7;
         float part[2][4];
         const int b9t = mod_of_row(u.pm * BM); const bool uni = b9t == mod_of_row(u.pm * BM + BM - 1);
         f32x4 gtv[2][2], gsv[2][2];
 #pragma unroll
         for (int bj = 0; bj < 2; ++bj)
 #pragma unroll
-            for (int n = 0; n < 2; ++n) { const int col = c0 + bj * HALF + n * 16;
+            for (int n = 0; n < 2; ++n) { const int col = c0 + bj * 32 + n * 4;
                 gtv[bj][n] = *(const f32x4*)(gt + (size_t)b9t * 6 * D + col); gsv[bj][n] = gsn ? *(const f32x4*)(gsn + (size_t)b9t * D + col) : (f32x4){0.f, 0.f, 0.f, 0.f}; }
 #pragma unroll
         for (int aim = 0; aim < 4; ++aim) {
             const int ai = aim >> 1;
             f32x4 rv[2][2][2];
+            u32x4 rb[2][2];
 #pragma unroll
             for (int m2 = 0; m2 < 2; ++m2) { const int m = 2 * (aim & 1) + m2; const int row = u.pm * BM + ai * HALF + wr * 64 + m * 16 + fr;
-                const float* rp = row < RL ? res_lat + (size_t)row * D : res_ctx + (size_t)(row - RL) * D;
-#pragma unroll
-                for (int bj = 0; bj < 2; ++bj)
-#pragma unroll
-                    for (int n = 0; n < 2; ++n) rv[m2][bj][n] = *(const f32x4*)(rp + c0 + bj * HALF + n * 16); }
+                if (RES_BF) {
+                    const bf16_t* rp = row < RL ? (const bf16_t*)res_lat + (size_t)row * XLD + XOFS : (const bf16_t*)res_ctx + (size_t)(row - RL) * XLD + XOFS;
+#pragma unroll
+                    for (int bj = 0; bj < 2; ++bj) rb[m2][bj] = *(const u32x4*)(rp + c0 + bj * 32);
+                } else {
+                    const float* rp = row < RL ? (const float*)res_lat + (size_t)row * D : (const float*)res_ctx + (size_t)(row - RL) * D;
+#pragma unroll
+                    for (int bj = 0; bj < 2; ++bj)
+#pragma unroll
+                        for (int n = 0; n < 2; ++n) rv[m2][bj][n] = *(const f32x4*)(rp + c0 + bj * 32 + n * 4);
+                } }
 #pragma unroll
             for (int m2 = 0; m2 < 2; ++m2) {
                 const int m = 2 * (aim & 1) + m2;
                 const int row = u.pm * BM + ai * HALF + wr * 64 + m * 16 + fr;
-                float* op = row < RL ? out_lat + (size_t)row * D : out_ctx + (size_t)(row - RL) * D;
                 if (!uni) { const int b9 = mod_of_row(row);
 #pragma unroll
                     for (int bj = 0; bj < 2; ++bj)
 #pragma unroll
-                        for (int n = 0; n < 2; ++n) { const int col = c0 + bj * HALF + n * 16;
+                        for (int n = 0; n < 2; ++n) { const int col = c0 + bj * 32 + n * 4;
                             gtv[bj][n] = *(const f32x4*)(gt + (size_t)b9 * 6 * D + col); if (gsn) gsv[bj][n] = *(const f32x4*)(gsn + (size_t)b9 * D + col); } }
                 float s = 0.f;
-#pragma unroll
-                for (int bj = 0; bj < 2; ++bj)
+                u32x4 xw[2], aw[2];
+#pragma unroll
+                for (int bj = 0; bj < 2; ++bj) {
+                    f32x4 xn[2];
 #pragma unroll
                     for (int n = 0; n < 2; ++n) {
-                        const int col = c0 + bj * HALF + n * 16;
-                        const f32x4 xn = rv[m2][bj][n] + gtv[bj][n] * acc[ai][bj][m][n];
-                        *(f32x4*)(op + col) = xn;
-                        s += (xn[0] * xn[0] + xn[1] * xn[1]) + (xn[2] * xn[2] + xn[3] * xn[3]);
-                        if (gsn) { const f32x4 gs = gsv[bj][n]; u32x2 w; w.x = cvt_pk_bf16(xn[0] * gs[0], xn[1] * gs[1]); w.y = cvt_pk_bf16(xn[2] * gs[2], xn[3] * gs[3]);
-                            *(u32x2*)(anext + (size_t)row * D + col) = w; }
+                        f32x4 r;
+                        if (RES_BF) { const unsigned q0 = n ? rb[m2][bj].z : rb[m2][bj].x, q1 = n ? rb[m2][bj].w : rb[m2][bj].y; r = (f32x4){bflo(q0), bfhi(q0), bflo(q1), bfhi(q1)}; } else r = rv[m2][bj][n];
+                        xn[n] = r + gtv[bj][n] * acc[ai][bj][m][n];
+                        s += (xn[n][0] * xn[n][0] + xn[n][1] * xn[n][1]) + (xn[n][2] * xn[n][2] + xn[n][3] * xn[n][3]);
                     }
+                    xw[bj].x = cvt_pk_bf16(xn[0][0], xn[0][1]); xw[bj].y = cvt_pk_bf16(xn[0][2], xn[0][3]); xw[bj].z = cvt_pk_bf16(xn[1][0], xn[1][1]); xw[bj].w = cvt_pk_bf16(xn[1][2], xn[1][3]);
+                    const f32x4 g0 = gsv[bj][0], g1 = gsv[bj][1];
+                    aw[bj].x = cvt_pk_bf16(xn[0][0] * g0[0], xn[0][1] * g0[1]); aw[bj].y = cvt_pk_bf16(xn[0][2] * g0[2], xn[0][3] * g0[3]);
+                    aw[bj].z = cvt_pk_bf16(xn[1][0] * g1[0], xn[1][1] * g1[1]); aw[bj].w = cvt_pk_bf16(xn[1][2] * g1[2], xn[1][3] * g1[3]);
+                }
+                const int rowg = u.pm * BM + ai * HALF + wr * 64 + m * 16;
+#pragma unroll
+                for (int bj = 0; bj < 2; ++bj) *(LAS u32x4*)(sw + fr * 128 + (((bj * 4 + fq) ^ (fr >> 1)) & 7) * 16) = xw[bj];
+                wave_sync();
+#pragma unroll
+                for (int i = 0; i < 2; ++i) { const int r = rr + 8 * i, rw = rowg + r;
+                    bf16_t* xp = rw < RL ? out_lat + (size_t)rw * XLD + XOFS : out_ctx + (size_t)(rw - RL) * XLD + XOFS;
+                    *(u32x4*)(xp + u.pn * BM + wc * 64 + cc * 8) = *(const LAS u32x4*)(sw + r * 128 + ((cc ^ (r >> 1)) & 7) * 16); }
+                wave_sync();
+                if (gsn) {
+#pragma unroll
+                    for (int bj = 0; bj < 2; ++bj) *(LAS u32x4*)(sw + fr * 128 + (((bj * 4 + fq) ^ (fr >> 1)) & 7) * 16) = aw[bj];
+                    wave_sync();
+#pragma unroll
+                    for (int i = 0; i < 2; ++i) { const int r = rr + 8 * i;
+                        *(u32x4*)(anext + (size_t)(rowg + r) * D + u.pn * BM + wc * 64 + cc * 8) = *(const LAS u32x4*)(sw + r * 128 + ((cc ^ (r >> 1)) & 7) * 16); }
+                    wave_sync();
+                }
                 part[ai][m] = s;
             }
         }
-        if (ssn) {
+        {
 #pragma unroll
             for (int ai = 0; ai < 2; ++ai) {
                 float v[4];
 #pragma unroll
                 for (int m = 0; m < 4; ++m) { float s = part[ai][m]; s += wshfl_xor(s, 16); s += wshfl_xor(s, 32); v[m] = s; }
                 const float mine = fq == 0 ? v[0] : fq == 1 ? v[1] : fq == 2 ? v[2] : v[3];
-                atomic_addf(ssn + u.pm * BM + ai * HALF + wr * 64 + fq * 16 + fr, mine);
+                red[wc * BM + ai * HALF + wr * 64 + fq * 16 + fr] = mine;
             }
+            PG8_WAIT_L(0); PG8_BAR;
+            const int t = (wr * 4 + wc) * 64 + fq * 16 + fr;
+            if (t < BM) ssn[(size_t)(u.pm * BM + t) * 4 + u.pn] = ((red[t] + red[BM + t]) + red[2 * BM + t]) + red[3 * BM + t];
         }
     }
 };
@@ -638,56 +737,53 @@
     r.w = __builtin_bit_cast(unsigned, wshfl(__builtin_bit_cast(float, d), src));
     return r;
 }
+#ifndef EMU
+template <int N> DEV float row_rorf(float v) { return __builtin_bit_cast(float, __builtin_amdgcn_update_dpp(0, __builtin_bit_cast(int, v), 0x120 + N, 0xf, 0xf, false)); }
+#else
+template <int N> DEV float row_rorf(float v) { const int l = threadIdx.x & 63; return emu_shfl(v, (l & ~15) | ((l - N) & 15)); }
+#endif
+DEV float row16_allsum(float s) { s += row_rorf<1>(s); s += row_rorf<2>(s); s += row_rorf<4>(s); s += row_rorf<8>(s); return s; }
 DEV void gdn_conv_unit(const Params& P, const LAS float* cwl, int l, int gc, int h, int part, int lane) {
-    const int fr = lane & 15, fq = lane >> 4;
+    const int c16 = lane & 15, q = lane >> 4;
     const int row0 = gc * 64; const bool is_ctx = row0 >= RL;
-    const bf16_t* raw = (const bf16_t*)(P.ws + T_PGDN) + part * 512 + h * 128 + 8 * fq;
-    u32x4 c0[4][4], hp[4], hn[4];
-#pragma unroll
-    for (int it = 0; it < 4; ++it)
-#pragma unroll
-        for (int s4 = 0; s4 < 4; ++s4) c0[it][s4] = *(const u32x4*)(raw + (size_t)(row0 + 16 * it + fr) * 1536 + 32 * s4);
+    const bf16_t* raw = (const bf16_t*)(P.ws + T_PGDN) + part * 512 + h * 128 + 8 * c16;
+    u32x4 c0[16], hp, hn;
+#pragma unroll
+    for (int it = 0; it < 16; ++it) c0[it] = *(const u32x4*)(raw + (size_t)(row0 + 16 * q + it) * 1536);
     { bool hasp = false, hasn = false;
       if (is_ctx) { const int pos0 = (row0 - RL) % CTX; hasp = pos0 > 0; hasn = pos0 + 64 < CTX; }
       const unsigned mp = hasp ? 0xffffffffu : 0u, mn = hasn ? 0xffffffffu : 0u;
       const bf16_t* rp = raw + (size_t)(hasp ? row0 - 1 : row0) * 1536; const bf16_t* rn = raw + (size_t)(hasn ? row0 + 64 : row0) * 1536;
-#pragma unroll
-      for (int s4 = 0; s4 < 4; ++s4) { hp[s4] = *(const u32x4*)(rp + 32 * s4) & mp; hn[s4] = *(const u32x4*)(rn + 32 * s4) & mn; } }
-    const LAS float* cwp = cwl + part * 512 + h * 128 + 8 * fq;
-#pragma unroll
-    for (int it = 0; it < 4; ++it) {
-        float y[4][8]; float ssq = 0.f;
-#pragma unroll
-        for (int s4 = 0; s4 < 4; ++s4) {
-            const u32x4 up = ror1x4(c0[it][s4]), dn = ror15x4(c0[it][s4]);
-            u32x4 upb, dnb;
-            if (it > 0) upb = ror1x4(c0[it > 0 ? it - 1 : 0][s4]); else upb = hp[s4];
-            if (it < 3) dnb = ror15x4(c0[it < 3 ? it + 1 : 3][s4]); else dnb = hn[s4];
-            const u32x4 cm = fr > 0 ? up : upb, cp = fr < 15 ? dn : dnb, cc = c0[it][s4];
-            const LAS float* cw = cwp + 32 * s4;
-            f32x4 w0[2], w1[2], w2[2];
-#pragma unroll
-            for (int e = 0; e < 2; ++e) { w0[e] = *(const LAS f32x4*)(cw + 4 * e); w1[e] = *(const LAS f32x4*)(cw + 1536 + 4 * e); w2[e] = *(const LAS f32x4*)(cw + 3072 + 4 * e); }
-#pragma unroll
-            for (int j = 0; j < 4; ++j) {
-                const int e = j >> 1, o = (j & 1) * 2;
-                const float a = w0[e][o] * bflo(cm[j]) + w1[e][o] * bflo(cc[j]) + w2[e][o] * bflo(cp[j]);
-                const float b = w0[e][o + 1] * bfhi(cm[j]) + w1[e][o + 1] * bfhi(cc[j]) + w2[e][o + 1] * bfhi(cp[j]);
-                const float sa = silu_f(a), sb = silu_f(b);
-                y[s4][2 * j] = sa; y[s4][2 * j + 1] = sb; ssq += sa * sa + sb * sb;
-            }
+      hp = *(const u32x4*)rp & mp; hn = *(const u32x4*)rn & mn; }
+    f32x4 w0[2], w1[2], w2[2];
+    { const LAS float* cw = cwl + part * 512 + h * 128 + 8 * c16;
+#pragma unroll
+      for (int e = 0; e < 2; ++e) { w0[e] = *(const LAS f32x4*)(cw + 4 * e); w1[e] = *(const LAS f32x4*)(cw + 1536 + 4 * e); w2[e] = *(const LAS f32x4*)(cw + 3072 + 4 * e); } }
+    const u32x4 upin = shfl4(c0[15], (lane - 16) & 63), dnin = shfl4(c0[0], (lane + 16) & 63);
+    const u32x4 prev0 = q > 0 ? upin : hp, next15 = q < 3 ? dnin : hn;
+#pragma unroll
+    for (int it = 0; it < 16; ++it) {
+        const u32x4 cm = it > 0 ? c0[it > 0 ? it - 1 : 0] : prev0, cp = it < 15 ? c0[it < 15 ? it + 1 : 15] : next15, cc = c0[it];
+        float y[8]; float ssq = 0.f;
+#pragma unroll
+        for (int j = 0; j < 4; ++j) {
+            const int e = j >> 1, o = (j & 1) * 2;
+            const float a = w0[e][o] * bflo(cm[j]) + w1[e][o] * bflo(cc[j]) + w2[e][o] * bflo(cp[j]);
+            const float b = w0[e][o + 1] * bfhi(cm[j]) + w1[e][o + 1] * bfhi(cc[j]) + w2[e][o + 1] * bfhi(cp[j]);
+            const float sa = silu_f(a), sb = silu_f(b);
+            y[2 * j] = sa; y[2 * j + 1] = sb; ssq += sa * sa + sb * sb;
         }
         float scale = 1.f;
-        if (part < 2) { ssq += wshfl_xor(ssq, 16); ssq += wshfl_xor(ssq, 32); scale = 1.0f / sqrtf(ssq + EPSN); if (part == 0) scale *= 0.08838834764831845f; }
-        bf16_t* orow = gdn_qkvn_row(P.ws, row0 + 16 * it + fr) + part * 512 + h * 128 + 8 * fq;
-#pragma unroll
-        for (int s4 = 0; s4 < 4; ++s4) { u32x4 w;
-#pragma unroll
-            for (int j = 0; j < 4; ++j) w[j] = pk2(y[s4][2 * j] * scale, y[s4][2 * j + 1] * scale);
-            *(u32x4*)(orow + 32 * s4) = w; }
-        SCHED_FENCE();
-    }
-}
+        if (part < 2) { ssq = row16_allsum(ssq); scale = 1.0f / sqrtf(ssq + EPSN); if (part == 0) scale *= 0.08838834764831845f; }
+        bf16_t* orow = gdn_qkvn_row(P.ws, row0 + 16 * q + it) + part * 512 + h * 128 + 8 * c16;
+        u32x4 w;
+#pragma unroll
+        for (int j = 0; j < 4; ++j) w[j] = pk2(y[2 * j] * scale, y[2 * j + 1] * scale);
+        *(u32x4*)orow = w;
+        if ((it & 3) == 3) SCHED_FENCE();
+    }
+}
+constexpr int WLD = 68;
 DEV void gdn_mat_unit(const Params& P, LAS unsigned char* slot, LAS float* gb, int l, int gc, int h, int dir, int lane) {
     const int fr = lane & 15, fq = lane >> 4;
     const int row0 = gc * 64;
@@ -731,11 +827,11 @@
 #pragma unroll
             for (int r = 0; r < 4; ++r) { const int i = 16 * it + 4 * fq + r; const bool keep = dir ? j >= i : j <= i;
                 const float v = c[r] * fexp(fminf(gi[it][r] - gj, 0.f)) * (keep ? 1.f : 0.f);
-                *(LAS bf16_t*)(slot + (i * 64 + j) * 2) = (bf16_t)f2bf(v); }
+                *(LAS bf16_t*)(slot + i * 144 + j * 2) = (bf16_t)f2bf(v); }
         }
     wave_sync();
 #pragma unroll 1
-    for (int q = 0; q < 8; ++q) { const int off = (lane + 64 * q) * 16; *(u32x4*)(item + 8192 + off) = *(const LAS u32x4*)(slot + off); }
+    for (int q = 0; q < 8; ++q) { const int c = lane + 64 * q; *(u32x4*)(item + 8192 + c * 16) = *(const LAS u32x4*)(slot + (c >> 3) * 144 + (c & 7) * 16); }
     wave_sync();
     LAS float* W = (LAS float*)slot;
 #pragma unroll
@@ -750,7 +846,7 @@
             const int j = 16 * jt + fr, jp = dir ? 63 - j : j; const float gj = gjv[jt];
 #pragma unroll
             for (int r = 0; r < 4; ++r) { const int i = 16 * it + 4 * fq + r, ip = dir ? 63 - i : i;
-                W[jp * 64 + ip] = bi[it][r] * c[r] * fexp(fminf(gi[it][r] - gj, 0.f)) * (jp < ip ? 1.f : 0.f); }
+                W[jp * WLD + ip] = bi[it][r] * c[r] * fexp(fminf(gi[it][r] - gj, 0.f)) * (jp < ip ? 1.f : 0.f); }
         }
     wave_sync();
     const int nj = dir ? 63 - lane : lane;
@@ -763,24 +859,24 @@
 #pragma unroll
                 for (int m0 = 16 * nt; m0 < 16 * bk; m0 += 4) {
                     const int m = m0 + fq;
-                    const float av = W[m * 64 + 16 * bk + fr];
-                    const float xv = W[m * 64 + 16 * nt + fr];
+                    const float av = W[m * WLD + 16 * bk + fr];
+                    const float xv = W[m * WLD + 16 * nt + fr];
                     const float bvv = (16 * nt + fr <= m) ? xv : 0.f;
                     acc = mfma4f32(av, bvv, acc);
                 }
                 wave_sync();
 #pragma unroll
-                for (int r = 0; r < 4; ++r) W[(16 * bk + 4 * fq + r) * 64 + 16 * nt + fr] = acc[r];
+                for (int r = 0; r < 4; ++r) W[(16 * bk + 4 * fq + r) * WLD + 16 * nt + fr] = acc[r];
             }
             wave_sync();
         }
         float v[16];
 #pragma unroll
-        for (int r = 0; r < 16; ++r) { const float a = (bk > 0 && lane < 16 * bk) ? W[(16 * bk + r) * 64 + lane] : 0.f; v[r] = ((16 * bk + r == lane) ? 1.f : 0.f) - a; }
+        for (int r = 0; r < 16; ++r) { const float a = (bk > 0 && lane < 16 * bk) ? W[(16 * bk + r) * WLD + lane] : 0.f; v[r] = ((16 * bk + r == lane) ? 1.f : 0.f) - a; }
 #pragma unroll
         for (int rp = 0; rp < 15; ++rp) {
             const float xp = v[rp];
-            const LAS float* lrow = W + (16 * bk + rp) * 64 + 16 * bk;
+            const LAS float* lrow = W + (16 * bk + rp) * WLD + 16 * bk;
 #pragma unroll
             for (int q4 = (rp + 1) / 4; q4 < 4; ++q4) { const f32x4 lv = *(const LAS f32x4*)(lrow + 4 * q4);
 #pragma unroll
@@ -788,12 +884,12 @@
         }
         wave_sync();
 #pragma unroll
-        for (int r = 0; r < 16; ++r) if (lane <= 16 * bk + r) W[(16 * bk + r) * 64 + lane] = v[r];
+        for (int r = 0; r < 16; ++r) if (lane <= 16 * bk + r) W[(16 * bk + r) * WLD + lane] = v[r];
         wave_sync();
     }
     float x[64];
 #pragma unroll
-    for (int i = 0; i < 64; ++i) x[i] = lane <= i ? W[i * 64 + lane] : 0.f;
+    for (int i = 0; i < 64; ++i) x[i] = lane <= i ? W[i * WLD + lane] : 0.f;
     wave_sync();
 #pragma unroll
     for (int i = 0; i < 64; ++i) { const int ni = dir ? 63 - i : i; *(LAS bf16_t*)(slot + (ni * 64 + nj) * 2) = (bf16_t)f2bf(x[i]); }
@@ -802,7 +898,7 @@
     for (int q = 0; q < 8; ++q) { const int off = (lane + 64 * q) * 16; *(u32x4*)(item + off) = *(const LAS u32x4*)(slot + off); }
     wave_sync();
 }
-constexpr int PREP_CW = 0, PREP_SLOT0 = 18432, PREP_SLOT_STRIDE = 17408;
+constexpr int PREP_CW = 0, PREP_SLOT0 = 18432, PREP_SLOT_STRIDE = 18432;
 constexpr size_t CTL_QUEUE_OFS = 20480;
 DEV int queue_pull(const Params& P, int inst, int vb, int first, int total, int lane) {
     unsigned* head = (unsigned*)(P.ws + WS_CTL + CTL_QUEUE_OFS + (size_t)(inst * 8 + (vb & 7)) * 256);
@@ -817,7 +913,6 @@
     const long u = (long)first + (vb & 7) + 8l * k;
     return u < total ? (int)u : -1;
 }
-constexpr int GDN_ITEMS = NB * 16, GLA_ITEMS = NB * 8;
 DEV void phase_prep_a(const Params& P, LAS unsigned char* lds, int l, int vb, int nvb) {
     const int tid = tidx(), wave = uniform_i(tid >> 6), lane = tid & 63;
     LAS float* cwl = (LAS float*)(lds + PREP_CW);
@@ -830,13 +925,13 @@
 #pragma unroll 1
     for (int it = vb * NWAVE + wave; it >= 0 && it < NCH * 12; it = queue_pull(P, 2 * l, vb, nvb * NWAVE, NCH * 12, lane)) { const int part = it % 3, gh = it / 3; gdn_conv_unit(P, cwl, l, gh >> 2, gh & 3, part, opaque_i(lane)); }
     block_sync();
-    if (l == 1 && nvb <= GDN_ITEMS + GLA_ITEMS) convert_weights(P, lds, vb, nvb, 1);
+    if (l == 1 && nvb <= GDN_ITEMS + GLA_ITEMS) convert_weights(P, lds, vb, nvb, 2);
 }
 DEV void phase_prep_b(const Params& P, LAS unsigned char* lds, int l, int vb, int nvb) {
     const int tid = tidx(), wave = uniform_i(tid >> 6), lane = tid & 63;
     LAS unsigned char* slot = lds + wave * PREP_SLOT_STRIDE;
 #pragma unroll 1
-    for (int it = vb * NWAVE + wave; it >= 0 && it < NCH * 8; it = queue_pull(P, 2 * l + 1, vb, nvb * NWAVE, NCH * 8, lane)) gdn_mat_unit(P, slot, (LAS float*)(slot + 16384), l, it >> 3, (it >> 1) & 3, it & 1, opaque_i(lane));
+    for (int it = vb * NWAVE + wave; it >= 0 && it < NCH * 8; it = queue_pull(P, 2 * l + 1, vb, nvb * NWAVE, NCH * 8, lane)) gdn_mat_unit(P, slot, (LAS float*)(slot + 17408), l, it >> 3, (it >> 1) & 3, it & 1, opaque_i(lane));
     block_sync();
 }
 
@@ -875,12 +970,19 @@
         pg8::glds16(gdn_qkvn_row(P.ws, row0 + r) + 1024 + h * 128 + dvh * 64 + pos * 8, buf + GB_V + 1024 * j); }
     if (lw == 0) pg8::glds16(item + 16384 + lane * 16, buf + GB_SC);
 }
+constexpr int GDN_OT_LD = 144, GDN_OT_BYTES = 64 * GDN_OT_LD;
+DEV void gdn_store_otile(const Params& P, const LAS unsigned char* tile, int row0, int dir, int h, int dvh, int wave, int lane) {
+    bf16_t* og = (bf16_t*)(P.ws + T_OGDN) + ((size_t)dir * ROWS + row0) * 512 + h * 128 + dvh * 64;
+#pragma unroll
+    for (int i = 0; i < 2; ++i) { const int row = 16 * wave + (lane >> 3) + 8 * i, ch = lane & 7;
+        *(u32x4*)(og + (size_t)row * 512 + ch * 8) = *(const LAS u32x4*)(tile + row * GDN_OT_LD + ch * 16); }
+}
 DEV void gdn_scan_item(const Params& P, LAS unsigned char* lds, int item, bool ctx_out) {
     const int tid = tidx(), wave = uniform_i(tid >> 6), lane0 = tid & 63;
     const int b = item % NB, rest = item / NB, h = rest >> 2, dir = (rest >> 1) & 1, dvh = rest & 1;
     constexpr int NS = NCC + NCL;
     const bool loader = wave >= 4; const int lw = wave - 4;
-    int gc;
+    int gc; int prev_row0 = -1;
     if (loader) { gdn_chunk_of_step(b, dir, 0, gc); gdn_issue_loads(P, lds, lw, lane0, gc, h, dir, dvh); }
     f32x4 S[8];
 #pragma unroll
@@ -895,6 +997,7 @@
             gdn_chunk_of_step(b, dir, s, gc);
             const int row0 = gc * 64, n0 = 16 * wave;
             const int lane = opaque_i(lane0), fr = lane & 15, fq = lane >> 4;
+            if (prev_row0 >= 0) { gdn_store_otile(P, lds + 2 * GB_SIZE + ((s + 1) & 1) * GDN_OT_BYTES, prev_row0, dir, h, dvh, wave, lane); prev_row0 = -1; }
             const LAS float* SC = (const LAS float*)(buf + GB_SC);
             bf16x8 Sb[4];
 #pragma unroll
@@ -915,8 +1018,9 @@
 #pragma unroll
               for (int mt = 0; mt < 4; ++mt) {
                 const f32x4 eg = *(const LAS f32x4*)(SC + 16 * mt + 4 * fq), be = *(const LAS f32x4*)(SC + 128 + 16 * mt + 4 * fq);
-#pragma unroll
-                for (int j = 0; j < 4; ++j) { const float v = bf2f(*(const LAS bf16_t*)(buf + GB_V + (16 * mt + 4 * fq + j) * 128 + (n0 + fr) * 2)); rr[mt][j] = be[j] * (v - eg[j] * acc[mt][j]); }
+                const s16x4 vv = lds_tr16(buf + GB_V + (16 * mt + 4 * fq + ((lane >> 2) & 3)) * 128 + (n0 + 4 * (lane & 3)) * 2);
+#pragma unroll
+                for (int j = 0; j < 4; ++j) { const float v = bf2f((bf16_t)vv[j]); rr[mt][j] = be[j] * (v - eg[j] * acc[mt][j]); }
               } }
             SCHED_FENCE();
             bf16x8 Rb[2] = {pack_bf8(rr[0], rr[1]), pack_bf8(rr[2], rr[3])};
@@ -961,7 +1065,7 @@
             SCHED_FENCE();
             const bool want_o = ctx_out || row0 < RL;
             if (want_o) {
-                LAS unsigned char* ost = lds + 2 * GB_SIZE + wave * 2048;
+                LAS unsigned char* ost = lds + 2 * GB_SIZE + (s & 1) * GDN_OT_BYTES;
                 f32x4 oa[4];
                 { bf16x8 Qf[4][4];
 #pragma unroll
@@ -989,20 +1093,18 @@
 #pragma unroll
                 for (int it = 0; it < 4; ++it)
 #pragma unroll
-                    for (int j = 0; j < 4; ++j) *(LAS bf16_t*)(ost + (16 * it + 4 * fq + j) * 32 + fr * 2) = (bf16_t)f2bf(oa[it][j]);
-                wave_sync();
-                bf16_t* og = (bf16_t*)(P.ws + T_OGDN) + ((size_t)dir * ROWS + row0) * 512 + h * 128 + dvh * 64 + n0;
-#pragma unroll
-                for (int i = 0; i < 2; ++i) { const int c = lane + 64 * i, row = c >> 1, half = c & 1;
-                    *(u32x4*)(og + (size_t)row * 512 + half * 8) = *(const LAS u32x4*)(ost + row * 32 + half * 16); }
+                    for (int j = 0; j < 4; ++j) *(LAS bf16_t*)(ost + (16 * it + 4 * fq + j) * GDN_OT_LD + (n0 + fr) * 2) = (bf16_t)f2bf(oa[it][j]);
+                prev_row0 = row0;
             }
         }
         if (loader) VM_DRAIN(); else LGKM_DRAIN();
         RAW_BAR();
     }
+    if (!loader && prev_row0 >= 0) gdn_store_otile(P, lds + 2 * GB_SIZE + ((NS - 1) & 1) * GDN_OT_BYTES, prev_row0, dir, h, dvh, wave, opaque_i(lane0));
     VM_DRAIN(); block_sync();
 }
 
+constexpr int GLA_OT_LD = 80;
 constexpr int GL_RAW = 0, GL_RA = 32768, GL_V = 40960, GL_QK = 73728, GL_P = 106496, GL_VEC = 114688, GL_OST = 116736;
 struct GlaDmaOff { unsigned qk[2], v[4], ra; };
 DEV void gla_dma_offsets(GlaDmaOff& o, int pw, int lane) {
@@ -1010,7 +1112,7 @@
     for (int jj = 0; jj < 2; ++jj) { const int j = 4 * jj + pw, r = 8 * j + (lane >> 3), ch = (lane & 7) ^ ((r >> 1) & 7); o.qk[jj] = (unsigned)(r * 512 + ch * 8) * 2u; }
 #pragma unroll
     for (int jj = 0; jj < 4; ++jj) { const int j = 4 * jj + pw, r = 4 * j + (lane >> 4), ch = (lane & 15) ^ (r & 15); o.v[jj] = (unsigned)(r * 512 + ch * 8) * 2u; }
-    { const int idx = pw * 64 + lane, r = idx >> 2, c4 = idx & 3; o.ra = (unsigned)(r * 32 + c4 * 4) * 4u; }
+    { const int idx = pw * 64 + lane, r = idx >> 2, c4 = idx & 3; o.ra = (unsigned)(r * 32 + (c4 ^ ((r >> 2) & 3)) * 4) * 4u; }
 }
 DEV void gla_issue_raw(const Params& P, LAS unsigned char* lds, int slot, int pw, const GlaDmaOff& o, int gc, int h) {
     const size_t row0 = (size_t)gc * 64;
@@ -1032,11 +1134,12 @@
     const LAS float* RA = (const LAS float*)(lds + GL_RA + rslot * 4096);
     float bcs[4][4]; float toff = 0.f, bmid = 0.f;
     const int ra0 = (dir ? 63 - c : c) * 16 + g, rastep = dir ? -256 : 256;
+    const int raf = ((dir ? 63 - c : c) >> 2) & 3;
 #pragma unroll
     for (int mt = 0; mt < 4; ++mt) {
         f32x4 acc = {0.f, 0.f, 0.f, 0.f};
 #pragma unroll
-        for (int kk = 0; kk < 4; ++kk) acc = mfma4f32(RA[ra0 + mt * rastep + 4 * kk], wb[kk], acc);
+        for (int kk = 0; kk < 4; ++kk) acc = mfma4f32(RA[ra0 + mt * rastep + 4 * (kk ^ raf)], wb[kk], acc);
         float run = 0.f;
 #pragma unroll
         for (int r = 0; r < 4; ++r) { const float x = acc[r] + blr; run += (fminf(x, 0.f) - flog_raw(1.f + fexp_raw(-fabsf(x)))) * (1.0f / 16.0f); bcs[mt][r] = run; }
@@ -1119,12 +1222,14 @@
 #pragma unroll
               for (int jt = 0; jt < 4; ++jt) { pa[jt] = (f32x4){0.f, 0.f, 0.f, 0.f};
 #pragma unroll
-                  for (int k = 0; k < 2; ++k) pa[jt] = mfma16(qa[k], kb[jt][k], pa[jt]); }
-#pragma unroll
-              for (int jt = 0; jt < 4; ++jt)
-#pragma unroll
-                  for (int r = 0; r < 4; ++r) { const int i = 16 * it + 4 * fq + r, j = 16 * jt + fr; const bool keep = dir ? j >= i : j <= i;
-                      *(LAS bf16_t*)(lds + GL_P + swz128(i, j >> 3) + (j & 7) * 2) = (bf16_t)f2bf(keep ? pa[jt][r] : 0.f); }
+                  for (int k = 0; k < 2; ++k) pa[jt] = mfma16(kb[jt][k], qa[k], pa[jt]); }
+#pragma unroll
+              for (int jt = 0; jt < 4; ++jt) { const int i = 16 * it + fr, j0 = 16 * jt + 4 * fq;
+                  float pm[4];
+#pragma unroll
+                  for (int r = 0; r < 4; ++r) { const int j = j0 + r; const bool keep = dir ? j >= i : j <= i; pm[r] = keep ? pa[jt][r] : 0.f; }
+                  u32x2 w; w.x = pk2(pm[0], pm[1]); w.y = pk2(pm[2], pm[3]);
+                  *(LAS u32x2*)(lds + GL_P + swz128(i, j0 >> 3) + (j0 & 7) * 2) = w; }
             }
             LGKM_DRAIN(); PROF_B(20); RAW_BAR(); PROF_E(20);
             bf16x8 Vb[2][2], Sb[2][2];
@@ -1139,7 +1244,7 @@
                 for (int k = 0; k < 2; ++k) { const f32x4 e0 = *(const LAS f32x4*)(VEC + 32 * k + 4 * fq), e1 = *(const LAS f32x4*)(VEC + 32 * k + 16 + 4 * fq);
                     Sb[nt][k] = pack_bf8(S[2 * k][nt] * e0, S[2 * k + 1][nt] * e1); }
             if (ctx_out || row0 < RL) {
-                LAS unsigned char* ost = lds + GL_OST + cw * 4096;
+                LAS unsigned char* ost = lds + GL_OST + cw * (64 * GLA_OT_LD);
                 f32x4 oacc[4][2];
 #pragma unroll
                 for (int it = 0; it < 4; ++it) {
@@ -1155,12 +1260,12 @@
 #pragma unroll
                     for (int nt = 0; nt < 2; ++nt)
 #pragma unroll
-                        for (int j = 0; j < 4; ++j) *(LAS bf16_t*)(ost + (16 * it + 4 * fq + j) * 64 + (16 * nt + fr) * 2) = (bf16_t)f2bf(oacc[it][nt][j]);
+                        for (int j = 0; j < 4; ++j) *(LAS bf16_t*)(ost + (16 * it + 4 * fq + j) * GLA_OT_LD + (16 * nt + fr) * 2) = (bf16_t)f2bf(oacc[it][nt][j]);
                 wave_sync();
                 bf16_t* og = (bf16_t*)(P.ws + T_OGLA) + ((size_t)dir * ROWS + row0) * 512 + h * 128 + 32 * cw;
 #pragma unroll
                 for (int i = 0; i < 4; ++i) { const int c = lane + 64 * i, row = c >> 2, q4 = c & 3;
-                    *(u32x4*)(og + (size_t)row * 512 + q4 * 8) = *(const LAS u32x4*)(ost + row * 64 + q4 * 16); }
+                    *(u32x4*)(og + (size_t)row * 512 + q4 * 8) = *(const LAS u32x4*)(ost + row * GLA_OT_LD + q4 * 16); }
             }
 #pragma unroll
             for (int dkt = 0; dkt < 4; ++dkt) {
@@ -1184,7 +1289,7 @@
     for (int it = vb; it < GDN_ITEMS + GLA_ITEMS; it += nvb) {
         if (it < GDN_ITEMS) gdn_scan_item(P, lds, it, ctx_out); else gla_scan_item(P, lds, l, it - GDN_ITEMS, ctx_out);
     }
-    if (l == 1 && nvb > GDN_ITEMS + GLA_ITEMS && vb >= GDN_ITEMS + GLA_ITEMS) convert_weights(P, lds, vb - (GDN_ITEMS + GLA_ITEMS), nvb - (GDN_ITEMS + GLA_ITEMS), 1);
+    if (nvb > GDN_ITEMS + GLA_ITEMS && vb >= GDN_ITEMS + GLA_ITEMS) convert_weights(P, lds, vb - (GDN_ITEMS + GLA_ITEMS), nvb - (GDN_ITEMS + GLA_ITEMS), l + 1);
 }
 
 DEV void phase_merge(const Params& P, int l, int vb, int nvb) {
@@ -1228,20 +1333,23 @@
 
 DEV void phase_final(const Params& P, int vb, int nvb) {
     const int tid = tidx(), wave = tid >> 6, lane = tid & 63;
-    const float* ss = (const float*)(P.ws + WS_SUMSQ) + (size_t)4 * ROWS;
+    const float* ss = (const float*)(P.ws + WS_SUMSQ) + (size_t)4 * 4 * ROWS;
     f32x4 g[4];
 #pragma unroll
     for (int j = 0; j < 4; ++j) g[j] = *(const f32x4*)(P.final_norm_g + 4 * (64 * j + lane));
+    const bf16_t* xs = (const bf16_t*)P.out;
     for (int rowb = 2 * (vb * NWAVE + wave); rowb < RL; rowb += 2 * nvb * NWAVE) {
-        f32x4 v[2][4]; float sv[2];
-#pragma unroll
-        for (int u = 0; u < 2; ++u) { const int row = rowb + u < RL ? rowb + u : RL - 1; sv[u] = ss[row + (lane & 0)];
-#pragma unroll
-            for (int j = 0; j < 4; ++j) v[u][j] = *(const f32x4*)(P.out + (size_t)row * D + 4 * (64 * j + lane)); }
+        u32x2 v[2][4]; float sv[2];
+#pragma unroll
+        for (int u = 0; u < 2; ++u) { const int row = rowb + u < RL ? rowb + u : RL - 1; { const f32x4 sp = *(const f32x4*)(ss + (size_t)row * 4 + (lane & 0)); sv[u] = ((sp[0] + sp[1]) + sp[2]) + sp[3]; }
+#pragma unroll
+            for (int j = 0; j < 4; ++j) v[u][j] = *(const u32x2*)(xs + (size_t)row * pg8::XLD + pg8::XOFS + 4 * (64 * j + lane)); }
+        wave_sync();
 #pragma unroll
         for (int u = 0; u < 2; ++u) { const int row = rowb + u; if (row < RL) { const float rs = frsq(sv[u] * (1.0f / D) + EPSN);
 #pragma unroll
-            for (int j = 0; j < 4; ++j) *(f32x4*)(P.out + (size_t)row * D + 4 * (64 * j + lane)) = v[u][j] * rs * g[j]; } }
+            for (int j = 0; j < 4; ++j) { const f32x4 x = {bflo(v[u][j].x), bfhi(v[u][j].x), bflo(v[u][j].y), bfhi(v[u][j].y)};
+                *(f32x4*)(P.out + (size_t)row * D + 4 * (64 * j + lane)) = x * rs * g[j]; } } }
     }
 }
 
@@ -1269,12 +1377,13 @@
     if (ph == N_PHASES - 1) { phase_final(P, vb, nvb); return; }
     const int l = (ph - 2) / 8, sub = (ph - 2) % 8;
     const int Mx = l == 1 ? M_LAST : ROWS;
-    float* xc = (float*)(P.ws + WS_XC);
+    LAS float* red = (LAS float*)(lds + LDS_EPIRED);
+    bf16_t* xs = (bf16_t*)P.out; bf16_t* xcs = (bf16_t*)(P.ws + WS_XC);
     constexpr int PML = RL / 256, PMC = RC / 256;
     const bool defer = SKIP_CTX_LAST;
     if (sub == 0) {
         pg8::Gemm g{(const bf16_t*)(P.ws + T_A), (const bf16_t*)(P.ws + WS_WIN + (size_t)l * WIN_BYTES), ROWS, NP, D};
-        pg8::EpiIn E{ss + (size_t)(2 * l) * ROWS, (const float*)(P.ws + WS_SHW1) + (size_t)l * NMOD * NP, P.ws};
+        pg8::EpiIn E{ss + (size_t)(2 * l) * 4 * ROWS, (const float*)(P.ws + WS_SHW1) + (size_t)l * NMOD * NP, P.ws, lds + LDS_EPISTG};
         if (l == 0 || !defer) {
             pg8::StaticOrder S; S.init(ROWS, NP, nvb, vb);
             pg8::gemm_phase(lds + LDS_RING, g, S, E);
@@ -1283,7 +1392,7 @@
             const int nct = PMC * (D / 256), nhb = nct < nvb ? nct : nvb;
             { pg8::Gemm g2{(const bf16_t*)(P.ws + T_HID), (const bf16_t*)(P.ws + WS_WFF2), ROWS, D, FF};
               pg8::SegOrder S; S.init(PML, PMC, D, vb, nvb, 1 << 20);
-              pg8::EpiRes E2{P.out, xc, P.out, xc, MOD + 5 * D, GS + (size_t)(2) * NMOD * D, (bf16_t*)(P.ws + T_A), ss + (size_t)2 * ROWS};
+              pg8::EpiRes<true> E2{xs, xcs, xs, xcs, MOD + 5 * D, GS + (size_t)(2) * NMOD * D, (bf16_t*)(P.ws + T_A), ss + (size_t)2 * 4 * ROWS, red, lds + LDS_EPISTG};
               pg8::gemm_phase(lds + LDS_RING, g2, S, E2);
               if (vb < nhb) handoff_publish(cnt); }
             { const int ntot = PML * (NP / 256), nlight = nvb - nhb;
@@ -1301,26 +1410,28 @@
     } else if (sub == 4) { phase_merge(P, l, vb, nvb);
     } else if (sub == 5) {
         pg8::Gemm g{(const bf16_t*)(P.ws + T_Y), (const bf16_t*)(P.ws + WS_WOUT), Mx, D, D};
-        pg8::EpiRes E{l == 0 ? P.x : P.out, l == 0 ? P.ctx : xc, P.out, xc, MOD + (size_t)l * NMOD * 6 * D + 2 * D, GS + (size_t)(l * 2 + 1) * NMOD * D,
-                      (bf16_t*)(P.ws + T_A), ss + (size_t)(2 * l + 1) * ROWS};
-        if (l == 0 && defer) { pg8::SegOrder S; S.init(0, PML, D, vb, nvb, 1 << 20); pg8::gemm_phase(lds + LDS_RING, g, S, E); }
-        else { pg8::StaticOrder S; S.init(Mx, D, nvb, vb); pg8::gemm_phase(lds + LDS_RING, g, S, E); }
+        const float* gtp = MOD + (size_t)l * NMOD * 6 * D + 2 * D; const float* gsp = GS + (size_t)(l * 2 + 1) * NMOD * D; float* ssp = ss + (size_t)(2 * l + 1) * 4 * ROWS;
+        if (l == 0) { pg8::EpiRes<false> E{P.x, P.ctx, xs, xcs, gtp, gsp, (bf16_t*)(P.ws + T_A), ssp, red, lds + LDS_EPISTG};
+            if (defer) { pg8::SegOrder S; S.init(0, PML, D, vb, nvb, 1 << 20); pg8::gemm_phase(lds + LDS_RING, g, S, E); }
+            else { pg8::StaticOrder S; S.init(Mx, D, nvb, vb); pg8::gemm_phase(lds + LDS_RING, g, S, E); }
+        } else { pg8::EpiRes<true> E{xs, xcs, xs, xcs, gtp, gsp, (bf16_t*)(P.ws + T_A), ssp, red, lds + LDS_EPISTG};
+            pg8::StaticOrder S; S.init(Mx, D, nvb, vb); pg8::gemm_phase(lds + LDS_RING, g, S, E); }
     } else if (sub == 6) {
         pg8::Gemm g{(const bf16_t*)(P.ws + T_A), (const bf16_t*)(P.ws + WS_WFF1), Mx, FF, D};
-        pg8::EpiFF1 E{ss + (size_t)(2 * l + 1) * ROWS, (const float*)(P.ws + WS_SHW2) + (size_t)l * NMOD * FF, (bf16_t*)(P.ws + T_HID)};
+        pg8::EpiFF1 E{ss + (size_t)(2 * l + 1) * 4 * ROWS, (const float*)(P.ws + WS_SHW2) + (size_t)l * NMOD * FF, (bf16_t*)(P.ws + T_HID), lds + LDS_EPISTG};
         if (l == 0 && defer) {
             { pg8::Gemm g2{(const bf16_t*)(P.ws + WS_YC) - (size_t)RL * D, (const bf16_t*)(P.ws + WS_WOUT), ROWS, D, D};
-              pg8::EpiRes E2{P.x, P.ctx, P.out, xc, MOD + 2 * D, GS + (size_t)(1) * NMOD * D, (bf16_t*)(P.ws + T_A), ss + (size_t)1 * ROWS};
+              pg8::EpiRes<false> E2{P.x, P.ctx, xs, xcs, MOD + 2 * D, GS + (size_t)(1) * NMOD * D, (bf16_t*)(P.ws + T_A), ss + (size_t)1 * 4 * ROWS, red, lds + LDS_EPISTG};
               pg8::SegOrder S; S.init(PML, PMC, D, nvb - 1 - vb, nvb, 1 << 20); pg8::gemm_phase(lds + LDS_RING, g2, S, E2); }
             { pg8::SegOrder S; S.init(0, PML, FF, vb, nvb, 1 << 20); pg8::gemm_phase(lds + LDS_RING, g, S, E); }
         } else { pg8::StaticOrder S; S.init(Mx, FF, nvb, vb); pg8::gemm_phase(lds + LDS_RING, g, S, E); }
     } else {
         pg8::Gemm g{(const bf16_t*)(P.ws + T_HID), (const bf16_t*)(P.ws + WS_WFF2), Mx, D, FF};
-        pg8::EpiRes E{P.out, xc, P.out, xc, MOD + (size_t)l * NMOD * 6 * D + 5 * D, l == 0 ? GS + (size_t)(2) * NMOD * D : nullptr,
-                      (bf16_t*)(P.ws + T_A), ss + (size_t)(l == 0 ? 2 : 4) * ROWS};
+        pg8::EpiRes<true> E{xs, xcs, xs, xcs, MOD + (size_t)l * NMOD * 6 * D + 5 * D, l == 0 ? GS + (size_t)(2) * NMOD * D : nullptr,
+                      (bf16_t*)(P.ws + T_A), ss + (size_t)(l == 0 ? 2 : 4) * 4 * ROWS, red, lds + LDS_EPISTG};
         if (l == 0 && defer) {
             { pg8::Gemm g2{(const bf16_t*)(P.ws + T_A), (const bf16_t*)(P.ws + WS_WFF1), ROWS, FF, D};
-              pg8::EpiFF1 E2{ss + (size_t)1 * ROWS, (const float*)(P.ws + WS_SHW2), (bf16_t*)(P.ws + T_HID)};
+              pg8::EpiFF1 E2{ss + (size_t)1 * 4 * ROWS, (const float*)(P.ws + WS_SHW2), (bf16_t*)(P.ws + T_HID), lds + LDS_EPISTG};
               pg8::SegOrder S; S.init(PML, PMC, FF, nvb - 1 - vb, nvb, 1 << 20); pg8::gemm_phase(lds + LDS_RING, g2, S, E2); }
             { pg8::SegOrder S; S.init(0, PML, D, vb, nvb, 1 << 20); pg8::gemm_phase(lds + LDS_RING, g, S, E); }
         } else { pg8::StaticOrder S; S.init(Mx, D, nvb, vb); pg8::gemm_phase(lds + LDS_RING, g, S, E); }
```

Measured after the change: 2.669 ms. -7.5%, faster.
